# Performance work log

Measured on AMD Instinct MI355X. Metric: run time of the kernel, lower is better.

Reference implementation:

```python
"""Hybrid bidirectional encoder trunk: DEPTH residual layers with interleaved, parallel token mixers and a product-key expert-retrieval channel mixer.

Even layers: [Conformer convolution module | windowed GQA with per-head sink logit] as parallel head groups
  behind one combined input projection and one output projection.
Odd layers:  [dense GQA with per-head RMS-normalised q/k and 2-D axial rotary | chunked gMLP spatial gating]
  as parallel head groups behind one combined input projection and one output projection.
Every layer: pre-RMSNorm, mixer, residual; pre-RMSNorm, PEER channel mixer, residual. Final RMSNorm.

Input  x: (BATCH, SEQ, D_MODEL) float32.
Output  : (BATCH, SEQ, D_MODEL).
"""
import jax, jax.numpy as jnp
from jax import lax

D_MODEL = 1024
BATCH = 4
SEQ = 4096
DEPTH = 4

HEAD_DIM = 64
N_Q_HEADS = 8
N_KV_HEADS = 2
GQA_GROUPS = N_Q_HEADS // N_KV_HEADS
ATTN_WIDTH = N_Q_HEADS * HEAD_DIM
KV_WIDTH = N_KV_HEADS * HEAD_DIM
MIX_WIDTH = D_MODEL // 2
CONV_CH = MIX_WIDTH
CONV_WIDTH = 31
SGU_CH = MIX_WIDTH
SGU_GROUPS = 4
SGU_GROUP_CH = SGU_CH // SGU_GROUPS
CHUNK = 128
WINDOW = 128
BLOCK_Q = 128
GRID_W = 64
ROPE_THETA = 10000.0
IN_WIDTH = 2 * MIX_WIDTH + ATTN_WIDTH + 2 * KV_WIDTH
OUT_WIDTH = 2 * MIX_WIDTH
PEER_HEADS = 8
PEER_NKEYS = 128
PEER_EXPERTS = PEER_NKEYS * PEER_NKEYS
PEER_DKEY = 128
PEER_TOPK = 16
PEER_TOK_CHUNK = 128
EPS = 1e-6
NEG = -1e30
N_EVEN = (DEPTH + 1) // 2
N_ODD = DEPTH // 2


def rmsnorm(x, g):
    xf = x.astype(jnp.float32)
    y = xf * lax.rsqrt(jnp.mean(xf * xf, axis=-1, keepdims=True) + EPS)
    return (y * g.astype(jnp.float32)).astype(x.dtype)


def layernorm(x, g, b):
    xf = x.astype(jnp.float32)
    mu = jnp.mean(xf, axis=-1, keepdims=True)
    xc = xf - mu
    var = jnp.mean(xc * xc, axis=-1, keepdims=True)
    return (xc * lax.rsqrt(var + EPS) * g.astype(jnp.float32) + b.astype(jnp.float32)).astype(x.dtype)


def rope_angles(pos, dim):
    inv = ROPE_THETA ** (-jnp.arange(0, dim, 2, dtype=jnp.float32) / dim)
    ang = pos.astype(jnp.float32)[:, None] * inv[None, :]
    ang = jnp.concatenate([ang, ang], axis=-1)
    return jnp.cos(ang), jnp.sin(ang)


def apply_rope(x, cos, sin):
    xf = x.astype(jnp.float32)
    x1, x2 = jnp.split(xf, 2, axis=-1)
    rot = jnp.concatenate([-x2, x1], axis=-1)
    return (xf * cos[:, None, :] + rot * sin[:, None, :]).astype(x.dtype)


def apply_axial_rope(x, cos_r, sin_r, cos_c, sin_c):
    half = x.shape[-1] // 2
    return jnp.concatenate([apply_rope(x[..., :half], cos_r, sin_r),
                            apply_rope(x[..., half:], cos_c, sin_c)], axis=-1)


def conformer_conv(a_in, conv_w, conv_b, ln_g, ln_b):
    a = a_in[..., :CONV_CH] * jax.nn.sigmoid(a_in[..., CONV_CH:])
    a = lax.conv_general_dilated(a, conv_w.astype(a.dtype), window_strides=(1,),
                                 padding=[(CONV_WIDTH // 2, CONV_WIDTH // 2)],
                                 dimension_numbers=('NWC', 'WIO', 'NWC'),
                                 feature_group_count=CONV_CH)
    a = a + conv_b.astype(a.dtype)
    a = layernorm(a, ln_g, ln_b)
    return jax.nn.silu(a)


def windowed_sink_attention(q, k, v, sink):
    B, S, _, Dh = q.shape
    nb = S // BLOCK_Q
    qb = q.reshape(B, nb, BLOCK_Q, N_KV_HEADS, GQA_GROUPS, Dh)
    pad = ((0, 0), (BLOCK_Q, BLOCK_Q), (0, 0), (0, 0))
    kp = jnp.pad(k, pad).reshape(B, nb + 2, BLOCK_Q, N_KV_HEADS, Dh)
    vp = jnp.pad(v, pad).reshape(B, nb + 2, BLOCK_Q, N_KV_HEADS, Dh)
    kb = jnp.concatenate([kp[:, :-2], kp[:, 1:-1], kp[:, 2:]], axis=2)
    vb = jnp.concatenate([vp[:, :-2], vp[:, 1:-1], vp[:, 2:]], axis=2)
    s = jnp.einsum('bnqhgd,bnkhd->bhgnqk', qb, kb).astype(jnp.float32) * (Dh ** -0.5)
    blk = jnp.arange(nb)[:, None, None]
    qpos = blk * BLOCK_Q + jnp.arange(BLOCK_Q)[None, :, None]
    kpos = (blk - 1) * BLOCK_Q + jnp.arange(3 * BLOCK_Q)[None, None, :]
    mask = (jnp.abs(kpos - qpos) <= WINDOW) & (kpos >= 0) & (kpos < S)
    s = jnp.where(mask, s, NEG)
    sink_b = sink.astype(jnp.float32).reshape(1, N_KV_HEADS, GQA_GROUPS, 1, 1, 1)
    m = jnp.maximum(jnp.max(s, axis=-1, keepdims=True), sink_b)
    p = jnp.exp(s - m)
    denom = jnp.sum(p, axis=-1, keepdims=True) + jnp.exp(sink_b - m)
    p = (p / denom).astype(v.dtype)
    o = jnp.einsum('bhgnqk,bnkhd->bnqhgd', p, vb)
    return o.reshape(B, S, N_Q_HEADS * Dh)


def dense_block_attention(q, k, v):
    B, S, _, Dh = q.shape
    nb = S // BLOCK_Q
    qb = q.reshape(B, nb, BLOCK_Q, N_KV_HEADS, GQA_GROUPS, Dh).transpose(1, 0, 2, 3, 4, 5)
    scale = Dh ** -0.5

    def one_block(qblk):
        s = jnp.einsum('bqhgd,bkhd->bhgqk', qblk, k).astype(jnp.float32) * scale
        p = jax.nn.softmax(s, axis=-1).astype(v.dtype)
        return jnp.einsum('bhgqk,bkhd->bqhgd', p, v)

    o = lax.map(one_block, qb)
    return o.transpose(1, 0, 2, 3, 4, 5).reshape(B, S, N_Q_HEADS * Dh)


def spatial_gating(d_in, ln_g, ln_b, w_s, b_s):
    z = jax.nn.gelu(d_in)
    u, v = z[..., :SGU_CH], z[..., SGU_CH:]
    v = layernorm(v, ln_g, ln_b)
    B, S, _ = v.shape
    nc = S // CHUNK
    vc = v.reshape(B, nc, CHUNK, SGU_GROUPS, SGU_GROUP_CH)
    mixed = jnp.einsum('gpq,bnqgc->bnpgc', w_s.astype(v.dtype), vc) + b_s.T.astype(v.dtype)[:, :, None]
    return u * mixed.reshape(B, S, SGU_CH)


def peer(h, wq, subkeys, u_tab, v_tab):
    B, S, D = h.shape
    T = B * S
    ht = h.reshape(T, D)
    q = (ht @ wq).reshape(T, PEER_HEADS, 2, PEER_DKEY // 2)
    s = jnp.einsum('thpd,hpkd->thpk', q, subkeys.astype(q.dtype)).astype(jnp.float32)
    sv, si = lax.top_k(s, PEER_TOPK)
    cand = (sv[:, :, 0, :, None] + sv[:, :, 1, None, :]).reshape(T, PEER_HEADS, PEER_TOPK * PEER_TOPK)
    fv, fi = lax.top_k(cand, PEER_TOPK)
    i1 = jnp.take_along_axis(si[:, :, 0, :], fi // PEER_TOPK, axis=-1)
    i2 = jnp.take_along_axis(si[:, :, 1, :], fi % PEER_TOPK, axis=-1)
    eidx = i1 * PEER_NKEYS + i2
    gate = jax.nn.softmax(fv, axis=-1)
    nchunk = T // PEER_TOK_CHUNK

    def chunk_fn(args):
        xc, ec, gc = args
        uc = u_tab[ec]
        a = jnp.einsum('chkd,cd->chk', uc, xc).astype(jnp.float32)
        a = (jax.nn.gelu(a) * gc).astype(xc.dtype)
        vc = v_tab[ec]
        return jnp.einsum('chk,chkd->cd', a, vc)

    out = lax.map(chunk_fn, (ht.reshape(nchunk, PEER_TOK_CHUNK, D),
                             eidx.reshape(nchunk, PEER_TOK_CHUNK, PEER_HEADS, PEER_TOPK),
                             gate.reshape(nchunk, PEER_TOK_CHUNK, PEER_HEADS, PEER_TOPK)))
    return out.reshape(B, S, D)


def setup_inputs(seed: int = 0) -> dict:
    key = jax.random.key(seed)
    ks = jax.random.split(key, 24)
    f32 = jnp.float32

    def nrm(k, shape, scale):
        return jax.random.normal(k, shape, f32) * scale

    return {
        'x': nrm(ks[0], (BATCH, SEQ, D_MODEL), 1.0),
        'mix_norm_g': 1.0 + nrm(ks[1], (DEPTH, D_MODEL), 0.02),
        'ffn_norm_g': 1.0 + nrm(ks[2], (DEPTH, D_MODEL), 0.02),
        'final_norm_g': 1.0 + nrm(ks[3], (D_MODEL,), 0.02),
        'even_w_in': nrm(ks[4], (N_EVEN, D_MODEL, IN_WIDTH), D_MODEL ** -0.5),
        'even_w_out': nrm(ks[5], (N_EVEN, OUT_WIDTH, D_MODEL), OUT_WIDTH ** -0.5),
        'conv_w': nrm(ks[6], (N_EVEN, CONV_WIDTH, 1, CONV_CH), CONV_WIDTH ** -0.5),
        'conv_b': nrm(ks[7], (N_EVEN, CONV_CH), 0.02),
        'conv_ln_g': 1.0 + nrm(ks[8], (N_EVEN, CONV_CH), 0.02),
        'conv_ln_b': nrm(ks[9], (N_EVEN, CONV_CH), 0.02),
        'sink_logits': nrm(ks[10], (N_EVEN, N_Q_HEADS), 0.5),
        'odd_w_in': nrm(ks[11], (N_ODD, D_MODEL, IN_WIDTH), D_MODEL ** -0.5),
        'odd_w_out': nrm(ks[12], (N_ODD, OUT_WIDTH, D_MODEL), OUT_WIDTH ** -0.5),
        'q_norm_g': 1.0 + nrm(ks[13], (N_ODD, HEAD_DIM), 0.02),
        'k_norm_g': 1.0 + nrm(ks[14], (N_ODD, HEAD_DIM), 0.02),
        'sgu_ln_g': 1.0 + nrm(ks[15], (N_ODD, SGU_CH), 0.02),
        'sgu_ln_b': nrm(ks[16], (N_ODD, SGU_CH), 0.02),
        'sgu_w': nrm(ks[17], (N_ODD, SGU_GROUPS, CHUNK, CHUNK), CHUNK ** -0.5),
        'sgu_b': 1.0 + nrm(ks[18], (N_ODD, SGU_GROUPS, CHUNK), 0.02),
        'peer_wq': nrm(ks[19], (DEPTH, D_MODEL, PEER_HEADS * PEER_DKEY), D_MODEL ** -0.5),
        'peer_subkeys': nrm(ks[20], (DEPTH, PEER_HEADS, 2, PEER_NKEYS, PEER_DKEY // 2), (PEER_DKEY // 2) ** -0.5),
        'peer_u': nrm(ks[21], (DEPTH, PEER_EXPERTS, D_MODEL), D_MODEL ** -0.5),
        'peer_v': nrm(ks[22], (DEPTH, PEER_EXPERTS, D_MODEL), (PEER_HEADS * PEER_TOPK) ** -0.5),
    }


def reference(x, mix_norm_g, ffn_norm_g, final_norm_g, even_w_in, even_w_out, conv_w, conv_b,
              conv_ln_g, conv_ln_b, sink_logits, odd_w_in, odd_w_out, q_norm_g, k_norm_g,
              sgu_ln_g, sgu_ln_b, sgu_w, sgu_b, peer_wq, peer_subkeys, peer_u, peer_v):
    B, S, _ = x.shape
    ROWS = S // GRID_W
    pos = jnp.arange(S)
    cos1, sin1 = rope_angles(pos, HEAD_DIM)
    rows = jnp.repeat(jnp.arange(ROWS), GRID_W, total_repeat_length=S)
    cols = jnp.tile(jnp.arange(GRID_W), ROWS)
    cos_r, sin_r = rope_angles(rows, HEAD_DIM // 2)
    cos_c, sin_c = rope_angles(cols, HEAD_DIM // 2)
    o1 = 2 * MIX_WIDTH
    o2 = o1 + ATTN_WIDTH
    o3 = o2 + KV_WIDTH
    for layer in range(DEPTH):
        i = layer // 2
        h = rmsnorm(x, mix_norm_g[layer])
        if layer % 2 == 0:
            z = h @ even_w_in[i]
            a_out = conformer_conv(z[..., :o1], conv_w[i], conv_b[i], conv_ln_g[i], conv_ln_b[i])
            q = apply_rope(z[..., o1:o2].reshape(B, S, N_Q_HEADS, HEAD_DIM), cos1, sin1)
            k = apply_rope(z[..., o2:o3].reshape(B, S, N_KV_HEADS, HEAD_DIM), cos1, sin1)
            v = z[..., o3:].reshape(B, S, N_KV_HEADS, HEAD_DIM)
            b_out = windowed_sink_attention(q, k, v, sink_logits[i])
            y = jnp.concatenate([a_out, b_out], axis=-1) @ even_w_out[i]
        else:
            z = h @ odd_w_in[i]
            c1 = ATTN_WIDTH
            c2 = c1 + KV_WIDTH
            c3 = c2 + KV_WIDTH
            q = rmsnorm(z[..., :c1].reshape(B, S, N_Q_HEADS, HEAD_DIM), q_norm_g[i])
            k = rmsnorm(z[..., c1:c2].reshape(B, S, N_KV_HEADS, HEAD_DIM), k_norm_g[i])
            v = z[..., c2:c3].reshape(B, S, N_KV_HEADS, HEAD_DIM)
            q = apply_axial_rope(q, cos_r, sin_r, cos_c, sin_c)
            k = apply_axial_rope(k, cos_r, sin_r, cos_c, sin_c)
            c_out = dense_block_attention(q, k, v)
            d_out = spatial_gating(z[..., c3:], sgu_ln_g[i], sgu_ln_b[i], sgu_w[i], sgu_b[i])
            y = jnp.concatenate([c_out, d_out], axis=-1) @ odd_w_out[i]
        x = x + y
        h = rmsnorm(x, ffn_norm_g[layer])
        x = x + peer(h, peer_wq[layer], peer_subkeys[layer], peer_u[layer], peer_v[layer])
    return rmsnorm(x, final_norm_g)
```

## Files before the change

kernel.hip:

```cpp
#include <hip/hip_runtime.h>
#include <hip/hip_bf16.h>
#include <cmath>
#include <cstdio>
#include <cstdint>

#ifndef MK_ONE_LAUNCH
#define MK_ONE_LAUNCH 1
#endif
#ifndef PROBE_EMASK
#define PROBE_EMASK -1
#endif
#ifndef PROBE_PARITY
#define PROBE_PARITY -1
#endif
#ifndef PROBE_LITE
#define PROBE_LITE 0
#endif
#ifndef PROBE_STEP
#define PROBE_STEP -1
#endif

namespace {
constexpr int D = 1024, BATCH = 4, SEQ = 4096, T = BATCH * SEQ, DEPTH = 4;
constexpr int NIN = 1792, HD = 64, NQH = 8, NKVH = 2;
constexpr int PEER_E = 16384;
constexpr float EPS = 1e-6f;
constexpr float LOG2E = 1.4426950408889634f;
constexpr int NWAVES = 8, NT = NWAVES * 64;

constexpr size_t MiB = 1u << 20;
constexpr size_t WS_CTL = 0;
constexpr size_t WS_XRES = 1 * MiB;
constexpr size_t WS_HB = WS_XRES + 64 * MiB;
constexpr size_t WS_YCAT = WS_HB + 32 * MiB;
constexpr size_t WS_Z = WS_YCAT + 32 * MiB;
constexpr size_t WS_QP = WS_Z + 128 * MiB;
constexpr size_t WS_QB = WS_QP + 32 * MiB;
constexpr size_t WS_KB = WS_QB + 16 * MiB;
constexpr size_t WS_VT = WS_KB + 4 * MiB;
constexpr size_t WS_GLU = WS_VT + 4 * MiB;
constexpr size_t WS_VN = WS_GLU + 32 * MiB;
constexpr size_t WS_EIDX = WS_VN + 16 * MiB;
constexpr size_t WS_GATE = WS_EIDX + 8 * MiB;
constexpr size_t WS_WIN = WS_GATE + 8 * MiB;
constexpr size_t WS_WOUT = WS_WIN + 14 * MiB;
constexpr size_t WS_WQ = WS_WOUT + 8 * MiB;
constexpr size_t WS_SK = WS_WQ + 8 * MiB;
constexpr size_t WS_ROPE = WS_SK + 1 * MiB;
constexpr size_t WS_SCL = WS_ROPE + 2 * MiB;
constexpr size_t WS_X8 = WS_SCL + 1 * MiB;
constexpr size_t WS_SSQ = WS_X8 + 16 * MiB;
constexpr size_t WS_LNP = WS_SSQ + 8 * MiB;
constexpr size_t WS_WB = WS_LNP + 1 * MiB;
constexpr size_t WS_UB = WS_WB + 8 * MiB;
constexpr size_t WS_VB = WS_UB + 128 * MiB;
constexpr size_t WS_END = WS_VB + 128 * MiB;

constexpr int LDS_BYTES = 147456;

#define LAS __attribute__((address_space(3)))
typedef unsigned short bf16;
typedef short bf16x8 __attribute__((ext_vector_type(8)));
typedef float f32x4 __attribute__((ext_vector_type(4)));
typedef float f32x16 __attribute__((ext_vector_type(16)));
typedef unsigned u32x4 __attribute__((ext_vector_type(4)));
typedef unsigned u32x2 __attribute__((ext_vector_type(2)));
#define DI __device__ __forceinline__
#define MFMA32(a, b, c) __builtin_amdgcn_mfma_f32_32x32x16_bf16((a), (b), (c), 0, 0, 0)

typedef float f32x2 __attribute__((ext_vector_type(2)));
typedef __bf16 bf16x2_t __attribute__((ext_vector_type(2)));
DI unsigned f2bf(float f) { return (unsigned)__builtin_bit_cast(unsigned short, (__bf16)f); }
DI unsigned pk2(float lo, float hi) { const f32x2 v = {lo, hi}; return __builtin_bit_cast(unsigned, __builtin_convertvector(v, bf16x2_t)); }
DI float bf_lo(unsigned w) { return __uint_as_float(w << 16); }
DI float bf_hi(unsigned w) { return __uint_as_float(w & 0xffff0000u); }
DI float wave_sum(float v) {
#pragma unroll
    for (int o = 1; o < 64; o <<= 1) v += __shfl_xor(v, o);
    return v;
}
#define DPP_ADD(v, ctrl) ((v) + __builtin_bit_cast(float, __builtin_amdgcn_update_dpp(0, __builtin_bit_cast(int, (v)), (ctrl), 0xF, 0xF, true)))
DI float swap16_sum(float v) { const auto r = __builtin_amdgcn_permlane16_swap(__float_as_uint(v), __float_as_uint(v), false, false); return __uint_as_float(r[0]) + __uint_as_float(r[1]); }
DI float swap32_sum(float v) { const auto r = __builtin_amdgcn_permlane32_swap(__float_as_uint(v), __float_as_uint(v), false, false); return __uint_as_float(r[0]) + __uint_as_float(r[1]); }
DI float wave_sum_fast(float v) {
    v = DPP_ADD(v, 0xB1); v = DPP_ADD(v, 0x4E); v = DPP_ADD(v, 0x141); v = DPP_ADD(v, 0x140);
    v = swap16_sum(v); v = swap32_sum(v);
    return v;
}
DI float xor32f(float v, int lane) { const auto r = __builtin_amdgcn_permlane32_swap(__float_as_uint(v), __float_as_uint(v), false, false); return __uint_as_float((lane & 32) ? r[0] : r[1]); }
DI unsigned pack_i8x4(float a, float b, float c_, float d) {
    unsigned p = __builtin_amdgcn_cvt_pk_u8_f32(__builtin_rintf(a + 128.0f), 0, 0u);
    p = __builtin_amdgcn_cvt_pk_u8_f32(__builtin_rintf(b + 128.0f), 1, p);
    p = __builtin_amdgcn_cvt_pk_u8_f32(__builtin_rintf(c_ + 128.0f), 2, p);
    p = __builtin_amdgcn_cvt_pk_u8_f32(__builtin_rintf(d + 128.0f), 3, p);
    return p ^ 0x80808080u;
}
DI float sigmoidf_(float x) { return 1.0f / (1.0f + __expf(-x)); }
DI float gelu_tanh(float x) {
    const float u = 0.7978845608028654f * (x + 0.044715f * x * x * x);
    const float e = __expf(2.0f * u);
    const float th = 1.0f - 2.0f / (e + 1.0f);
    return 0.5f * x * (1.0f + th);
}
DI int crow(int reg, int h) { return (reg & 3) + 8 * (reg >> 2) + 4 * h; }

struct Args {
    const float* in[23];
    float* out;
    unsigned char* ws;
    int ph_lo, ph_hi;
};

struct Ctx {
    LAS unsigned char* lds;
    int tid, lane, wave, vcu, G, vid;
};
constexpr int ARGS_OFF = 147456 - 512;
DI const float* inp(const Ctx& c, int k) {
    volatile LAS unsigned* p = (volatile LAS unsigned*)(c.lds + ARGS_OFF) + 2 * k;
    const unsigned lo = __builtin_amdgcn_readfirstlane(p[0]), hi = __builtin_amdgcn_readfirstlane(p[1]);
    return (const float*)(const float __attribute__((address_space(1)))*)(((unsigned long long)hi << 32) | lo);
}

#define XB_TMO      128
#define XB_XCNT(j)  (256  + 64 * (j))
#define XB_XSUB(j)  (1280 + 64 * (j))
#define XB_XGEN(j)  (2304 + 64 * (j))
#define XB_TOP      3328
#define XB_TOPGEN   3392
#define XCD_BAR_WORDS 3456
#define XB_SPIN_CAP (1u << 22)
DI unsigned xb_ld(unsigned* p) { return __hip_atomic_load(p, __ATOMIC_RELAXED, __HIP_MEMORY_SCOPE_AGENT); }
DI unsigned xb_add(unsigned* p, unsigned v) { return __hip_atomic_fetch_add(p, v, __ATOMIC_RELAXED, __HIP_MEMORY_SCOPE_AGENT); }
DI unsigned xb_xcc_id() { return (unsigned)__builtin_amdgcn_s_getreg((3 << 11) | 20) & 0xFu; }
#define XB_SPIN(cond, bar) do { unsigned _sp = 0; while (cond) { __builtin_amdgcn_s_sleep(1); \
    if ((++_sp & 255u) == 0u) { if (xb_ld(&(bar)[XB_TMO])) break; if (_sp > XB_SPIN_CAP) { atomicAdd(&(bar)[XB_TMO], 1u); break; } } } } while (0)
struct XcdBarrier { unsigned* bar; unsigned x; volatile LAS unsigned* st; };
DI XcdBarrier xcd_barrier_post(unsigned* bar, volatile LAS unsigned* st) {
    XcdBarrier b; b.bar = bar; b.x = xb_xcc_id(); b.st = st;
    if (threadIdx.x == 0) st[2] = xb_add(&bar[XB_XCNT(b.x)], 1u);
    return b;
}
DI void xcd_barrier_complete(unsigned* bar, unsigned x, unsigned& nloc, unsigned& nx) {
    const unsigned G = gridDim.x * gridDim.y * gridDim.z;
    unsigned sum, cnt, mine, sp = 0u;
    for (;;) {
        sum = 0u; cnt = 0u; mine = 0u;
#pragma unroll
        for (unsigned j = 0; j < 16; ++j) { const unsigned c = xb_ld(&bar[XB_XCNT(j)]); sum += c; cnt += (c > 0u) ? 1u : 0u; mine = (j == x) ? c : mine; }
        if (sum == G) break;
        __builtin_amdgcn_s_sleep(1);
        if ((++sp & 255u) == 0u) { if (xb_ld(&bar[XB_TMO])) break; if (sp > XB_SPIN_CAP) { atomicAdd(&bar[XB_TMO], 1u); break; } }
    }
    nloc = mine > 0u ? mine : 1u; nx = cnt > 0u ? cnt : 1u;
}
DI void xcd_barrier(const XcdBarrier& b) {
    asm volatile("s_waitcnt vmcnt(0)" ::: "memory");
    __syncthreads();
    if (threadIdx.x == 0) {
        unsigned* bar = b.bar;
        __builtin_amdgcn_s_waitcnt(0);
        unsigned nloc = b.st[0], nx = b.st[1];
        if (nloc == 0u) { xcd_barrier_complete(bar, b.x, nloc, nx); b.st[0] = nloc; b.st[1] = nx; }
        const unsigned old = xb_add(&bar[XB_XSUB(b.x)], 1u);
        const unsigned gen = old / nloc;
        if (old + 1u == (gen + 1u) * nloc) {
            __builtin_amdgcn_fence(__ATOMIC_RELEASE, "agent");
            asm volatile("s_waitcnt vmcnt(0)" ::: "memory");
            const unsigned og = xb_add(&bar[XB_TOP], 1u);
            const unsigned tg = og / nx;
            if (og + 1u == (tg + 1u) * nx) xb_add(&bar[XB_TOPGEN], 1u);
            else XB_SPIN(xb_ld(&bar[XB_TOPGEN]) == tg, bar);
            __builtin_amdgcn_fence(__ATOMIC_ACQUIRE, "agent");
            xb_add(&bar[XB_XGEN(b.x)], 1u);
            asm volatile("s_waitcnt vmcnt(0)" ::: "memory");
        } else {
            XB_SPIN(xb_ld(&bar[XB_XGEN(b.x)]) == gen, bar);
            __builtin_amdgcn_fence(__ATOMIC_ACQUIRE, "agent");
            asm volatile("s_waitcnt vmcnt(0)" ::: "memory");
        }
    }
    __syncthreads();
}

DI int blkperm_even(int nb) {
    if (nb < 16) return 8 * (nb >> 2) + (nb & 3);
    if (nb < 32) { const int x = nb - 16; return 8 * (x >> 2) + 4 + (x & 3); }
    if (nb < 48) { const int x = nb - 32, head = x >> 1, half = x & 1; return 8 * (4 + (head >> 2)) + 4 * half + (head & 3); }
    if (nb < 52) { const int x = nb - 48, head = x >> 1, half = x & 1; return 48 + 4 * half + head; }
    { const int x = nb - 52, head = x >> 1, part = x & 1; return 48 + 4 * head + 2 + part; }
}
DI int blkperm_odd(int nb) {
    if (nb < 16) { const int head = nb >> 1, half = nb & 1; return 8 * (head >> 2) + 4 * half + (head & 3); }
    if (nb < 20) { const int x = nb - 16, head = x >> 1, half = x & 1; return 16 + 4 * half + head; }
    if (nb < 24) { const int x = nb - 20, head = x >> 1, part = x & 1; return 16 + 4 * head + 2 + part; }
    return nb;
}
DI void transpose_item(const float* W, int K, int N, bf16* WT, LAS float* scr, int item, int lane, const float* gk, int perm) {
    const int nblk = N / 32, kb = item / nblk, nb = item % nblk, k0 = 64 * kb, n0 = 32 * nb, nd0 = 32 * (perm == 1 ? blkperm_even(nb) : perm == 2 ? blkperm_odd(nb) : nb);
#pragma unroll
    for (int i = 0; i < 8; ++i) { const int kk = 8 * i + (lane >> 3), nn = 4 * (lane & 7);
        const f32x4 w4 = *(const f32x4*)(W + (size_t)(k0 + kk) * N + n0 + nn) * (gk ? gk[k0 + kk] : 1.0f);
        scr[kk * 33 + nn] = w4.x; scr[kk * 33 + nn + 1] = w4.y; scr[kk * 33 + nn + 2] = w4.z; scr[kk * 33 + nn + 3] = w4.w; }
    asm volatile("s_waitcnt lgkmcnt(0)" ::: "memory");
    const int c = lane & 7;
#pragma unroll
    for (int j = 0; j < 4; ++j) { const int n = (lane >> 3) + 8 * j; const LAS float* s = scr + (8 * c) * 33 + n;
        u32x4 o; o.x = pk2(s[0 * 33], s[1 * 33]); o.y = pk2(s[2 * 33], s[3 * 33]); o.z = pk2(s[4 * 33], s[5 * 33]); o.w = pk2(s[6 * 33], s[7 * 33]);
        *(u32x4*)(WT + (size_t)(nd0 + n) * K + k0 + 8 * c) = o; }
    asm volatile("s_waitcnt lgkmcnt(0)" ::: "memory");
}
DI void cvt_stream(const float* src, bf16* dst, size_t n8, size_t gtid, size_t gthreads) {
    for (size_t i = gtid; i < n8; i += gthreads) {
        const f32x4 a = *(const f32x4*)(src + i * 8), b = *(const f32x4*)(src + i * 8 + 4);
        u32x4 o; o.x = pk2(a.x, a.y); o.y = pk2(a.z, a.w); o.z = pk2(b.x, b.y); o.w = pk2(b.z, b.w);
        *(u32x4*)(dst + i * 8) = o;
    }
}

struct TabRow { f32x4 v[4]; };
DI void tabrow_load(TabRow& k, int lane, int lyr, int r, const float* usrc, const float* vsrc) {
    const int tab = r >= PEER_E, er = tab ? r - PEER_E : r;
    const f32x4* src = (const f32x4*)((tab ? vsrc : usrc) + ((size_t)lyr * PEER_E + er) * D) + lane;
#pragma unroll
    for (int j = 0; j < 4; ++j) k.v[j] = __builtin_nontemporal_load(src + 64 * j);
}
DI void tabrow_finish(TabRow& k, int lane, int lyr, int r, const float* fg, unsigned char* ws) {
    const int tab = r >= PEER_E, er = tab ? r - PEER_E : r;
    float am = 0.f;
#pragma unroll
    for (int j = 0; j < 4; ++j) { if (!tab) k.v[j] = k.v[j] * ((const f32x4*)(fg + (size_t)lyr * D))[lane + 64 * j];
        am = fmaxf(am, fmaxf(fmaxf(fabsf(k.v[j].x), fabsf(k.v[j].y)), fmaxf(fabsf(k.v[j].z), fabsf(k.v[j].w)))); }
    am = fmaxf(am, __builtin_bit_cast(float, __builtin_amdgcn_update_dpp(0, __builtin_bit_cast(int, am), 0xB1, 0xF, 0xF, true)));
    am = fmaxf(am, __builtin_bit_cast(float, __builtin_amdgcn_update_dpp(0, __builtin_bit_cast(int, am), 0x4E, 0xF, 0xF, true)));
    am = fmaxf(am, __builtin_bit_cast(float, __builtin_amdgcn_update_dpp(0, __builtin_bit_cast(int, am), 0x141, 0xF, 0xF, true)));
    am = fmaxf(am, __builtin_bit_cast(float, __builtin_amdgcn_update_dpp(0, __builtin_bit_cast(int, am), 0x140, 0xF, 0xF, true)));
    { const auto p = __builtin_amdgcn_permlane16_swap(__float_as_uint(am), __float_as_uint(am), false, false); am = fmaxf(__uint_as_float(p[0]), __uint_as_float(p[1])); }
    { const auto p = __builtin_amdgcn_permlane32_swap(__float_as_uint(am), __float_as_uint(am), false, false); am = fmaxf(__uint_as_float(p[0]), __uint_as_float(p[1])); }
    float sc = 1.f;
    if (am > 0.f) sc = tab ? __uint_as_float(__float_as_uint(448.0f / am) & 0x7F800000u) : 127.0f / am;
    unsigned char* dst = ws + (tab ? WS_VB : WS_UB) + (size_t)lyr * PEER_E * D + (size_t)er * 128 + ((4 * lane) & 127);
#pragma unroll
    for (int j = 0; j < 4; ++j) { int p = __builtin_amdgcn_cvt_pk_fp8_f32(k.v[j].x * sc, k.v[j].y * sc, 0, false); p = __builtin_amdgcn_cvt_pk_fp8_f32(k.v[j].z * sc, k.v[j].w * sc, p, true);
        if (!tab) p = (int)pack_i8x4(k.v[j].x * sc, k.v[j].y * sc, k.v[j].z * sc, k.v[j].w * sc);
        __builtin_nontemporal_store((unsigned)p, (unsigned*)(dst + (size_t)(2 * j + (lane >> 5)) * (PEER_E * 128))); }
    if (lane == 0) ((float*)(ws + WS_SCL))[(size_t)(tab * DEPTH + lyr) * PEER_E + er] = 1.0f / sc;
}
DI void phase_prologue(const Ctx& c, unsigned char* ws) {
    LAS float* scr = (LAS float*)(c.lds + c.wave * 8704);
    const int gw = c.vcu * NWAVES + c.wave, NGW = c.G * NWAVES;
    constexpr int I_IN = (D / 64) * (NIN / 32), I_SQ = (D / 64) * (D / 32), I_L = I_IN + 2 * I_SQ;
    for (int it = gw; it < DEPTH * I_L; it += NGW) {
        const int l = it / I_L; int r = it % I_L; const int i = l >> 1;
        if (r < I_IN) { const float* W = inp(c, (l & 1) ? 11 : 4) + (size_t)i * D * NIN;
            transpose_item(W, D, NIN, (bf16*)(ws + WS_WIN) + (size_t)l * NIN * D, scr, r, c.lane, inp(c, 1) + (size_t)l * D, (l & 1) ? 2 : 1); continue; }
        r -= I_IN;
        if (r < I_SQ) { const float* W = inp(c, (l & 1) ? 12 : 5) + (size_t)i * D * D;
            transpose_item(W, D, D, (bf16*)(ws + WS_WOUT) + (size_t)l * D * D, scr, r, c.lane, nullptr, 0); continue; }
        r -= I_SQ;
        transpose_item(inp(c, 19) + (size_t)l * D * D, D, D, (bf16*)(ws + WS_WQ) + (size_t)l * D * D, scr, r, c.lane, inp(c, 2) + (size_t)l * D, 0);
    }
    const size_t gtid = (size_t)c.vcu * NT + c.tid, gth = (size_t)c.G * NT;
    cvt_stream(inp(c, 20), (bf16*)(ws + WS_SK), (size_t)DEPTH * 16 * 128 * 64 / 8, gtid, gth);
    {
        const float* usrc = inp(c, 21); const float* vsrc = inp(c, 22); const float* fg = inp(c, 2);
        for (int r0 = gw; r0 < 2 * PEER_E; r0 += 4 * NGW) {
            TabRow R[4];
#pragma unroll
            for (int k = 0; k < 4; ++k) tabrow_load(R[k], c.lane, 0, r0 + k * NGW < 2 * PEER_E ? r0 + k * NGW : r0, usrc, vsrc);
#pragma unroll
            for (int k = 0; k < 4; ++k) if (r0 + k * NGW < 2 * PEER_E) tabrow_finish(R[k], c.lane, 0, r0 + k * NGW, fg, ws);
        }
    }
    { const float* xin = inp(c, 0); float* ssq = (float*)(ws + WS_SSQ);
      for (int m = gw; m < T; m += NGW) {
          const f32x4* xr = (const f32x4*)(xin + (size_t)m * D) + c.lane;
          u32x2* o8 = (u32x2*)(ws + WS_HB + (size_t)m * D * 2) + c.lane; float sq = 0.f;
#pragma unroll
          for (int j = 0; j < 4; ++j) { const f32x4 v = xr[64 * j]; sq += (v.x * v.x + v.y * v.y) + (v.z * v.z + v.w * v.w);
              u32x2 o; o.x = pk2(v.x, v.y); o.y = pk2(v.z, v.w); o8[64 * j] = o; }
          sq = wave_sum_fast(sq); if (c.lane < 8) ssq[(size_t)m * 8 + c.lane] = c.lane ? 0.f : sq; } }
    float* rope = (float*)(ws + WS_ROPE);
    for (size_t i = gtid; i < (size_t)SEQ * 32; i += gth) {
        const int pos = (int)(i >> 5), fi = (int)(i & 31);
        const float inv = exp2f(-(float)(2 * fi) * (13.287712379549449f / 64.0f));
        const float ang = (float)pos * inv;
        const float rh = ang * 0.15915493667125702f, re = fmaf(ang, 0.15915493667125702f, -rh) + ang * 6.4206382432985265e-09f;
        const float fr = (rh - rintf(rh)) + re;
        rope[i] = __builtin_amdgcn_cosf(fr); rope[(size_t)SEQ * 32 + i] = __builtin_amdgcn_sinf(fr);
    }
    for (size_t i = gtid; i < 64 * 16; i += gth) {
        const int pos = (int)(i >> 4), fi = (int)(i & 15);
        const float inv = exp2f(-(float)(2 * fi) * (13.287712379549449f / 32.0f));
        const float ang = (float)pos * inv;
        const float rh = ang * 0.15915493667125702f, re = fmaf(ang, 0.15915493667125702f, -rh) + ang * 6.4206382432985265e-09f;
        const float fr = (rh - rintf(rh)) + re;
        rope[(size_t)2 * SEQ * 32 + i] = __builtin_amdgcn_cosf(fr); rope[(size_t)2 * SEQ * 32 + 1024 + i] = __builtin_amdgcn_sinf(fr);
    }
}

DI void phase_final(const Ctx& c, const float* x, const float* g, float* out) {
    const int gw = c.vcu * NWAVES + c.wave, NGW = c.G * NWAVES;
    for (int m = gw; m < T; m += NGW) {
        const f32x4* xr = (const f32x4*)(x + (size_t)m * D) + c.lane;
        f32x4 v[4]; float s = 0.f;
#pragma unroll
        for (int j = 0; j < 4; ++j) { v[j] = xr[64 * j]; s += (v[j].x * v[j].x + v[j].y * v[j].y) + (v[j].z * v[j].z + v[j].w * v[j].w); }
        const float r = 1.0f / sqrtf(wave_sum(s) * (1.0f / D) + EPS);
        f32x4* o = (f32x4*)(out + (size_t)m * D) + c.lane;
#pragma unroll
        for (int j = 0; j < 4; ++j) { const f32x4 gg = ((const f32x4*)g)[c.lane + 64 * j]; o[64 * j] = v[j] * r * gg; }
    }
}

DI float rnorm8(const float* p) { const f32x4 a = ((const f32x4*)p)[0], b = ((const f32x4*)p)[1];
    return 1.0f / sqrtf((((a.x + a.y) + (a.z + a.w)) + ((b.x + b.y) + (b.z + b.w))) * (1.0f / 1024.0f) + EPS); }
DI float rnorm16(const float* p) { float s = 0.f;
#pragma unroll
    for (int j = 0; j < 4; ++j) { const f32x4 a = ((const f32x4*)p)[j]; s += (a.x + a.y) + (a.z + a.w); }
    return 1.0f / sqrtf(s * (1.0f / 1024.0f) + EPS); }
namespace pg8 {
#define PG8_LAS __attribute__((address_space(3)))
typedef unsigned short bf16_t;
typedef short bf16x8 __attribute__((ext_vector_type(8)));
typedef float f32x4 __attribute__((ext_vector_type(4)));
typedef unsigned u32x4 __attribute__((ext_vector_type(4)));
constexpr int BM = 256, BK = 64, HALF = 128, HTB = HALF * BK * 2  , STAGE_BYTES = 8 * HTB, NXCD = 8, WGM = 8;

__host__ __device__ __forceinline__ int lds_byte(int r, int c) { const int st = (r >> 4) * 2 + (c >> 5), rr = r & 15, cc = c & 31, ob = rr * 64 + cc * 2; return st * 1024 + (ob ^ (((ob >> 9) & 1) << 5)); }
__host__ __device__ __forceinline__ void stage_rc(int b, int& R, int& C) { const int st = b / 1024, sb = b % 1024, swz = sb ^ (((sb >> 9) & 1) << 5); R = (st >> 1) * 16 + swz / 64; C = (st & 1) * 32 + (swz % 64) / 2; }
__host__ __device__ __forceinline__ int perm32(int rho) { const int n = rho >> 4, i = rho & 15; return 8 * (i >> 2) + 4 * n + (i & 3); }

struct Unit { int pm, pn; };
struct Gemm { const bf16_t* A; const bf16_t* Bt; int M, N, K; };

struct StaticOrder {
    int nM, nN, nwg, G, c;
    __host__ __device__ void init(int M, int N, int G_, int c_) { nM = M / BM; nN = N / BM; nwg = nM * nN; G = G_; c = c_; }
    __host__ __device__ bool next(int i, Unit& u) const {
        const long L = (long)i * G + c; if (L >= nwg) return false;
        int wgid = (int)L; { const int q = nwg / NXCD, r = nwg % NXCD, xcd = wgid % NXCD, off = wgid / NXCD; wgid = (xcd < r ? xcd * (q + 1) : r * (q + 1) + (xcd - r) * q) + off; }
        const int nig = WGM * nN, gid = wgid / nig, fm = gid * WGM, gsz = (nM - fm) < WGM ? (nM - fm) : WGM;
        u.pm = fm + ((wgid % nig) % gsz); u.pn = (wgid % nig) / gsz; return true;
    }
    __device__ __forceinline__ void a_ready(const Unit&) const {}
    __device__ __forceinline__ void done(const Unit&) const {}
};

__device__ __forceinline__ unsigned cvt_pk_bf16(float lo, float hi) { unsigned r; asm volatile("v_cvt_pk_bf16_f32 %0, %1, %2" : "=v"(r) : "v"(lo), "v"(hi)); return r; }
typedef float f32x2 __attribute__((ext_vector_type(2)));
__device__ __forceinline__ f32x2 gelu_pk(f32x2 v) {
    const f32x2 av = __builtin_elementwise_abs(v), d = av * 0.2316418882f + 1.0f;
    f32x2 t; t.x = __builtin_amdgcn_rcpf(d.x); t.y = __builtin_amdgcn_rcpf(d.y);
    f32x2 q = t * 0.5307027145f + (-0.7265760135f); q = q * t + 0.7107068705f; q = q * t + (-0.142248368f); q = q * t + 0.127414796f; q = q * t;
    const f32x2 s = (v * v) * (-0.72134752044f);
    f32x2 e; e.x = __builtin_amdgcn_exp2f(s.x); e.y = __builtin_amdgcn_exp2f(s.y);
    const f32x2 m = v * (q * e), r = v - m;
    f32x2 o; o.x = v.x < 0.f ? m.x : r.x; o.y = v.y < 0.f ? m.y : r.y; return o;
}

template <int ACT  > struct EpiBf16 {
    static constexpr bool PERM = true, AFTER_DRAIN = false; static_assert(ACT == 0 || ACT == 1, "EpiBf16: ACT is 0 (none) or 1 (gelu_pk)");
    bf16_t* O; int ldc; const float* bias; int split_cols; size_t split_stride; float scale0;
    __device__ __forceinline__ void operator()(const f32x4 (&acc)[2][2][4][2], const Unit& u, int wr, int wc, int fr, int fq) const {
        const int row0 = u.pm * BM + wr * 64 + fr; int colt = u.pn * BM; bf16_t* base = O;
        float sc = 1.f; if (split_cols) { const int t = colt / split_cols; base += (size_t)t * split_stride; colt -= t * split_cols; if (t == 0) sc = scale0; }
        const int col0 = colt + wc * 32 + 8 * fq, bcol0 = u.pn * BM + wc * 32 + 8 * fq;
        f32x4 bv[2][2];
#pragma unroll
        for (int bj = 0; bj < 2; ++bj)
#pragma unroll
            for (int n = 0; n < 2; ++n) bv[bj][n] = bias ? *(const f32x4*)(bias + bcol0 + bj * HALF + 4 * n) : (f32x4){0.f, 0.f, 0.f, 0.f};
#pragma unroll
        for (int ai = 0; ai < 2; ++ai)
#pragma unroll
            for (int m = 0; m < 4; ++m) { bf16_t* rowp = base + (size_t)(row0 + ai * HALF + m * 16) * ldc + col0;
#pragma unroll
                for (int bj = 0; bj < 2; ++bj) { f32x4 v0 = acc[ai][bj][m][0] + bv[bj][0], v1 = acc[ai][bj][m][1] + bv[bj][1];
                    if (ACT == 1) { f32x2 a = gelu_pk((f32x2){v0[0], v0[1]}), b = gelu_pk((f32x2){v0[2], v0[3]}), c = gelu_pk((f32x2){v1[0], v1[1]}), d = gelu_pk((f32x2){v1[2], v1[3]});
                        v0 = (f32x4){a.x, a.y, b.x, b.y}; v1 = (f32x4){c.x, c.y, d.x, d.y}; }
                    v0 = v0 * sc; v1 = v1 * sc; u32x4 w; w.x = cvt_pk_bf16(v0[0], v0[1]); w.y = cvt_pk_bf16(v0[2], v0[3]); w.z = cvt_pk_bf16(v1[0], v1[1]); w.w = cvt_pk_bf16(v1[2], v1[3]);
                    *(u32x4*)(rowp + bj * HALF) = w; } }
    }
};

template <class Epi, class Sched, bool ALIGN_EPI = false, bool SP2 = false>
__device__ __forceinline__ void gemm_phase(PG8_LAS unsigned char* lds, const Gemm g, const Sched& S, const Epi& E, const int tid_in) {
    const int tid = tid_in, wid = __builtin_amdgcn_readfirstlane(tid >> 6), lane = tid & 63, wr = wid >> 2, wc = wid & 3, fr = lane & 15, fq = lane >> 4;
    const int K = g.K, nt = K / BK;
    unsigned voffA[2], voffB[2];
#pragma unroll
    for (int i = 0; i < 2; ++i) { int R, C; stage_rc(tid * 16 + i * 8192, R, C); const int Rb = Epi::PERM ? ((R & ~31) + perm32(R & 31)) : R;
        voffA[i] = (unsigned)(R * K + C) * 2u; voffB[i] = (unsigned)(Rb * K + C) * 2u; }
    const size_t kstep = (size_t)(BK * 2);
    const size_t hstep = (size_t)HALF * K * 2;
    const size_t tstep = 2 * hstep;
    const unsigned ldsw = (unsigned)wid * 1024u;
    const int aoff = lds_byte(wr * 64 + fr, fq * 8), boff = lds_byte(wc * 32 + fr, fq * 8);
#define PG8_SA(b, h) (((b) * 2 + (h)) * HTB)
#define PG8_SB(b, h) ((4 + (b) * 2 + (h)) * HTB)
#define PG8_STAGE(bufoff, gbase, voff) do { _Pragma("unroll") for (int _i = 0; _i < 2; ++_i) \
        __builtin_amdgcn_global_load_lds((const unsigned*)((const char*)(gbase) + (voff)[_i]), (PG8_LAS unsigned*)(lds + (bufoff) + ldsw + _i * 8192), 16, 0, 0); } while (0)
#define PG8_LDA(dst, b, h) do { _Pragma("unroll") for (int m = 0; m < 4; ++m) _Pragma("unroll") for (int k = 0; k < 2; ++k) dst[m][k] = *(const PG8_LAS bf16x8*)(lds + PG8_SA(b, h) + aoff + m * 2048 + k * 1024); } while (0)
#define PG8_LDB(dst, b, h) do { _Pragma("unroll") for (int n = 0; n < 2; ++n) _Pragma("unroll") for (int k = 0; k < 2; ++k) dst[n][k] = *(const PG8_LAS bf16x8*)(lds + PG8_SB(b, h) + boff + n * 2048 + k * 1024); } while (0)
#define PG8_MMA(ai, bj, At, Bt) do { __builtin_amdgcn_s_setprio(1); _Pragma("unroll") for (int m = 0; m < 4; ++m) _Pragma("unroll") for (int n = 0; n < 2; ++n) _Pragma("unroll") for (int k = 0; k < 2; ++k) \
        acc[ai][bj][m][n] = __builtin_amdgcn_mfma_f32_16x16x32_bf16(Bt[n][k], At[m][k], acc[ai][bj][m][n], 0, 0, 0); __builtin_amdgcn_s_setprio(0); } while (0)
#define PG8_WAIT_V(n) asm volatile("s_waitcnt vmcnt(" #n ")" ::: "memory")
#define PG8_WAIT_L(n) asm volatile("s_waitcnt lgkmcnt(" #n ")" ::: "memory")
#define PG8_BAR __builtin_amdgcn_s_barrier()
#define PG8_SCHED __builtin_amdgcn_sched_barrier(0)
    Unit cur, nxt; int ui = 0;
    if (!S.next(0, cur)) return;
    f32x4 acc[2][2][4][2];
#pragma unroll
    for (int a = 0; a < 2; ++a)
#pragma unroll
        for (int b = 0; b < 2; ++b)
#pragma unroll
            for (int m = 0; m < 4; ++m)
#pragma unroll
                for (int n = 0; n < 2; ++n) acc[a][b][m][n] = (f32x4){0.f, 0.f, 0.f, 0.f};
    bf16x8 At[4][2], B0[2][2], B1[2][2];
    const char* cA = (const char*)g.A + (size_t)cur.pm * tstep; const char* cB = (const char*)g.Bt + (size_t)cur.pn * tstep;
    S.a_ready(cur);
    if constexpr (SP2) {
        PG8_STAGE(PG8_SB(0, 0), cB, voffB); PG8_STAGE(PG8_SB(0, 1), cB + hstep, voffB); PG8_STAGE(PG8_SA(0, 0), cA, voffA); PG8_STAGE(PG8_SA(0, 1), cA + hstep, voffA);
        if (wr == 1) PG8_BAR;
        PG8_WAIT_V(2); PG8_BAR;
        PG8_STAGE(PG8_SB(1, 0), cB + kstep, voffB); PG8_STAGE(PG8_SA(1, 0), cA + kstep, voffA); PG8_STAGE(PG8_SB(1, 1), cB + hstep + kstep, voffB);
        PG8_WAIT_V(6); PG8_BAR;
    } else {
        PG8_STAGE(PG8_SB(0, 0), cB, voffB); PG8_STAGE(PG8_SA(0, 0), cA, voffA); PG8_STAGE(PG8_SB(0, 1), cB + hstep, voffB); PG8_STAGE(PG8_SA(0, 1), cA + hstep, voffA);
        if (wr == 1) PG8_BAR;
        PG8_WAIT_V(4); PG8_BAR;
        PG8_STAGE(PG8_SB(1, 0), cB + kstep, voffB); PG8_STAGE(PG8_SA(1, 0), cA + kstep, voffA); PG8_STAGE(PG8_SB(1, 1), cB + hstep + kstep, voffB);
        PG8_WAIT_V(6); PG8_BAR;
    }
    for (;;) {
        const bool has_next = S.next(ui + 1, nxt);
        const char* nA = has_next ? (const char*)g.A + (size_t)nxt.pm * tstep : cA; const char* nB = has_next ? (const char*)g.Bt + (size_t)nxt.pn * tstep : cB;
        for (int t = 0; t < nt; t += 2) {
            const bool last = (t == nt - 2);
            const char* a1 = cA + (size_t)(t + 1) * kstep;
            const char* a2 = last ? nA : cA + (size_t)(t + 2) * kstep; const char* b2 = last ? nB : cB + (size_t)(t + 2) * kstep;
            const char* a3 = a2 + kstep; const char* b3 = b2 + kstep;
            if (last && has_next) S.a_ready(nxt);
            if constexpr (SP2) {
            PG8_LDB(B0, 0, 0); PG8_LDB(B1, 0, 1); PG8_SCHED; PG8_LDA(At, 0, 0); PG8_STAGE(PG8_SA(1, 1), a1 + hstep, voffA);
            PG8_WAIT_V(8); PG8_WAIT_L(0); PG8_BAR; PG8_MMA(0, 0, At, B0); PG8_MMA(0, 1, At, B1); PG8_BAR; PG8_SCHED;
            PG8_LDA(At, 0, 1); PG8_STAGE(PG8_SB(0, 0), b2, voffB); PG8_STAGE(PG8_SB(0, 1), b2 + hstep, voffB); PG8_STAGE(PG8_SA(0, 0), a2, voffA);
            PG8_WAIT_V(8); PG8_WAIT_L(0); PG8_BAR; PG8_MMA(1, 0, At, B0); PG8_MMA(1, 1, At, B1); PG8_BAR; PG8_SCHED;
            PG8_LDB(B0, 1, 0); PG8_LDB(B1, 1, 1); PG8_SCHED; PG8_LDA(At, 1, 0); PG8_STAGE(PG8_SA(0, 1), a2 + hstep, voffA);
            PG8_WAIT_V(8); PG8_WAIT_L(0); PG8_BAR; PG8_MMA(0, 0, At, B0); PG8_MMA(0, 1, At, B1); PG8_BAR; PG8_SCHED;
            PG8_LDA(At, 1, 1); PG8_STAGE(PG8_SB(1, 0), b3, voffB); PG8_STAGE(PG8_SB(1, 1), b3 + hstep, voffB); PG8_STAGE(PG8_SA(1, 0), a3, voffA);
            PG8_WAIT_V(8); PG8_WAIT_L(0); PG8_BAR; PG8_MMA(1, 0, At, B0); PG8_MMA(1, 1, At, B1); PG8_BAR; PG8_SCHED;
            } else {
            PG8_LDB(B0, 0, 0); PG8_SCHED; PG8_LDA(At, 0, 0); PG8_STAGE(PG8_SA(1, 1), a1 + hstep, voffA);
            PG8_WAIT_L(8); PG8_BAR; PG8_WAIT_L(0); PG8_MMA(0, 0, At, B0); PG8_BAR; PG8_SCHED;
            PG8_LDB(B1, 0, 1); PG8_STAGE(PG8_SB(0, 0), b2, voffB);
            PG8_BAR; PG8_WAIT_L(0); PG8_MMA(0, 1, At, B1); PG8_BAR;
            PG8_LDA(At, 0, 1); PG8_STAGE(PG8_SA(0, 0), a2, voffA);
            PG8_BAR; PG8_WAIT_L(0); PG8_MMA(1, 0, At, B0); PG8_BAR; PG8_SCHED;
            PG8_STAGE(PG8_SB(0, 1), b2 + hstep, voffB);
            PG8_WAIT_V(6); PG8_BAR; PG8_MMA(1, 1, At, B1); PG8_BAR;
            PG8_LDB(B0, 1, 0); PG8_SCHED; PG8_LDA(At, 1, 0); PG8_STAGE(PG8_SA(0, 1), a2 + hstep, voffA);
            PG8_WAIT_L(8); PG8_BAR; PG8_WAIT_L(0); PG8_MMA(0, 0, At, B0); PG8_BAR; PG8_SCHED;
            PG8_LDB(B1, 1, 1); PG8_STAGE(PG8_SB(1, 0), b3, voffB);
            PG8_BAR; PG8_WAIT_L(0); PG8_MMA(0, 1, At, B1); PG8_BAR;
            PG8_LDA(At, 1, 1); PG8_STAGE(PG8_SA(1, 0), a3, voffA);
            PG8_BAR; PG8_WAIT_L(0); PG8_MMA(1, 0, At, B0); PG8_BAR; PG8_SCHED;
            PG8_STAGE(PG8_SB(1, 1), b3 + hstep, voffB);
            PG8_WAIT_V(6); PG8_BAR; PG8_MMA(1, 1, At, B1); PG8_BAR;
            }
        }
        if constexpr (ALIGN_EPI) { if (wr == 0) PG8_BAR; }
        if constexpr (!Epi::AFTER_DRAIN) { E(acc, cur, wr, wc, fr, fq); S.done(cur); }
        if (!has_next) break;
#pragma unroll
        for (int a = 0; a < 2; ++a)
#pragma unroll
            for (int b = 0; b < 2; ++b)
#pragma unroll
                for (int m = 0; m < 4; ++m)
#pragma unroll
                    for (int n = 0; n < 2; ++n) acc[a][b][m][n] = (f32x4){0.f, 0.f, 0.f, 0.f};
        cur = nxt; cA = nA; cB = nB; ++ui;
        if constexpr (ALIGN_EPI) { if (wr == 1) PG8_BAR; }
    }
    PG8_WAIT_V(0);
    if constexpr (!ALIGN_EPI) { if (wr == 0) PG8_BAR; }
    PG8_BAR;
    if constexpr (Epi::AFTER_DRAIN) { E.fused(acc, cur, wr, wc, fr, fq, lds, wid, lane); S.done(cur); }
#undef PG8_SA
#undef PG8_SB
#undef PG8_STAGE
#undef PG8_LDA
#undef PG8_LDB
#undef PG8_MMA
#undef PG8_WAIT_V
#undef PG8_WAIT_L
#undef PG8_BAR
#undef PG8_SCHED
}
}

namespace pg8 {
struct EpiF32 {
    static constexpr bool PERM = true, AFTER_DRAIN = false;
    float* C; int ldc; const float* ssq;
    __device__ __forceinline__ void operator()(const f32x4 (&acc)[2][2][4][2], const Unit& u, int wr, int wc, int fr, int fq) const {
        const int row0 = u.pm * BM + wr * 64 + fr, col0 = u.pn * BM + wc * 32 + 8 * fq;
#pragma unroll
        for (int ai = 0; ai < 2; ++ai)
#pragma unroll
            for (int m = 0; m < 4; ++m) { const int row = row0 + ai * HALF + m * 16; float* rowp = C + (size_t)row * ldc + col0;
                const float r = ssq ? rnorm8(ssq + (size_t)row * 8) : 1.0f;
#pragma unroll
                for (int bj = 0; bj < 2; ++bj) { *(f32x4*)(rowp + bj * HALF) = acc[ai][bj][m][0] * r; *(f32x4*)(rowp + bj * HALF + 4) = acc[ai][bj][m][1] * r; } }
    }
};
struct EpiRes {
    static constexpr bool PERM = true, AFTER_DRAIN = false;
    int ldc; bf16_t* Cb; float* ssq; unsigned char* X8;
    __device__ __forceinline__ void operator()(const f32x4 (&acc)[2][2][4][2], const Unit& u, int wr, int wc, int fr, int fq) const {
        const int row0 = u.pm * BM + wr * 64 + fr, col0 = u.pn * BM + wc * 32 + 8 * fq;
#pragma unroll
        for (int ai = 0; ai < 2; ++ai)
#pragma unroll
            for (int m = 0; m < 4; ++m) { const int row = row0 + ai * HALF + m * 16; bf16_t* rowb = Cb + (size_t)row * ldc + col0; float sq = 0.f;
#pragma unroll
                for (int bj = 0; bj < 2; ++bj) { const u32x4 xi = *(const u32x4*)(rowb + bj * HALF);
                    const f32x4 o0 = (f32x4){__uint_as_float(xi.x << 16), __uint_as_float(xi.x & 0xffff0000u), __uint_as_float(xi.y << 16), __uint_as_float(xi.y & 0xffff0000u)} + acc[ai][bj][m][0],
                                o1 = (f32x4){__uint_as_float(xi.z << 16), __uint_as_float(xi.z & 0xffff0000u), __uint_as_float(xi.w << 16), __uint_as_float(xi.w & 0xffff0000u)} + acc[ai][bj][m][1];
                    sq += (o0[0] * o0[0] + o0[1] * o0[1]) + (o0[2] * o0[2] + o0[3] * o0[3]) + (o1[0] * o1[0] + o1[1] * o1[1]) + (o1[2] * o1[2] + o1[3] * o1[3]);
                    u32x4 w; w.x = cvt_pk_bf16(o0[0], o0[1]); w.y = cvt_pk_bf16(o0[2], o0[3]); w.z = cvt_pk_bf16(o1[0], o1[1]); w.w = cvt_pk_bf16(o1[2], o1[3]); *(u32x4*)(rowb + bj * HALF) = w;
                    typedef unsigned u32x2v __attribute__((ext_vector_type(2)));
                    *(u32x2v*)(X8 + (size_t)row * ldc + col0 + bj * HALF) = (u32x2v){pack_i8x4(o0[0] * 16.0f, o0[1] * 16.0f, o0[2] * 16.0f, o0[3] * 16.0f), pack_i8x4(o1[0] * 16.0f, o1[1] * 16.0f, o1[2] * 16.0f, o1[3] * 16.0f)}; }
                sq = swap16_sum(sq); sq = swap32_sum(sq);
                if (fq == 0) ssq[(size_t)row * 16 + u.pn * 4 + wc] = sq; }
    }
};
struct EpiEven {
    static constexpr bool PERM = true, AFTER_DRAIN = false;
    const float* ssq; const float* rope; float* glu; bf16_t* qb; bf16_t* kb; bf16_t* vb;
    __device__ __forceinline__ void operator()(const f32x4 (&acc)[2][2][4][2], const Unit& u, int wr, int wc, int fr, int fq) const {
        const int row0 = u.pm * BM + wr * 64 + fr, c8 = wc * 32 + 8 * fq;
#pragma unroll
        for (int ai = 0; ai < 2; ++ai)
#pragma unroll
            for (int m = 0; m < 4; ++m) { const int row = row0 + ai * HALF + m * 16, b = row / SEQ, sq = row % SEQ; const float r = rnorm8(ssq + (size_t)row * 8);
                float xa[8], xb[8];
#pragma unroll
                for (int e = 0; e < 4; ++e) { xa[e] = acc[ai][0][m][0][e] * r; xa[4 + e] = acc[ai][0][m][1][e] * r; xb[e] = acc[ai][1][m][0][e] * r; xb[4 + e] = acc[ai][1][m][1][e] * r; }
                if (u.pn < 4) {
                    float* gp = glu + (size_t)row * 512 + u.pn * 128 + c8; f32x4 o0, o1;
#pragma unroll
                    for (int e = 0; e < 4; ++e) { o0[e] = xa[e] * sigmoidf_(xb[e]); o1[e] = xa[4 + e] * sigmoidf_(xb[4 + e]); }
                    *(f32x4*)gp = o0; *(f32x4*)(gp + 4) = o1;
                } else if (u.pn < 6 || wc < 2) {
                    const float* cs = rope + (size_t)sq * 32 + 8 * fq; const float* sn = cs + (size_t)SEQ * 32;
                    const f32x4 c0 = *(const f32x4*)cs, c1 = *(const f32x4*)(cs + 4), s0 = *(const f32x4*)sn, s1 = *(const f32x4*)(sn + 4);
                    const float sc = (u.pn < 6) ? 0.125f * LOG2E : 1.0f; float o1[8], o2[8];
#pragma unroll
                    for (int e = 0; e < 8; ++e) { const float cc = e < 4 ? c0[e & 3] : c1[e & 3], ss = e < 4 ? s0[e & 3] : s1[e & 3]; o1[e] = (xa[e] * cc - xb[e] * ss) * sc; o2[e] = (xb[e] * cc + xa[e] * ss) * sc; }
                    bf16_t* dst = (u.pn < 6) ? qb + ((size_t)(b * 8 + 4 * (u.pn - 4) + wc) * SEQ + sq) * 64 + 8 * fq : kb + ((size_t)(b * 2 + wc) * SEQ + sq) * 64 + 8 * fq;
                    u32x4 w1, w2; w1.x = cvt_pk_bf16(o1[0], o1[1]); w1.y = cvt_pk_bf16(o1[2], o1[3]); w1.z = cvt_pk_bf16(o1[4], o1[5]); w1.w = cvt_pk_bf16(o1[6], o1[7]);
                    w2.x = cvt_pk_bf16(o2[0], o2[1]); w2.y = cvt_pk_bf16(o2[2], o2[3]); w2.z = cvt_pk_bf16(o2[4], o2[5]); w2.w = cvt_pk_bf16(o2[6], o2[7]);
                    *(u32x4*)dst = w1; *(u32x4*)(dst + 32) = w2;
                } else {
                    bf16_t* d0 = vb + ((size_t)(b * 2) * SEQ + sq) * 64 + 32 * (wc - 2) + 8 * fq; bf16_t* d1 = d0 + (size_t)SEQ * 64;
                    u32x4 w1, w2; w1.x = cvt_pk_bf16(xa[0], xa[1]); w1.y = cvt_pk_bf16(xa[2], xa[3]); w1.z = cvt_pk_bf16(xa[4], xa[5]); w1.w = cvt_pk_bf16(xa[6], xa[7]);
                    w2.x = cvt_pk_bf16(xb[0], xb[1]); w2.y = cvt_pk_bf16(xb[2], xb[3]); w2.z = cvt_pk_bf16(xb[4], xb[5]); w2.w = cvt_pk_bf16(xb[6], xb[7]);
                    *(u32x4*)d0 = w1; *(u32x4*)d1 = w2;
                } }
    }
};
struct EpiOdd {
    static constexpr bool PERM = true, AFTER_DRAIN = false;
    const float* ssq; const float* axc; const float* qg; const float* kg; float* ug; bf16_t* vraw; float* lnp; bf16_t* qb; bf16_t* kb; bf16_t* vb; int lane;
    __device__ __forceinline__ void operator()(const f32x4 (&acc)[2][2][4][2], const Unit& u, int wr, int wc, int fr, int fq) const {
        const int row0 = u.pm * BM + wr * 64 + fr, c8 = wc * 32 + 8 * fq; const float* axs = axc + 1024;
#pragma unroll
        for (int ai = 0; ai < 2; ++ai)
#pragma unroll
            for (int m = 0; m < 4; ++m) { const int row = row0 + ai * HALF + m * 16, b = row / SEQ, sq = row % SEQ; const float r = rnorm8(ssq + (size_t)row * 8);
                float xa[8], xb[8];
#pragma unroll
                for (int e = 0; e < 4; ++e) { xa[e] = acc[ai][0][m][0][e] * r; xa[4 + e] = acc[ai][0][m][1][e] * r; xb[e] = acc[ai][1][m][0][e] * r; xb[4 + e] = acc[ai][1][m][1][e] * r; }
                if (u.pn < 2 || (u.pn == 2 && wc < 2)) {
                    const bool isq = u.pn < 2; const float* g = isq ? qg : kg;
                    float ss = 0.f;
#pragma unroll
                    for (int e = 0; e < 8; ++e) ss += xa[e] * xa[e] + xb[e] * xb[e];
                    ss = swap16_sum(ss); ss = swap32_sum(ss);
                    const float rr = 1.0f / sqrtf(ss * (1.0f / 64.0f) + EPS);
                    const f32x4 g10 = *(const f32x4*)(g + 8 * fq), g11 = *(const f32x4*)(g + 8 * fq + 4), g20 = *(const f32x4*)(g + 32 + 8 * fq), g21 = *(const f32x4*)(g + 32 + 8 * fq + 4);
                    const int fi = 8 * (fq & 1), pr = sq >> 6, pc = sq & 63;
                    const f32x4 cr0 = *(const f32x4*)(axc + pr * 16 + fi), cr1 = *(const f32x4*)(axc + pr * 16 + fi + 4), sr0 = *(const f32x4*)(axs + pr * 16 + fi), sr1 = *(const f32x4*)(axs + pr * 16 + fi + 4);
                    const f32x4 cc0 = *(const f32x4*)(axc + pc * 16 + fi), cc1 = *(const f32x4*)(axc + pc * 16 + fi + 4), sc0 = *(const f32x4*)(axs + pc * 16 + fi), sc1 = *(const f32x4*)(axs + pc * 16 + fi + 4);
                    const float sgn = (fq < 2) ? -1.0f : 1.0f, sc = isq ? 0.125f * LOG2E : 1.0f; float o1[8], o2[8];
#pragma unroll
                    for (int e = 0; e < 8; ++e) { const float x1 = xa[e] * rr * (e < 4 ? g10[e & 3] : g11[e & 3]), x2 = xb[e] * rr * (e < 4 ? g20[e & 3] : g21[e & 3]);
                        const float p1 = xor32f(x1, lane), p2 = xor32f(x2, lane);
                        o1[e] = (x1 * (e < 4 ? cr0[e & 3] : cr1[e & 3]) + sgn * p1 * (e < 4 ? sr0[e & 3] : sr1[e & 3])) * sc;
                        o2[e] = (x2 * (e < 4 ? cc0[e & 3] : cc1[e & 3]) + sgn * p2 * (e < 4 ? sc0[e & 3] : sc1[e & 3])) * sc; }
                    bf16_t* dst = isq ? qb + ((size_t)(b * 8 + 4 * u.pn + wc) * SEQ + sq) * 64 + 8 * fq : kb + ((size_t)(b * 2 + wc) * SEQ + sq) * 64 + 8 * fq;
                    u32x4 w1, w2; w1.x = cvt_pk_bf16(o1[0], o1[1]); w1.y = cvt_pk_bf16(o1[2], o1[3]); w1.z = cvt_pk_bf16(o1[4], o1[5]); w1.w = cvt_pk_bf16(o1[6], o1[7]);
                    w2.x = cvt_pk_bf16(o2[0], o2[1]); w2.y = cvt_pk_bf16(o2[2], o2[3]); w2.z = cvt_pk_bf16(o2[4], o2[5]); w2.w = cvt_pk_bf16(o2[6], o2[7]);
                    *(u32x4*)dst = w1; *(u32x4*)(dst + 32) = w2;
                } else if (u.pn == 2) {
                    bf16_t* d0 = vb + ((size_t)(b * 2) * SEQ + sq) * 64 + 32 * (wc - 2) + 8 * fq; bf16_t* d1 = d0 + (size_t)SEQ * 64;
                    u32x4 w1, w2; w1.x = cvt_pk_bf16(xa[0], xa[1]); w1.y = cvt_pk_bf16(xa[2], xa[3]); w1.z = cvt_pk_bf16(xa[4], xa[5]); w1.w = cvt_pk_bf16(xa[6], xa[7]);
                    w2.x = cvt_pk_bf16(xb[0], xb[1]); w2.y = cvt_pk_bf16(xb[2], xb[3]); w2.z = cvt_pk_bf16(xb[4], xb[5]); w2.w = cvt_pk_bf16(xb[6], xb[7]);
                    *(u32x4*)d0 = w1; *(u32x4*)d1 = w2;
                } else if (u.pn < 5) {
                    float* up = ug + (size_t)row * 512 + 256 * (u.pn - 3) + c8; f32x4 o0, o1, o2, o3;
#pragma unroll
                    for (int e = 0; e < 4; ++e) { o0[e] = gelu_tanh(xa[e]); o1[e] = gelu_tanh(xa[4 + e]); o2[e] = gelu_tanh(xb[e]); o3[e] = gelu_tanh(xb[4 + e]); }
                    *(f32x4*)up = o0; *(f32x4*)(up + 4) = o1; *(f32x4*)(up + 128) = o2; *(f32x4*)(up + 132) = o3;
                } else {
                    float s1 = 0.f, s2 = 0.f;
#pragma unroll
                    for (int e = 0; e < 8; ++e) { xa[e] = gelu_tanh(xa[e]); xb[e] = gelu_tanh(xb[e]); s1 += xa[e] + xb[e]; s2 += xa[e] * xa[e] + xb[e] * xb[e]; }
                    bf16_t* vp = vraw + (size_t)row * 512 + 256 * (u.pn - 5) + c8;
                    u32x4 w1, w2; w1.x = cvt_pk_bf16(xa[0], xa[1]); w1.y = cvt_pk_bf16(xa[2], xa[3]); w1.z = cvt_pk_bf16(xa[4], xa[5]); w1.w = cvt_pk_bf16(xa[6], xa[7]);
                    w2.x = cvt_pk_bf16(xb[0], xb[1]); w2.y = cvt_pk_bf16(xb[2], xb[3]); w2.z = cvt_pk_bf16(xb[4], xb[5]); w2.w = cvt_pk_bf16(xb[6], xb[7]);
                    *(u32x4*)vp = w1; *(u32x4*)(vp + 128) = w2;
                    s1 = swap16_sum(s1); s1 = swap32_sum(s1); s2 = swap16_sum(s2); s2 = swap32_sum(s2);
                    if (fq == 0) { float* lp = lnp + ((size_t)row * 8 + (u.pn - 5) * 4 + wc) * 2; lp[0] = s1; lp[1] = s2; }
                } }
    }
};
struct EpiBf16Scale {
    static constexpr bool PERM = true, AFTER_DRAIN = false;
    bf16_t* O; int ldc; const float* ssq;
    __device__ __forceinline__ void operator()(const f32x4 (&acc)[2][2][4][2], const Unit& u, int wr, int wc, int fr, int fq) const {
        const int row0 = u.pm * BM + wr * 64 + fr, col0 = u.pn * BM + wc * 32 + 8 * fq;
#pragma unroll
        for (int ai = 0; ai < 2; ++ai)
#pragma unroll
            for (int m = 0; m < 4; ++m) { const int row = row0 + ai * HALF + m * 16; bf16_t* rowp = O + (size_t)row * ldc + col0;
                const float r = rnorm16(ssq + (size_t)row * 16);
#pragma unroll
                for (int bj = 0; bj < 2; ++bj) { const f32x4 v0 = acc[ai][bj][m][0] * r, v1 = acc[ai][bj][m][1] * r;
                    u32x4 w; w.x = cvt_pk_bf16(v0[0], v0[1]); w.y = cvt_pk_bf16(v0[2], v0[3]); w.z = cvt_pk_bf16(v1[0], v1[1]); w.w = cvt_pk_bf16(v1[2], v1[3]); *(u32x4*)(rowp + bj * HALF) = w; } }
    }
};
}

DI void conv_item(const Ctx& c, int item, const float* glu, const float* cw, const float* cb, const float* lng, const float* lnb, bf16* ycat) {
    const int t0 = item * 32, b = t0 / SEQ, s0 = t0 % SEQ, ch = c.tid;
    LAS float* sc = (LAS float*)c.lds;
    float v[62], w[31];
#pragma unroll
    for (int i = 0; i < 62; ++i) { const int s = s0 + i - 15; v[i] = (s >= 0 && s < SEQ) ? glu[((size_t)b * SEQ + s) * 512 + ch] : 0.f; }
#pragma unroll
    for (int j = 0; j < 31; ++j) w[j] = cw[j * 512 + ch];
    const float bias = cb[ch];
    __syncthreads();
#pragma unroll
    for (int i = 0; i < 32; ++i) { float acc = bias;
#pragma unroll
        for (int j = 0; j < 31; ++j) acc += w[j] * v[i + j];
        sc[i * 512 + ch] = acc; }
    __syncthreads();
#pragma unroll
    for (int q = 0; q < 4; ++q) {
        const int i = c.wave * 4 + q; float x[8]; float sm = 0.f;
#pragma unroll
        for (int m = 0; m < 8; ++m) { x[m] = sc[i * 512 + c.lane + 64 * m]; sm += x[m]; }
        const float mean = wave_sum(sm) * (1.0f / 512.0f); float sq = 0.f;
#pragma unroll
        for (int m = 0; m < 8; ++m) { x[m] -= mean; sq += x[m] * x[m]; }
        const float rstd = 1.0f / sqrtf(wave_sum(sq) * (1.0f / 512.0f) + EPS);
#pragma unroll
        for (int m = 0; m < 8; ++m) { const int cc = c.lane + 64 * m; const float y = x[m] * rstd * lng[cc] + lnb[cc];
            ycat[(size_t)(t0 + i) * D + cc] = (bf16)f2bf(y * sigmoidf_(y)); }
    }
}

template <bool WIN>
DI void attn_item(const Ctx& c, int item, const bf16* qb, const bf16* kb, const bf16* vt, bf16* ycat, int ycol0, const float* sink) {
    const int qblk = item & 63, kvh = (item >> 6) & 1, b = item >> 7;
    const int tid = c.tid, lane = c.lane, l31 = lane & 31, h = lane >> 5;
    const int head = kvh * 4 + (c.wave & 3), q0 = qblk * 64 + (c.wave >> 2) * 32;
    const bf16* qrow = qb + ((size_t)(b * 8 + head) * SEQ + q0 + l31) * 64;
    bf16x8 qf[4];
#pragma unroll
    for (int kk = 0; kk < 4; ++kk) qf[kk] = *(const bf16x8*)(qrow + 16 * kk + 8 * h);
    f32x16 o0, o1;
#pragma unroll
    for (int i = 0; i < 16; ++i) { o0[i] = 0.f; o1[i] = 0.f; }
    float m, l;
    if (WIN) { m = sink[head] * LOG2E; l = (h == 0) ? 1.f : 0.f; } else { m = -1e30f; l = 0.f; }
    const bf16* kbase = kb + (size_t)(b * 2 + kvh) * SEQ * 64;
    const bf16* vbase = vt + (size_t)(b * 2 + kvh) * SEQ * 64;
    int t_lo = 0, t_hi = 63;
    if (WIN) { t_lo = qblk - 2 < 0 ? 0 : qblk - 2; t_hi = qblk + 2 > 63 ? 63 : qblk + 2; }
    LAS unsigned char* sK = c.lds; LAS unsigned char* sV = c.lds + 64 * 144;
    const int qpos = q0 + l31;
    u32x4 rk = *(const u32x4*)(kbase + (size_t)(t_lo * 64 + (tid >> 3)) * 64 + (tid & 7) * 8);
    u32x4 rv = *(const u32x4*)(vbase + (size_t)(t_lo * 64 + (tid >> 3)) * 64 + (tid & 7) * 8);
    for (int kt = t_lo; kt <= t_hi; ++kt) {
        __syncthreads();
        *(LAS u32x4*)(sK + (tid >> 3) * 144 + (tid & 7) * 16) = rk;
        *(LAS u32x4*)(sV + (tid >> 3) * 192 + (tid & 7) * 16) = rv;
        __syncthreads();
        { const int kn = kt < t_hi ? kt + 1 : kt;
          rk = *(const u32x4*)(kbase + (size_t)(kn * 64 + (tid >> 3)) * 64 + (tid & 7) * 8);
          rv = *(const u32x4*)(vbase + (size_t)(kn * 64 + (tid >> 3)) * 64 + (tid & 7) * 8); }
        f32x16 s0, s1;
#pragma unroll
        for (int i = 0; i < 16; ++i) { s0[i] = 0.f; s1[i] = 0.f; }
#pragma unroll
        for (int kk = 0; kk < 4; ++kk) {
            const bf16x8 k0 = *(const LAS bf16x8*)(sK + l31 * 144 + (16 * kk + 8 * h) * 2);
            const bf16x8 k1 = *(const LAS bf16x8*)(sK + (32 + l31) * 144 + (16 * kk + 8 * h) * 2);
            s0 = MFMA32(k0, qf[kk], s0); s1 = MFMA32(k1, qf[kk], s1);
        }
        if (WIN) {
#pragma unroll
            for (int r = 0; r < 16; ++r) {
                const int kp0 = kt * 64 + crow(r, h), kp1 = kp0 + 32;
                const int d0 = kp0 - qpos, d1 = kp1 - qpos;
                if (d0 > 128 || d0 < -128) s0[r] = -1e30f;
                if (d1 > 128 || d1 < -128) s1[r] = -1e30f;
            }
        }
        float mx = s0[0];
#pragma unroll
        for (int r = 1; r < 16; ++r) mx = fmaxf(mx, s0[r]);
#pragma unroll
        for (int r = 0; r < 16; ++r) mx = fmaxf(mx, s1[r]);
        mx = fmaxf(mx, __shfl_xor(mx, 32));
        const float mn = fmaxf(m, mx), alpha = __builtin_amdgcn_exp2f(m - mn); m = mn;
        float ls = 0.f;
#pragma unroll
        for (int r = 0; r < 16; ++r) { s0[r] = __builtin_amdgcn_exp2f(s0[r] - mn); s1[r] = __builtin_amdgcn_exp2f(s1[r] - mn); ls += s0[r] + s1[r]; }
        l = l * alpha + ls;
        if (__any(alpha != 1.0f)) {
#pragma unroll
            for (int i = 0; i < 16; ++i) { o0[i] *= alpha; o1[i] *= alpha; }
        }
#pragma unroll
        for (int tl = 0; tl < 2; ++tl)
#pragma unroll
            for (int st = 0; st < 2; ++st) {
                u32x4 pp;
                if (tl == 0) { pp.x = pk2(s0[8 * st], s0[8 * st + 1]); pp.y = pk2(s0[8 * st + 2], s0[8 * st + 3]); pp.z = pk2(s0[8 * st + 4], s0[8 * st + 5]); pp.w = pk2(s0[8 * st + 6], s0[8 * st + 7]); }
                else         { pp.x = pk2(s1[8 * st], s1[8 * st + 1]); pp.y = pk2(s1[8 * st + 2], s1[8 * st + 3]); pp.z = pk2(s1[8 * st + 4], s1[8 * st + 5]); pp.w = pk2(s1[8 * st + 6], s1[8 * st + 7]); }
                const bf16x8 pf = __builtin_bit_cast(bf16x8, pp);
                const int gi = lane & 15, gg = lane >> 4;
                const int vaddr = (tl * 32 + 16 * st + 4 * h + (gi >> 2)) * 192 + (16 * (gg & 1) + 4 * (gi & 3)) * 2;
                typedef short v4i16_t __attribute__((ext_vector_type(4)));
                {
                    const v4i16_t lo = __builtin_amdgcn_ds_read_tr16_b64_v4i16((LAS v4i16_t*)(sV + vaddr)), hi = __builtin_amdgcn_ds_read_tr16_b64_v4i16((LAS v4i16_t*)(sV + vaddr + 8 * 192));
                    const bf16x8 vf = {lo[0], lo[1], lo[2], lo[3], hi[0], hi[1], hi[2], hi[3]};
                    o0 = MFMA32(vf, pf, o0);
                }
                {
                    const v4i16_t lo = __builtin_amdgcn_ds_read_tr16_b64_v4i16((LAS v4i16_t*)(sV + vaddr + 64)), hi = __builtin_amdgcn_ds_read_tr16_b64_v4i16((LAS v4i16_t*)(sV + vaddr + 64 + 8 * 192));
                    const bf16x8 vf = {lo[0], lo[1], lo[2], lo[3], hi[0], hi[1], hi[2], hi[3]};
                    o1 = MFMA32(vf, pf, o1);
                }
            }
    }
    const float lt = l + __shfl_xor(l, 32), inv = 1.0f / lt;
    bf16* orow = ycat + (size_t)(b * SEQ + q0 + l31) * D + ycol0 + head * 64;
#pragma unroll
    for (int g = 0; g < 4; ++g) {
        u32x2 w0; w0.x = pk2(o0[4 * g] * inv, o0[4 * g + 1] * inv); w0.y = pk2(o0[4 * g + 2] * inv, o0[4 * g + 3] * inv);
        u32x2 w1; w1.x = pk2(o1[4 * g] * inv, o1[4 * g + 1] * inv); w1.y = pk2(o1[4 * g + 2] * inv, o1[4 * g + 3] * inv);
        *(u32x2*)(orow + 8 * g + 4 * h) = w0; *(u32x2*)(orow + 32 + 8 * g + 4 * h) = w1;
    }
    __syncthreads();
}

DI void sgu_item(const Ctx& c, int item, const float* sw, const float* sb, const bf16* vn, const float* lnp, const float* lng, const float* lnb, const float* ug, bf16* ycat) {
    const int g = item & 3, n = (item >> 2) & 31, b = item >> 7;
    const int tid = c.tid, lane = c.lane, l31 = lane & 31, h = lane >> 5;
    LAS unsigned char* sW = c.lds; LAS unsigned char* sV = c.lds + 128 * 272;
    const float* wg = sw + (size_t)g * 128 * 128;
    __syncthreads();
#pragma unroll
    for (int i = 0; i < 4; ++i) { const int idx = tid + NT * i, row = idx >> 4, ch = idx & 15;
        const f32x4 a = *(const f32x4*)(wg + row * 128 + ch * 8), bq = *(const f32x4*)(wg + row * 128 + ch * 8 + 4);
        u32x4 o; o.x = pk2(a.x, a.y); o.y = pk2(a.z, a.w); o.z = pk2(bq.x, bq.y); o.w = pk2(bq.z, bq.w);
        *(LAS u32x4*)(sW + row * 272 + ch * 16) = o;
        const size_t tk = (size_t)b * SEQ + n * 128 + row;
        const u32x4 vv = *(const u32x4*)(vn + tk * 512 + g * 128 + ch * 8);
        float s1 = 0.f, s2 = 0.f;
#pragma unroll
        for (int p = 0; p < 4; ++p) { const f32x4 t4 = ((const f32x4*)(lnp + tk * 16))[p]; s1 += t4.x + t4.z; s2 += t4.y + t4.w; }
        const float mean = s1 * (1.0f / 512.0f), rstd = 1.0f / sqrtf(fmaxf(s2 * (1.0f / 512.0f) - mean * mean, 0.f) + EPS);
        const f32x4 ga = *(const f32x4*)(lng + g * 128 + ch * 8), gb = *(const f32x4*)(lng + g * 128 + ch * 8 + 4), ba = *(const f32x4*)(lnb + g * 128 + ch * 8), bb = *(const f32x4*)(lnb + g * 128 + ch * 8 + 4);
        u32x4 vo;
        vo.x = pk2((bf_lo(vv.x) - mean) * rstd * ga.x + ba.x, (bf_hi(vv.x) - mean) * rstd * ga.y + ba.y); vo.y = pk2((bf_lo(vv.y) - mean) * rstd * ga.z + ba.z, (bf_hi(vv.y) - mean) * rstd * ga.w + ba.w);
        vo.z = pk2((bf_lo(vv.z) - mean) * rstd * gb.x + bb.x, (bf_hi(vv.z) - mean) * rstd * gb.y + bb.y); vo.w = pk2((bf_lo(vv.w) - mean) * rstd * gb.z + bb.z, (bf_hi(vv.w) - mean) * rstd * gb.w + bb.w);
        *(LAS u32x4*)(sV + row * 272 + ch * 16) = vo; }
    __syncthreads();
    const int ct = c.wave & 3, pt0 = (c.wave >> 2) * 2;
    f32x16 acc[2];
#pragma unroll
    for (int j = 0; j < 2; ++j)
#pragma unroll
        for (int i = 0; i < 16; ++i) acc[j][i] = 0.f;
#pragma unroll
    for (int kk = 0; kk < 8; ++kk) {
        bf16x8 bfr;
#pragma unroll
        for (int j = 0; j < 8; ++j) bfr[j] = *(const LAS short*)(sV + (16 * kk + 8 * h + j) * 272 + (ct * 32 + l31) * 2);
#pragma unroll
        for (int j = 0; j < 2; ++j) {
            const bf16x8 af = *(const LAS bf16x8*)(sW + ((pt0 + j) * 32 + l31) * 272 + (16 * kk + 8 * h) * 2);
            acc[j] = MFMA32(af, bfr, acc[j]);
        }
    }
#pragma unroll
    for (int j = 0; j < 2; ++j)
#pragma unroll
        for (int r = 0; r < 16; ++r) {
            const int p = (pt0 + j) * 32 + crow(r, h), cc = ct * 32 + l31; const size_t t = (size_t)b * SEQ + n * 128 + p;
            const float mixed = acc[j][r] + sb[g * 128 + p];
            ycat[t * D + 512 + g * 128 + cc] = (bf16)f2bf(ug[t * 512 + g * 128 + cc] * mixed);
        }
}

DI unsigned fkey(float f, unsigned code, unsigned mask) { const unsigned b = __float_as_uint(f); const unsigned s = b ^ ((unsigned)((int)b >> 31) | 0x80000000u); return (s & ~mask) | code; }
DI float keyval(unsigned k, unsigned mask, unsigned mid) { const unsigned s = (k & ~mask) | mid; const unsigned b = (s & 0x80000000u) ? (s ^ 0x80000000u) : ~s; return __uint_as_float(b); }
#define CE_DESC(x, y) do { const unsigned mx_ = (x) > (y) ? (x) : (y), mn_ = (x) > (y) ? (y) : (x); (x) = mx_; (y) = mn_; } while (0)
DI void sort16_desc(unsigned (&a)[16]) {
    CE_DESC(a[0], a[1]); CE_DESC(a[2], a[3]); CE_DESC(a[0], a[2]); CE_DESC(a[1], a[3]); CE_DESC(a[1], a[2]); CE_DESC(a[4], a[5]); CE_DESC(a[6], a[7]);
    CE_DESC(a[4], a[6]); CE_DESC(a[5], a[7]); CE_DESC(a[5], a[6]); CE_DESC(a[0], a[4]); CE_DESC(a[2], a[6]); CE_DESC(a[2], a[4]); CE_DESC(a[1], a[5]);
    CE_DESC(a[3], a[7]); CE_DESC(a[3], a[5]); CE_DESC(a[1], a[2]); CE_DESC(a[3], a[4]); CE_DESC(a[5], a[6]); CE_DESC(a[8], a[9]); CE_DESC(a[10], a[11]);
    CE_DESC(a[8], a[10]); CE_DESC(a[9], a[11]); CE_DESC(a[9], a[10]); CE_DESC(a[12], a[13]); CE_DESC(a[14], a[15]); CE_DESC(a[12], a[14]); CE_DESC(a[13], a[15]);
    CE_DESC(a[13], a[14]); CE_DESC(a[8], a[12]); CE_DESC(a[10], a[14]); CE_DESC(a[10], a[12]); CE_DESC(a[9], a[13]); CE_DESC(a[11], a[15]); CE_DESC(a[11], a[13]);
    CE_DESC(a[9], a[10]); CE_DESC(a[11], a[12]); CE_DESC(a[13], a[14]); CE_DESC(a[0], a[8]); CE_DESC(a[4], a[12]); CE_DESC(a[4], a[8]); CE_DESC(a[2], a[10]);
    CE_DESC(a[6], a[14]); CE_DESC(a[6], a[10]); CE_DESC(a[2], a[4]); CE_DESC(a[6], a[8]); CE_DESC(a[10], a[12]); CE_DESC(a[1], a[9]); CE_DESC(a[5], a[13]);
    CE_DESC(a[5], a[9]); CE_DESC(a[3], a[11]); CE_DESC(a[7], a[15]); CE_DESC(a[7], a[11]); CE_DESC(a[3], a[5]); CE_DESC(a[7], a[9]); CE_DESC(a[11], a[13]);
    CE_DESC(a[1], a[2]); CE_DESC(a[3], a[4]); CE_DESC(a[5], a[6]); CE_DESC(a[7], a[8]); CE_DESC(a[9], a[10]); CE_DESC(a[11], a[12]); CE_DESC(a[13], a[14]);
}
DI void merge16_desc(unsigned (&a)[16], const unsigned (&b)[16]) {
#pragma unroll
    for (int i = 0; i < 16; ++i) a[i] = a[i] > b[15 - i] ? a[i] : b[15 - i];
#pragma unroll
    for (int j = 8; j > 0; j >>= 1)
#pragma unroll
        for (int i = 0; i < 16; ++i) { const int l = i ^ j; if (l > i) CE_DESC(a[i], a[l]); }
}
DI void pair_merge16(unsigned (&a)[16]) {
    unsigned lo[16], hi[16];
#pragma unroll
    for (int i = 0; i < 16; ++i) { const auto r = __builtin_amdgcn_permlane32_swap(a[i], a[i], false, false); lo[i] = r[0]; hi[i] = r[1]; }
    merge16_desc(lo, hi);
#pragma unroll
    for (int i = 0; i < 16; ++i) a[i] = lo[i];
}
struct CandTab { int ci[64], cj[64]; constexpr CandTab() : ci(), cj() { int n = 0; for (int i = 0; i < 16; ++i) for (int j = 0; j < 16; ++j) if ((i + 1) * (j + 1) <= 16) { ci[n] = i; cj[n] = j; ++n; } for (; n < 64; ++n) { ci[n] = -1; cj[n] = -1; } } };
constexpr CandTab CAND{};
DI unsigned pick_byte(unsigned w0, unsigned w1, unsigned w2, unsigned w3, unsigned i) {
    const unsigned w = (i & 8u) ? ((i & 4u) ? w3 : w2) : ((i & 4u) ? w1 : w0);
    return (w >> ((i & 3u) * 8u)) & 0xFFu;
}
DI void route_item(const Ctx& c, int item, const bf16* qp, const bf16* sk, int* eidx, float* gate, bool stage, int lds_off = 0) {
    const int hd = item & 7, tb = item >> 3;
    const int tid = c.tid, lane = c.lane, l31 = lane & 31, h = lane >> 5;
    LAS unsigned char* sS = c.lds + lds_off;
    if (stage) {
    __syncthreads();
#pragma unroll
    for (int i = 0; i < 4; ++i) { const int idx = tid + NT * i, row = idx >> 3, ch = idx & 7;
        *(LAS u32x4*)(sS + row * 144 + ch * 16) = *(const u32x4*)(sk + (size_t)hd * 2 * 128 * 64 + (size_t)row * 64 + ch * 8); }
    }
    const int t = tb * 256 + c.wave * 32 + l31;
    const bf16* qrow = qp + (size_t)t * D + hd * 128;
    bf16x8 qf[8];
#pragma unroll
    for (int kk = 0; kk < 8; ++kk) qf[kk] = *(const bf16x8*)(qrow + 16 * kk + 8 * h);
    if (stage) __syncthreads();
    unsigned sv[2][16];
#pragma unroll
    for (int p = 0; p < 2; ++p) {
        unsigned top[16];
#pragma unroll
        for (int tl = 0; tl < 4; ++tl) {
            f32x16 acc;
#pragma unroll
            for (int i = 0; i < 16; ++i) acc[i] = 32.0f;
#pragma unroll
            for (int kk = 0; kk < 4; ++kk) {
                const bf16x8 af = *(const LAS bf16x8*)(sS + (p * 128 + tl * 32 + l31) * 144 + (16 * kk + 8 * h) * 2);
                acc = MFMA32(af, qf[p * 4 + kk], acc);
            }
            unsigned g[16];
#pragma unroll
            for (int r = 0; r < 16; ++r) g[r] = (__float_as_uint(acc[r]) & ~127u) | ((unsigned)(127 - (tl * 32 + (r & 3) + 8 * (r >> 2))) - 4u * (unsigned)h);
            sort16_desc(g);
            if (tl == 0) {
#pragma unroll
                for (int i = 0; i < 16; ++i) top[i] = g[i];
            } else merge16_desc(top, g);
        }
        pair_merge16(top);
#pragma unroll
        for (int i = 0; i < 16; ++i) sv[p][i] = top[i];
    }
    float v0[16], v1[16];
#pragma unroll
    for (int i = 0; i < 16; ++i) { v0[i] = __uint_as_float((sv[0][i] & ~127u) | 64u) - 32.0f; v1[i] = __uint_as_float((sv[1][i] & ~127u) | 64u) - 32.0f; }
    unsigned ca[16], cb[16];
#pragma unroll
    for (int m = 0; m < 32; ++m) {
        constexpr int dummy = 0; (void)dummy;
        const int ia = CAND.ci[m], ja = CAND.cj[m], ib = CAND.ci[32 + m], jb = CAND.cj[32 + m];
        const unsigned ka = fkey(v0[ia] + v1[ja], (unsigned)(255 - (ia * 16 + ja)), 255u);
        const int ibc = ib >= 0 ? ib : 0, jbc = jb >= 0 ? jb : 0;
        const unsigned kb2 = (ib >= 0) ? fkey(v0[ibc] + v1[jbc], (unsigned)(255 - (ibc * 16 + jbc)), 255u) : 0u;
        const unsigned kx = h ? kb2 : ka;
        if (m < 16) ca[m] = kx; else cb[m - 16] = kx;
    }
    sort16_desc(ca); sort16_desc(cb); merge16_desc(ca, cb);
    pair_merge16(ca);
    unsigned p0[4], p1[4];
#pragma unroll
    for (int w = 0; w < 4; ++w) { p0[w] = 0u; p1[w] = 0u;
#pragma unroll
        for (int q = 0; q < 4; ++q) { p0[w] |= (127u - (sv[0][4 * w + q] & 127u)) << (8 * q); p1[w] |= (127u - (sv[1][4 * w + q] & 127u)) << (8 * q); } }
    float fv[16]; int ex[16];
#pragma unroll
    for (int r = 0; r < 16; ++r) { const unsigned code = 255u - (ca[r] & 255u); fv[r] = keyval(ca[r], 255u, 128u);
        ex[r] = (int)(pick_byte(p0[0], p0[1], p0[2], p0[3], code >> 4) * 128u + pick_byte(p1[0], p1[1], p1[2], p1[3], code & 15u)); }
    float sum = 0.f; const float mxv = fv[0];
#pragma unroll
    for (int r = 0; r < 16; ++r) { fv[r] = __expf(fv[r] - mxv); sum += fv[r]; }
    const float inv = 1.0f / sum;
    int eo[8]; float go[8];
#pragma unroll
    for (int r = 0; r < 8; ++r) { eo[r] = h ? ex[8 + r] : ex[r]; go[r] = (h ? fv[8 + r] : fv[r]) * inv; }
    int* ep = eidx + (size_t)t * 128 + hd * 16 + 8 * h; float* gp = gate + (size_t)t * 128 + hd * 16 + 8 * h;
    typedef int i32x4 __attribute__((ext_vector_type(4)));
    i32x4 e0, e1; e0.x = eo[0]; e0.y = eo[1]; e0.z = eo[2]; e0.w = eo[3]; e1.x = eo[4]; e1.y = eo[5]; e1.z = eo[6]; e1.w = eo[7];
    f32x4 g0, g1; g0.x = go[0]; g0.y = go[1]; g0.z = go[2]; g0.w = go[3]; g1.x = go[4]; g1.y = go[5]; g1.z = go[6]; g1.w = go[7];
    *(i32x4*)ep = e0; *(i32x4*)(ep + 4) = e1; *(f32x4*)gp = g0; *(f32x4*)(gp + 4) = g1;
}

struct GuTok { u32x4 seg[16]; u32x4 h; };
DI void gu_issue(GuTok& k, int lane, int q, int t, int e0, int e1, const unsigned char* ub, const unsigned char* x8) {
    const int sub = lane >> 3, ch = lane & 7;
    k.h = *(const u32x4*)(x8 + ((unsigned)t * (unsigned)D + (unsigned)(q * 128 + ch * 16)));
#pragma unroll
    for (int i = 0; i < 16; ++i) { const int src = (8 * i + sub) & 63; const int e = __shfl(i < 8 ? e0 : e1, src);
        k.seg[i] = *(const u32x4*)(ub + (unsigned)(q * (PEER_E * 128) + e * 128 + ch * 16)); }
}
DI float lane_xor4(float v, bool b2) {
    int r = __builtin_amdgcn_update_dpp(0, __builtin_bit_cast(int, v), 0x104, 0xF, 0x5, false);
    r = __builtin_amdgcn_update_dpp(r, __builtin_bit_cast(int, v), 0x114, 0xF, 0xA, false);
    (void)b2; return __builtin_bit_cast(float, r);
}
DI void gu_finish(const GuTok& k, int lane, bf16* pa_t) {
    const int sub = lane >> 3;
    const bool b0 = lane & 1, b1 = lane & 2, b2 = lane & 4;
    float d[16];
#pragma unroll
    for (int i = 0; i < 16; ++i) { int di = __builtin_amdgcn_sdot4((int)k.seg[i].x, (int)k.h.x, 0, false); di = __builtin_amdgcn_sdot4((int)k.seg[i].y, (int)k.h.y, di, false);
        di = __builtin_amdgcn_sdot4((int)k.seg[i].z, (int)k.h.z, di, false); di = __builtin_amdgcn_sdot4((int)k.seg[i].w, (int)k.h.w, di, false); d[i] = (float)di; }
    float r8[8], r4[4], r2[2];
#pragma unroll
    for (int i = 0; i < 8; ++i) { const float mine = b0 ? d[8 + i] : d[i], send = b0 ? d[i] : d[8 + i];
        r8[i] = mine + __builtin_bit_cast(float, __builtin_amdgcn_update_dpp(0, __builtin_bit_cast(int, send), 0xB1, 0xF, 0xF, true)); }
#pragma unroll
    for (int i = 0; i < 4; ++i) { const float mine = b1 ? r8[4 + i] : r8[i], send = b1 ? r8[i] : r8[4 + i];
        r4[i] = mine + __builtin_bit_cast(float, __builtin_amdgcn_update_dpp(0, __builtin_bit_cast(int, send), 0x4E, 0xF, 0xF, true)); }
#pragma unroll
    for (int i = 0; i < 2; ++i) { const float mine = b2 ? r4[2 + i] : r4[i], send = b2 ? r4[i] : r4[2 + i]; r2[i] = mine + lane_xor4(send, b2); }
    const int i0 = (b0 ? 8 : 0) + (b1 ? 4 : 0) + (b2 ? 2 : 0);
    __builtin_nontemporal_store((bf16)f2bf(r2[0]), pa_t + 8 * i0 + sub); __builtin_nontemporal_store((bf16)f2bf(r2[1]), pa_t + 8 * (i0 + 1) + sub);
}
DI void gu_wave(const Ctx& c, int q, int t_first, int t_step, const unsigned char* hb, const int* eidx, const unsigned char* ub, bf16* pa,
                int cl, const float* usrc, const float* vsrc, const float* fg, unsigned char* ws) {
    const int lane = c.lane;
    const int n = (t_first < T) ? (T - t_first + t_step - 1) >> __builtin_ctz(t_step) : 0;
    if (n == 0) return;
#define GU_ROUTE(tt, E0, E1) do { const int t_ = (tt) < T ? (tt) : t_first; E0 = eidx[(size_t)t_ * 128 + lane]; E1 = eidx[(size_t)t_ * 128 + 64 + lane]; } while (0)
    int ea0, ea1, eb0, eb1;
    GU_ROUTE(t_first, ea0, ea1);
    GU_ROUTE(t_first + t_step, eb0, eb1);
    GuTok A, B;
    if (c.wave & 1) __builtin_amdgcn_s_sleep(32);
    gu_issue(A, lane, q, t_first, ea0, ea1, ub, hb);
    int i = 0;
    const int gwv = c.vid * NWAVES + c.wave, ngw = c.G * NWAVES;
    int cr = gwv; TabRow R;
    if (cl < DEPTH && cr < 2 * PEER_E) tabrow_load(R, lane, cl, cr, usrc, vsrc);
    for (; i + 1 < n; i += 2) {
        const int t = t_first + i * t_step;
        if (cl < DEPTH && cr < 2 * PEER_E) { tabrow_finish(R, lane, cl, cr, fg, ws); cr += ngw; if (cr < 2 * PEER_E) tabrow_load(R, lane, cl, cr, usrc, vsrc); }
        gu_issue(B, lane, q, t + t_step, eb0, eb1, ub, hb);
        GU_ROUTE(t + 2 * t_step, ea0, ea1);
        gu_finish(A, lane, pa + ((size_t)q * T + t) * 128);
        if (i + 2 < n) gu_issue(A, lane, q, t + 2 * t_step, ea0, ea1, ub, hb);
        GU_ROUTE(t + 3 * t_step, eb0, eb1);
        gu_finish(B, lane, pa + ((size_t)q * T + t + t_step) * 128);
    }
    if (i < n) gu_finish(A, lane, pa + ((size_t)q * T + t_first + i * t_step) * 128);
    while (cl < DEPTH && cr < 2 * PEER_E) { tabrow_finish(R, lane, cl, cr, fg, ws); cr += ngw; if (cr < 2 * PEER_E) tabrow_load(R, lane, cl, cr, usrc, vsrc); }
#undef GU_ROUTE
}
DI void phase_w(const Ctx& c, const bf16* pa, const int* eidx, const float* gate, const float* uinv, const float* vinv, const float* ssq, float* wbuf,
                int cl, const float* usrc, const float* vsrc, const float* fg, unsigned char* ws) {
    const unsigned gth = (unsigned)c.G * NT;
    for (unsigned i0 = (unsigned)c.vcu * NT + c.tid; i0 < (unsigned)T * 128; i0 += 8 * gth) {
        float a[8]; int e[8]; float g[8], sq[8];
#pragma unroll
        for (int j = 0; j < 8; ++j) { const unsigned i = i0 + j * gth < (unsigned)T * 128 ? i0 + j * gth : i0; a[j] = 0.f;
#pragma unroll
            for (int q = 0; q < 8; ++q) a[j] += __uint_as_float((unsigned)pa[(size_t)q * T * 128 + i] << 16);
            e[j] = eidx[i]; g[j] = gate[i];
            const unsigned tk = (unsigned)__builtin_amdgcn_readfirstlane((int)(i >> 7));
            sq[j] = rnorm16(ssq + (size_t)tk * 16); }
#pragma unroll
        for (int j = 0; j < 8; ++j) { const unsigned i = i0 + j * gth;
            if (i < (unsigned)T * 128) ((unsigned*)wbuf)[i] = (unsigned)e[j] | (f2bf(gelu_tanh(a[j] * uinv[e[j]] * sq[j] * 0.0625f) * g[j] * vinv[e[j]]) << 16); }
    }
    if (cl < DEPTH) {
        const int gw = c.vcu * NWAVES + c.wave, NGW = c.G * NWAVES;
        for (int r0 = gw; r0 < 2 * PEER_E; r0 += 4 * NGW) {
            TabRow R[4];
#pragma unroll
            for (int k = 0; k < 4; ++k) tabrow_load(R[k], c.lane, cl, r0 + k * NGW < 2 * PEER_E ? r0 + k * NGW : r0, usrc, vsrc);
#pragma unroll
            for (int k = 0; k < 4; ++k) if (r0 + k * NGW < 2 * PEER_E) tabrow_finish(R[k], c.lane, cl, r0 + k * NGW, fg, ws);
        }
    }
}
DI float lane_xor16(float v, bool odd_row) { const auto r = __builtin_amdgcn_permlane16_swap(__float_as_uint(v), __float_as_uint(v), false, false); return __uint_as_float(odd_row ? r[0] : r[1]); }
DI float lane_xor32(float v, bool hi) { const auto r = __builtin_amdgcn_permlane32_swap(__float_as_uint(v), __float_as_uint(v), false, false); return __uint_as_float(hi ? r[0] : r[1]); }
struct GmHalf { u32x4 seg[8]; };
DI void gm_issue(GmHalf& k, int lane, int q, unsigned ew, const unsigned char* vb, int emask) {
    const int sub = lane >> 3, ch = lane & 7;
#pragma unroll
    for (int i = 0; i < 8; ++i) { const int ei = (int)(__shfl(ew, 8 * i + sub) & 0xFFFFu) & emask; k.seg[i] = *(const u32x4*)(vb + (unsigned)(q * (PEER_E * 128) + ei * 128 + ch * 16)); }
}
DI float gm_prep(unsigned ew0, unsigned ew1, LAS unsigned char* wslot, int lane) {
    const float w0 = __uint_as_float(ew0 & 0xFFFF0000u), w1 = __uint_as_float(ew1 & 0xFFFF0000u);
    float m = fmaxf(fabsf(w0), fabsf(w1));
    m = fmaxf(m, __builtin_bit_cast(float, __builtin_amdgcn_update_dpp(0, __builtin_bit_cast(int, m), 0xB1, 0xF, 0xF, true)));
    m = fmaxf(m, __builtin_bit_cast(float, __builtin_amdgcn_update_dpp(0, __builtin_bit_cast(int, m), 0x4E, 0xF, 0xF, true)));
    m = fmaxf(m, __builtin_bit_cast(float, __builtin_amdgcn_update_dpp(0, __builtin_bit_cast(int, m), 0x141, 0xF, 0xF, true)));
    m = fmaxf(m, __builtin_bit_cast(float, __builtin_amdgcn_update_dpp(0, __builtin_bit_cast(int, m), 0x140, 0xF, 0xF, true)));
    { const auto p = __builtin_amdgcn_permlane16_swap(__float_as_uint(m), __float_as_uint(m), false, false); m = fmaxf(__uint_as_float(p[0]), __uint_as_float(p[1])); }
    { const auto p = __builtin_amdgcn_permlane32_swap(__float_as_uint(m), __float_as_uint(m), false, false); m = fmaxf(__uint_as_float(p[0]), __uint_as_float(p[1])); }
    unsigned em = (__float_as_uint(m) >> 23) & 0xFFu; em = em < 16u ? 16u : em;
    const float S = __uint_as_float((261u - em) << 23);
    const int p = __builtin_amdgcn_cvt_pk_fp8_f32(w0 * S, w1 * S, 0, false);
    wslot[lane] = (unsigned char)(p & 0xFF); wslot[64 + lane] = (unsigned char)((p >> 8) & 0xFF);
    return __uint_as_float((em - 7u) << 23);
}
DI void gm_accum(const GmHalf& k, const LAS unsigned char* wh, int lane, f32x4& alo, f32x4& ahi) {
    const unsigned sub = (unsigned)lane >> 3, sh = 8u * ((unsigned)lane & 7u), sel = 0x0C0C0C00u | sub;
    u32x4 W[4];
#pragma unroll
    for (int j = 0; j < 4; ++j) W[j] = *(const LAS u32x4*)(wh + 16 * j);
#pragma unroll
    for (int i = 0; i < 8; ++i) { const unsigned lo = (i & 1) ? W[i >> 1].z : W[i >> 1].x, hi = (i & 1) ? W[i >> 1].w : W[i >> 1].y;
        const long A = (long)((unsigned long long)__builtin_amdgcn_perm(hi, lo, sel) << sh);
        alo = __builtin_amdgcn_mfma_f32_16x16x32_fp8_fp8(A, (long)(((unsigned long long)k.seg[i].y << 32) | k.seg[i].x), alo, 0, 0, 0);
        ahi = __builtin_amdgcn_mfma_f32_16x16x32_fp8_fp8(A, (long)(((unsigned long long)k.seg[i].w << 32) | k.seg[i].z), ahi, 0, 0, 0); }
}
DI void gm_store(const f32x4 alo, const f32x4 ahi, float invS, int lane, int q, int t, bf16* xb, float* xf, float* ssq) {
    const int j = lane & 15, g = lane >> 4;
    float v[8];
#pragma unroll
    for (int r = 0; r < 4; ++r) { v[r] = alo[r]; v[4 + r] = ahi[r]; }
#pragma unroll
    for (int r = 0; r < 8; ++r) { const float p8 = __builtin_bit_cast(float, __builtin_amdgcn_update_dpp(0, __builtin_bit_cast(int, v[r]), 0x128, 0xF, 0xF, true));
        v[r] = (v[r] + lane_xor32(p8, lane >= 32)) * invS; }
    const bool own = (j < 8) && (g < 2);
    float sq = 0.f;
    if (own) { const unsigned off = (unsigned)t * (unsigned)D + (unsigned)(q * 128 + 16 * j + 4 * g);
        const u32x2 xa = *(const u32x2*)(xb + off), xc = *(const u32x2*)(xb + off + 8);
        f32x4 a = {bf_lo(xa.x) + v[0], bf_hi(xa.x) + v[1], bf_lo(xa.y) + v[2], bf_hi(xa.y) + v[3]}, b = {bf_lo(xc.x) + v[4], bf_hi(xc.x) + v[5], bf_lo(xc.y) + v[6], bf_hi(xc.y) + v[7]};
        if (xf) { *(f32x4*)(xf + off) = a; *(f32x4*)(xf + off + 8) = b; }
        if (ssq) { u32x2 w0; w0.x = pk2(a.x, a.y); w0.y = pk2(a.z, a.w); u32x2 w1; w1.x = pk2(b.x, b.y); w1.y = pk2(b.z, b.w); *(u32x2*)(xb + off) = w0; *(u32x2*)(xb + off + 8) = w1; }
        sq = (a.x * a.x + a.y * a.y) + (a.z * a.z + a.w * a.w) + (b.x * b.x + b.y * b.y) + (b.z * b.z + b.w * b.w); }
    if (ssq) { sq = wave_sum_fast(sq); if (lane == 0) ssq[(unsigned)t * 8u + (unsigned)q] = sq; }
}
DI void gv_wave(const Ctx& c, int q, int t_first, int t_step, const int* eidx, const float* wbuf, const unsigned char* vb, int emask, bf16* xb, float* xf, float* ssq) {
    const int lane = c.lane;
    const int n = (t_first < T) ? (T - t_first + t_step - 1) >> __builtin_ctz(t_step) : 0;
    if (n == 0) return;
    (void)eidx;
    LAS unsigned char* wl = c.lds + c.wave * 512;
#define TOK(k) (t_first + (k) * t_step)
#define GV_RT(k, E0, E1) do { const unsigned o_ = (unsigned)TOK(k) * 128u + (unsigned)lane; E0 = ewb[o_]; E1 = ewb[o_ + 64u]; } while (0)
    const unsigned* ewb = (const unsigned*)wbuf;
    unsigned r00, r01, rx0, rx1, ry0, ry1, rz0, rz1;
    GV_RT(0, r00, r01); GV_RT(1, rx0, rx1); GV_RT(2, ry0, ry1); GV_RT(3, rz0, rz1);
    float is0 = gm_prep(r00, r01, wl + 0, lane), is1 = gm_prep(rx0, rx1, wl + 128, lane);
    GmHalf U0, U1, U2, U3;
    gm_issue(U0, lane, q, r00, vb, emask); gm_issue(U1, lane, q, r01, vb, emask); gm_issue(U2, lane, q, rx0, vb, emask);
    for (int i = 0; i < n; i += 2) {
        unsigned rn0, rn1;
        GV_RT(i + 4, rn0, rn1);
        const float is2 = gm_prep(ry0, ry1, wl + 128 * ((i + 2) & 3), lane);
        f32x4 alo = {0.f, 0.f, 0.f, 0.f}, ahi = {0.f, 0.f, 0.f, 0.f};
        gm_issue(U3, lane, q, rx1, vb, emask);
        gm_accum(U0, wl + 128 * (i & 3), lane, alo, ahi);
        gm_issue(U0, lane, q, ry0, vb, emask);
        gm_accum(U1, wl + 128 * (i & 3) + 64, lane, alo, ahi);
        gm_store(alo, ahi, is0, lane, q, TOK(i), xb, xf, ssq);
        gm_issue(U1, lane, q, ry1, vb, emask);
        unsigned rm0, rm1;
        GV_RT(i + 5, rm0, rm1);
        const float is3 = gm_prep(rz0, rz1, wl + 128 * ((i + 3) & 3), lane);
        alo = (f32x4){0.f, 0.f, 0.f, 0.f}; ahi = (f32x4){0.f, 0.f, 0.f, 0.f};
        gm_accum(U2, wl + 128 * ((i + 1) & 3), lane, alo, ahi);
        gm_issue(U2, lane, q, rz0, vb, emask);
        gm_accum(U3, wl + 128 * ((i + 1) & 3) + 64, lane, alo, ahi);
        if (i + 1 < n) gm_store(alo, ahi, is1, lane, q, TOK(i + 1), xb, xf, ssq);
        rx1 = rz1; ry0 = rn0; ry1 = rn1; rz0 = rm0; rz1 = rm1; is0 = is2; is1 = is3;
    }
#undef GV_RT
#undef TOK
}

namespace attn_body {
using bf16=__hip_bfloat16;
using bf16x8=__attribute__((ext_vector_type(8)))short;
using s16x4=__attribute__((ext_vector_type(4)))short;
using f32x16=__attribute__((ext_vector_type(16)))float;
using u32x4=__attribute__((ext_vector_type(4)))unsigned;
constexpr int BATCH=4,NHEAD=8,NKV=2,SEQ=4096,D=64;
constexpr int QP=64,KP=64,VP=64,OP=1024;
constexpr int NW=8,QBLK=32,QB=QBLK*NW,KVBLK=64,NQB=SEQ/QB;
constexpr int ATTN_UNIT_ROWS=QB;
__device__ __forceinline__ int crow(int r,int hi){return (r&3)+8*(r>>2)+4*hi;}
#define SBAR() __builtin_amdgcn_sched_barrier(0)
__device__ __forceinline__ void cmask(f32x16&p0,f32x16&p1,int jb,int qrel,int hi){
  const float NEG=-INFINITY; int kb=64*jb+4*hi;
  #pragma unroll
  for(int r=0;r<16;++r){int kv=kb+(r&3)+8*(r>>2); if(kv>qrel)p0[r]=NEG; if(kv+32>qrel)p1[r]=NEG;}
}

constexpr int NSLOT=3, SLOTB=8192;
constexpr int LDS_K=0, LDS_V=NSLOT*SLOTB, LDS_WS=2*NSLOT*SLOTB, LDS_OST=LDS_WS+NW*64*4, LDS_BYTES=LDS_OST+NW*4096;
constexpr float C2=0.125f*1.4426950408889634f;
__device__ __forceinline__ void glds16(const void*gsrc,unsigned lds_dst){unsigned keep;
  asm volatile("s_mov_b32 %0, m0\n\ts_mov_b32 m0, %2\n\ts_nop 0\n\tglobal_load_lds_dwordx4 %1, off\n\ts_mov_b32 m0, %0":"=&s"(keep):"v"(gsrc),"s"(lds_dst):"memory");}
__device__ __forceinline__ float max3f(float a,float b,float c){float r;asm("v_max3_f32 %0, %1, %2, %3":"=v"(r):"v"(a),"v"(b),"v"(c));return r;}
__device__ __forceinline__ float max2f(float a,float b){float r;asm("v_max_f32_e32 %0, %1, %2":"=v"(r):"v"(a),"v"(b));return r;}
__device__ __forceinline__ float fadd_s(float a,float b){float r;asm("v_add_f32_e32 %0, %1, %2":"=v"(r):"v"(a),"v"(b));return r;}
__device__ __forceinline__ float fsub_s(float a,float b){float r;asm("v_sub_f32_e32 %0, %1, %2":"=v"(r):"v"(a),"v"(b));return r;}
typedef float f32x2_t __attribute__((ext_vector_type(2))); typedef __bf16 bf16x2_t __attribute__((ext_vector_type(2)));
__device__ __forceinline__ unsigned cvtpk_s(float lo,float hi){f32x2_t v={lo,hi};bf16x2_t b=__builtin_convertvector(v,bf16x2_t);return __builtin_bit_cast(unsigned,b);}
#define WAIT_BAR(N) asm volatile("s_waitcnt vmcnt(" #N ") lgkmcnt(0)\n\ts_barrier":::"memory")

__device__ __forceinline__ void qkt(f32x16&p0,f32x16&p1,const char*Kslot,const bf16x8*qr,const f32x16&negm,int r32,int hi){
  const char*kb=Kslot+hi*1024+r32*16;
  #pragma unroll
  for(int d0=0;d0<4;++d0){
    const bf16x8 b0=*reinterpret_cast<const bf16x8*>(kb+d0*2048);
    const bf16x8 b1=*reinterpret_cast<const bf16x8*>(kb+d0*2048+512);
    if(d0==0){p0=__builtin_amdgcn_mfma_f32_32x32x16_bf16(b0,qr[0],negm,0,0,0);p1=__builtin_amdgcn_mfma_f32_32x32x16_bf16(b1,qr[0],negm,0,0,0);}
    else{p0=__builtin_amdgcn_mfma_f32_32x32x16_bf16(b0,qr[d0],p0,0,0,0);p1=__builtin_amdgcn_mfma_f32_32x32x16_bf16(b1,qr[d0],p1,0,0,0);}}
}
typedef __attribute__((address_space(3))) const char* lds_cptr;
typedef short v4i16_t __attribute__((ext_vector_type(4)));
__device__ __forceinline__ void kload8(bf16x8*kf,lds_cptr kp){
  kf[0]=*(const __attribute__((address_space(3))) bf16x8*)(kp);      kf[1]=*(const __attribute__((address_space(3))) bf16x8*)(kp+512);
  kf[2]=*(const __attribute__((address_space(3))) bf16x8*)(kp+2048); kf[3]=*(const __attribute__((address_space(3))) bf16x8*)(kp+2560);
  kf[4]=*(const __attribute__((address_space(3))) bf16x8*)(kp+4096); kf[5]=*(const __attribute__((address_space(3))) bf16x8*)(kp+4608);
  kf[6]=*(const __attribute__((address_space(3))) bf16x8*)(kp+6144); kf[7]=*(const __attribute__((address_space(3))) bf16x8*)(kp+6656);
}
__device__ __forceinline__ void kload2(bf16x8*kf,lds_cptr kp,int j){ kf[2*j]=*(const __attribute__((address_space(3))) bf16x8*)(kp+j*2048); kf[2*j+1]=*(const __attribute__((address_space(3))) bf16x8*)(kp+j*2048+512); }
__device__ __forceinline__ s16x4 vtr(lds_cptr p){ return __builtin_bit_cast(s16x4,__builtin_amdgcn_ds_read_tr16_b64_v4i16((__attribute__((address_space(3))) v4i16_t*)p)); }
__device__ __forceinline__ float rowmax(const f32x16&p0,const f32x16&p1){
  float a=max3f(p0[0],p0[1],p1[0]),b=max3f(p0[2],p0[3],p1[1]);a=max3f(a,p1[2],p1[3]);
  #pragma unroll
  for(int r=4;r<16;r+=4){a=max3f(a,p0[r],p0[r+1]);b=max3f(b,p0[r+2],p0[r+3]);a=max3f(a,p1[r],p1[r+1]);b=max3f(b,p1[r+2],p1[r+3]);}
  const float m=max2f(a,b);
  auto rr=__builtin_amdgcn_permlane32_swap(__float_as_uint(m),__float_as_uint(m),false,false);
  return max2f(__uint_as_float(rr[0]),__uint_as_float(rr[1]));
}
__device__ __forceinline__ void pv(f32x16*o,int vb,bf16x8 pa0,bf16x8 pa1,bf16x8 pa2,bf16x8 pa3){
  #pragma unroll
  for(int d0=0;d0<2;++d0){s16x4 lo[4],hi[4];
    #pragma unroll
    for(int ks=0;ks<4;++ks){
      asm volatile("ds_read_b64_tr_b16 %0,%1 offset:%c2":"=&v"(lo[ks]):"v"(vb),"i"(d0*4096+ks*1024):"memory");
      asm volatile("ds_read_b64_tr_b16 %0,%1 offset:%c2":"=&v"(hi[ks]):"v"(vb),"i"(d0*4096+ks*1024+512):"memory");}
    asm volatile("s_waitcnt lgkmcnt(0)":::"memory");SBAR();
    #define PK(k) (bf16x8){lo[k][0],lo[k][1],lo[k][2],lo[k][3],hi[k][0],hi[k][1],hi[k][2],hi[k][3]}
    o[d0]=__builtin_amdgcn_mfma_f32_32x32x16_bf16(pa0,PK(0),o[d0],0,0,0);
    o[d0]=__builtin_amdgcn_mfma_f32_32x32x16_bf16(pa1,PK(1),o[d0],0,0,0);
    o[d0]=__builtin_amdgcn_mfma_f32_32x32x16_bf16(pa2,PK(2),o[d0],0,0,0);
    o[d0]=__builtin_amdgcn_mfma_f32_32x32x16_bf16(pa3,PK(3),o[d0],0,0,0);
    #undef PK
  }
}

#ifndef ATTN_STORE16
#define ATTN_STORE16(p,v) (*(u32x4*)(p)=(v))
#endif
template<int THRL> __device__ __forceinline__ void attn_unit(int b,int h,int qb,const bf16*Q,const bf16*K,const bf16*V,bf16*O,char*shm,const int tid){
  const int lane=tid&63,r32=lane&31,hi=lane>>5; const int wid=__builtin_amdgcn_readfirstlane(tid>>6);
  const long rowbase=(long)b*SEQ; const int q0=qb*QB;
  const bf16*Qw=Q+(((long)b*NHEAD+h)*SEQ+q0+wid*QBLK)*QP;
  const bf16*Kh=K+((long)b*NKV+(h>>2))*SEQ*KP,*Vh=V+((long)b*NKV+(h>>2))*SEQ*VP;
  const unsigned lds0=(unsigned)(uintptr_t)shm;
  float*wsf=(float*)(shm+LDS_WS)+wid*64;
  const bf16*ksrc=Kh+(long)lane*KP+wid*8;
  const bf16*vsrc=Vh+(long)(16*(wid&3)+(lane>>2))*VP+(wid>>2)*32+(lane&3)*8;
  const unsigned kdst=lds0+LDS_K+wid*1024, vdst=lds0+LDS_V+wid*1024;
  #define DMA_K(t,slot) glds16(ksrc+(long)(t)*KVBLK*KP,(unsigned)__builtin_amdgcn_readfirstlane(kdst+(slot)))
  #define DMA_V(t,slot) glds16(vsrc+(long)(t)*KVBLK*VP,(unsigned)__builtin_amdgcn_readfirstlane(vdst+(slot)))
  const int vb0=(int)(lds0+LDS_V)+((lane>>4)&1)*32+(lane&3)*8+(4*hi+((lane&15)>>2))*64;
  const char*Kbase=shm+LDS_K; bf16x8 kf[8];
  const lds_cptr shm3=(lds_cptr)shm; const lds_cptr kp0=shm3+LDS_K+hi*1024+r32*16; const lds_cptr vp0=shm3+LDS_V+((lane>>4)&1)*32+(lane&3)*8+(4*hi+((lane&15)>>2))*64;
  const int NT=SEQ/KVBLK;
  DMA_K(0,0);DMA_V(0,0);DMA_K(1,SLOTB);
  bf16x8 qr[4];
  #pragma unroll
  for(int d0=0;d0<4;++d0)qr[d0]=*reinterpret_cast<const bf16x8*>(&Qw[(long)r32*QP+d0*16+hi*8]);
  float mhat=0.f,l_reg=0.f;f32x16 o[2],negm;{float z0=(float)(tid>>12);asm volatile("":"+v"(z0));
  _Pragma("unroll") for(int r=0;r<16;++r){o[0][r]=z0;o[1][r]=z0;negm[r]=z0;}}asm volatile("":"+v"(negm));
  const int qrel=wid*QBLK+r32;
  #define CMASK(P0,P1,t) do{}while(0)
  bool resc=false;
  #define START(P0,P1) do{ const float rm=rowmax(P0,P1); resc=false; \
    { const float dl=rm; mhat=fadd_s(mhat,dl); \
      _Pragma("unroll") for(int r=0;r<16;++r){P0[r]=fsub_s(P0[r],dl);P1[r]=fsub_s(P1[r],dl);} \
      _Pragma("unroll") for(int r=0;r<16;++r)negm[r]=-mhat; asm volatile("":"+v"(negm)); } \
    _Pragma("unroll") for(int r=0;r<16;++r)P0[r]=__builtin_amdgcn_exp2f(P0[r]); }while(0)
  #define RESC() do{ if(resc){ asm volatile("s_waitcnt lgkmcnt(0)":::"memory"); \
      _Pragma("unroll") for(int d_=0;d_<2;++d_) _Pragma("unroll") for(int r=0;r<16;++r)o[d_][r]*=wsf[crow(r,hi)]; } }while(0)
  f32x16 pA0,pA1,pB0,pB1;
  int sl_prev=0,sl_cur=0,sl_next=SLOTB;
  #define ROT() do{sl_prev=sl_cur;sl_cur=sl_next;sl_next=(sl_next==(NSLOT-1)*SLOTB)?0:sl_next+SLOTB;}while(0)
  DMA_K(2,2*SLOTB);
  WAIT_BAR(3);
  qkt(pA0,pA1,Kbase,qr,negm,r32,hi);asm volatile("s_nop 15\n\ts_nop 7":"+v"(pA0),"+v"(pA1));CMASK(pA0,pA1,0);
  START(pA0,pA1);
  _Pragma("unroll") for(int r=0;r<16;++r)pA1[r]=__builtin_amdgcn_exp2f(pA1[r]);
  WAIT_BAR(0);
  DMA_K(3,0);DMA_V(1,SLOTB);
  ROT();
  kload8(kf,kp0+sl_cur);
  WAIT_BAR(2);
  s16x4 vlo[8],vhi[8]; u32x4 pw0,pw1,pw2,pw3;
  #define PKW(P,B) cvtpk_s(P[B],P[B+1])
  #define PAF(k) __builtin_bit_cast(bf16x8,pw##k)
  #define VFR(i) (bf16x8){vlo[i][0],vlo[i][1],vlo[i][2],vlo[i][3],vhi[i][0],vhi[i][1],vhi[i][2],vhi[i][3]}
  #define PIN(x) asm volatile("":"+v"(x))
  #define MX3(a,b,c) __builtin_fmaxf(__builtin_fmaxf((a),(b)),(c))
  #define GAPA(MF,A0,A1,A2,A3,W0,W1,PW) do{ MF; sacc+=A0; sacc+=A1; sacc+=A2; sacc+=A3; PIN(sacc); W0; W1; PIN(PW); SBAR(); }while(0)
  #define EX(v) __builtin_amdgcn_exp2f(v)
  #define GAPB(MF,X,B) do{ MF; X[B]=EX(X[B]); X[B+1]=EX(X[B+1]); X[B+2]=EX(X[B+2]); X[B+3]=EX(X[B+3]); PIN(X); SBAR(); }while(0)
  #define VRD(i) do{ vlo[i]=vtr(vp_+(((i)>>2)*4096+((i)&3)*1024)); vhi[i]=vtr(vp_+(((i)>>2)*4096+((i)&3)*1024+512)); }while(0)
  #define KRD(G,j) do{ if(G){ kload2(kf,kp0+sl_next,j); SBAR(); } }while(0)
  #define STEP(C0,C1,P0,P1,t,GK,GV,GL) do{ SBAR(); \
    const lds_cptr vp_=vp0+sl_prev; \
    VRD(0); SBAR(); float sacc=(P0[0]+P0[1]); \
    GAPA(C0=__builtin_amdgcn_mfma_f32_32x32x16_bf16(kf[0],qr[0],negm,0,0,0), P0[2],P0[3],P0[4],P0[5],     pw0[0]=PKW(P0,0), pw0[1]=PKW(P0,2), pw0); \
    VRD(4); SBAR(); GAPA(C1=__builtin_amdgcn_mfma_f32_32x32x16_bf16(kf[1],qr[0],negm,0,0,0), P0[6],P0[7],P0[8],P0[9],     pw0[2]=PKW(P0,4), pw0[3]=PKW(P0,6), pw0); \
    VRD(1); SBAR(); GAPA(C0=__builtin_amdgcn_mfma_f32_32x32x16_bf16(kf[2],qr[1],C0,0,0,0),   P0[10],P0[11],P0[12],P0[13], pw1[0]=PKW(P0,8), pw1[1]=PKW(P0,10), pw1); \
    VRD(5); SBAR(); GAPA(C1=__builtin_amdgcn_mfma_f32_32x32x16_bf16(kf[3],qr[1],C1,0,0,0),   P0[14],P0[15],P1[0],P1[1],   pw1[2]=PKW(P0,12),pw1[3]=PKW(P0,14), pw1); \
    VRD(2); SBAR(); GAPA(C0=__builtin_amdgcn_mfma_f32_32x32x16_bf16(kf[4],qr[2],C0,0,0,0),   P1[2],P1[3],P1[4],P1[5],     pw2[0]=PKW(P1,0), pw2[1]=PKW(P1,2), pw2); \
    VRD(6); SBAR(); GAPA(C1=__builtin_amdgcn_mfma_f32_32x32x16_bf16(kf[5],qr[2],C1,0,0,0),   P1[6],P1[7],P1[8],P1[9],     pw2[2]=PKW(P1,4), pw2[3]=PKW(P1,6), pw2); \
    VRD(3); SBAR(); GAPA(C0=__builtin_amdgcn_mfma_f32_32x32x16_bf16(kf[6],qr[3],C0,0,0,0),   P1[10],P1[11],P1[12],P1[13], pw3[0]=PKW(P1,8), pw3[1]=PKW(P1,10), pw3); \
    VRD(7); SBAR(); GAPA(C1=__builtin_amdgcn_mfma_f32_32x32x16_bf16(kf[7],qr[3],C1,0,0,0),   P1[14],P1[15],0.f,0.f,       pw3[2]=PKW(P1,12),pw3[3]=PKW(P1,14), pw3); \
    l_reg+=sacc; \
    if(GK){DMA_K((t)+3,sl_cur);} if(GV){DMA_V((t)+1,sl_next);} \
    CMASK(C0,C1,t); \
    { float a=MX3(C0[0],C0[1],C1[0]),b=MX3(C0[2],C0[3],C1[1]); a=MX3(a,C1[2],C1[3]); \
      _Pragma("unroll") for(int r=4;r<16;r+=4){a=MX3(a,C0[r],C0[r+1]);b=MX3(b,C0[r+2],C0[r+3]);a=MX3(a,C1[r],C1[r+1]);b=MX3(b,C1[r+2],C1[r+3]);} \
      float rm=__builtin_fmaxf(a,b); { auto rr=__builtin_amdgcn_permlane32_swap(__float_as_uint(rm),__float_as_uint(rm),false,false); rm=__builtin_fmaxf(__uint_as_float(rr[0]),__uint_as_float(rr[1])); } \
      resc=false; \
      if(__builtin_expect(__any(rm>(float)THRL),0)){ const float dl=__builtin_fmaxf(rm,0.f); mhat+=dl; \
        _Pragma("unroll") for(int r=0;r<16;++r){C0[r]-=dl;C1[r]-=dl;} \
        _Pragma("unroll") for(int r=0;r<16;++r)negm[r]=-mhat; asm volatile("":"+v"(negm)); \
        const float f=__builtin_amdgcn_exp2f(-dl); l_reg*=f; if(hi==0)wsf[r32]=f; resc=true; } } \
    SBAR(); \
    GAPB(o[0]=__builtin_amdgcn_mfma_f32_32x32x16_bf16(PAF(0),VFR(0),o[0],0,0,0), C0,0); \
    GAPB(o[1]=__builtin_amdgcn_mfma_f32_32x32x16_bf16(PAF(0),VFR(4),o[1],0,0,0), C0,4); \
    KRD(GL,0); GAPB(o[0]=__builtin_amdgcn_mfma_f32_32x32x16_bf16(PAF(1),VFR(1),o[0],0,0,0), C0,8); \
    KRD(GL,1); GAPB(o[1]=__builtin_amdgcn_mfma_f32_32x32x16_bf16(PAF(1),VFR(5),o[1],0,0,0), C0,12); \
    KRD(GL,2); GAPB(o[0]=__builtin_amdgcn_mfma_f32_32x32x16_bf16(PAF(2),VFR(2),o[0],0,0,0), C1,0); \
    KRD(GL,3); GAPB(o[1]=__builtin_amdgcn_mfma_f32_32x32x16_bf16(PAF(2),VFR(6),o[1],0,0,0), C1,4); \
    GAPB(o[0]=__builtin_amdgcn_mfma_f32_32x32x16_bf16(PAF(3),VFR(3),o[0],0,0,0), C1,8); \
    GAPB(o[1]=__builtin_amdgcn_mfma_f32_32x32x16_bf16(PAF(3),VFR(7),o[1],0,0,0), C1,12); \
    }while(0)
  int t=1;
  #undef CMASK
  #define CMASK(P0,P1,t) do{}while(0)
  for(;t+5<NT;t+=2){
    STEP(pB0,pB1,pA0,pA1,t,true,true,true);     WAIT_BAR(2); RESC(); ROT();
    STEP(pA0,pA1,pB0,pB1,t+1,true,true,true);   WAIT_BAR(2); RESC(); ROT();
  }
  #undef CMASK
  #define CMASK(P0,P1,t) do{}while(0)
  #define ENDW(tt) do{ if((tt)+3<NT){WAIT_BAR(2);} else if((tt)+2<NT){WAIT_BAR(1);} else {WAIT_BAR(0);} }while(0)
  for(;t+1<NT;t+=2){
    STEP(pB0,pB1,pA0,pA1,t,(t+3<NT),(t+1<NT),(t+1<NT));       ENDW(t);   RESC(); ROT();
    STEP(pA0,pA1,pB0,pB1,t+1,(t+4<NT),(t+2<NT),(t+2<NT));     ENDW(t+1); RESC(); ROT();
  }
  STEP(pB0,pB1,pA0,pA1,NT-1,false,false,false); RESC();
  { float sacc=pB0[0]+pB0[1]; _Pragma("unroll") for(int r=2;r<16;++r)sacc+=pB0[r]; _Pragma("unroll") for(int r=0;r<16;++r)sacc+=pB1[r]; l_reg+=sacc;
    pw0=(u32x4){PKW(pB0,0),PKW(pB0,2),PKW(pB0,4),PKW(pB0,6)};pw1=(u32x4){PKW(pB0,8),PKW(pB0,10),PKW(pB0,12),PKW(pB0,14)};pw2=(u32x4){PKW(pB1,0),PKW(pB1,2),PKW(pB1,4),PKW(pB1,6)};pw3=(u32x4){PKW(pB1,8),PKW(pB1,10),PKW(pB1,12),PKW(pB1,14)};
    SBAR(); pv(o,vb0+sl_cur,PAF(0),PAF(1),PAF(2),PAF(3)); }
  #undef PKW
  #undef PAF
  #undef VFR
  #undef PIN
  #undef MX3
  #undef GAPA
  #undef GAPB
  #undef EX
  #undef VRD
  #undef KRD
  #undef STEP
  #undef ENDW
  {auto rr=__builtin_amdgcn_permlane32_swap(__float_as_uint(l_reg),__float_as_uint(l_reg),false,false);l_reg=__uint_as_float(rr[0])+__uint_as_float(rr[1]);}
  if(hi==0)wsf[32+r32]=l_reg;asm volatile("s_waitcnt lgkmcnt(0)":::"memory");
  float rli[16];
  #pragma unroll
  for(int r=0;r<16;++r)rli[r]=__builtin_amdgcn_rcpf(wsf[32+crow(r,hi)]);
  bf16*Ow=O+(rowbase+q0+wid*QBLK)*OP+h*D;
  { bf16*stg=(bf16*)(shm+LDS_OST)+wid*2048;
    #pragma unroll
    for(int r=0;r<16;++r){const int orow=crow(r,hi);
      #pragma unroll
      for(int d0=0;d0<2;++d0)stg[orow*64+d0*32+r32]=__float2bfloat16(o[d0][r]*rli[r]);}
    asm volatile("s_waitcnt lgkmcnt(0)":::"memory");
    #pragma unroll
    for(int i=0;i<4;++i){const int row=i*8+(lane>>3),ch=lane&7; const u32x4 v=*(const u32x4*)(stg+row*64+ch*8); ATTN_STORE16(Ow+(long)row*OP+ch*8,v);} }
  asm volatile("s_waitcnt lgkmcnt(0)\n\ts_barrier":::"memory");
  #undef DMA_K
  #undef DMA_V
  #undef CMASK
  #undef START
  #undef RESC
  #undef ROT
}
constexpr int ATTN_LDS_BYTES=LDS_BYTES;
__device__ __forceinline__ void attn_phase_dense(char*lds,const bf16*Q,const bf16*K,const bf16*V,bf16*O,int vcu,int G,const int tid){
  for(int u=vcu;u<512;u+=G){ const int x=u>>6, j=u&63; attn_unit<8>(x>>1, 4*(x&1)+(j>>4), j&15, Q,K,V,O,lds,tid); }
}
#undef SBAR
#undef WAIT_BAR
}

constexpr int STEPS_PER_LAYER = 7;
constexpr int NPHASES = 1 + DEPTH * STEPS_PER_LAYER + 1;

__global__ void __launch_bounds__(NT, 2) mk_fwd(Args args) {
    extern __shared__ __attribute__((aligned(16))) unsigned char lds_raw[];
    Ctx c0;
    c0.lds = (LAS unsigned char*)lds_raw;
    c0.tid = threadIdx.x; c0.lane = c0.tid & 63; c0.wave = __builtin_amdgcn_readfirstlane(c0.tid >> 6);
    c0.G = gridDim.x; { const int bx = blockIdx.x; c0.vcu = (c0.G % 8 == 0) ? (bx % 8) * (c0.G / 8) + bx / 8 : bx; }
    volatile LAS unsigned* misc = (volatile LAS unsigned*)(c0.lds + LDS_BYTES - 64);
    if (c0.tid < 16) misc[c0.tid] = 0u;
    if (c0.tid < 25) { const unsigned long long v = (c0.tid < 23) ? (unsigned long long)args.in[c0.tid] : (c0.tid == 23 ? (unsigned long long)args.out : (unsigned long long)args.ws);
        volatile LAS unsigned* p = (volatile LAS unsigned*)(c0.lds + ARGS_OFF) + 2 * c0.tid; p[0] = (unsigned)v; p[1] = (unsigned)(v >> 32); }
    __syncthreads();
    const int ph_lo = args.ph_lo, ph_hi = args.ph_hi;
    XcdBarrier bar; bar.bar = nullptr; bar.x = 0; bar.st = misc;
    const bool multi = (ph_hi - ph_lo) > 1;
    bool vid_done = false; c0.vid = c0.vcu;
    if (multi) bar = xcd_barrier_post((unsigned*)((unsigned char*)inp(c0, 24) + WS_CTL) + 4096, misc);

    for (int pc = 2 * ph_lo; pc < 2 * ph_hi; ++pc) {
        const int ph = pc >> 1, rep = pc & 1;
        const int st_ = (ph == 0) ? 20 : ((ph == NPHASES - 1) ? 21 : (ph - 1) % STEPS_PER_LAYER);
        if (rep && (st_ != PROBE_STEP || (PROBE_PARITY >= 0 && st_ < 20 && (((ph - 1) / STEPS_PER_LAYER) & 1) != PROBE_PARITY))) continue;
        if (pc > 2 * ph_lo) {
            xcd_barrier(bar);
            if (PROBE_STEP == 30) { xcd_barrier(bar); xcd_barrier(bar); xcd_barrier(bar); }
            if (!vid_done) {
                if (c0.tid == 0) { unsigned before = 0u;
#pragma unroll
                    for (unsigned j = 0; j < 16; ++j) { const unsigned n = xb_ld(&bar.bar[XB_XCNT(j)]); before += (j < bar.x) ? n : 0u; }
                    misc[3] = before + misc[2]; }
                __syncthreads();
                c0.vid = __builtin_amdgcn_readfirstlane((int)misc[3]); vid_done = true;
            }
        }
        Ctx c = c0;
        int zero_ = 0;
        asm volatile("" : "+s"(c.wave), "+s"(c.vcu), "+s"(c.vid), "+s"(zero_));
        c.lane = (int)__builtin_amdgcn_mbcnt_hi(~0u, __builtin_amdgcn_mbcnt_lo(~0u, (unsigned)zero_)); c.tid = c.wave * 64 + c.lane;
        unsigned char* ws = (unsigned char*)inp(c, 24);
#define xres ((float*)(ws + WS_XRES))
#define hb ((bf16*)(ws + WS_HB))
#define ycat ((bf16*)(ws + WS_YCAT))
#define z ((float*)(ws + WS_Z))
#define qp ((bf16*)(ws + WS_QP))
#define qb ((bf16*)(ws + WS_QB))
#define kb ((bf16*)(ws + WS_KB))
#define vt ((bf16*)(ws + WS_VT))
#define glu ((float*)(ws + WS_GLU))
#define vn ((bf16*)(ws + WS_VN))
#define eidx ((int*)(ws + WS_EIDX))
#define gate ((float*)(ws + WS_GATE))
#define rope ((const float*)(ws + WS_ROPE))
#define SSQA(l_) ((float*)(ws + WS_SSQ) + (size_t)(l_) * T * 8)
#define SSQB(l_) ((float*)(ws + WS_SSQ) + (size_t)5 * T * 8 + (size_t)(l_) * T * 16)
        if (ph == 0) phase_prologue(c, ws);
        else if (ph == NPHASES - 1) phase_final(c, xres, inp(c, 3), (float*)inp(c, 23));
        else {
            const int l = (ph - 1) / STEPS_PER_LAYER, st = (ph - 1) % STEPS_PER_LAYER, i = l >> 1; const bool odd = l & 1;
            switch (st) {
            case 0: { pg8::Gemm g{hb, (const bf16*)(ws + WS_WIN) + (size_t)l * NIN * D, T, NIN, D}; pg8::StaticOrder S; S.init(T, NIN, c.G, (int)blockIdx.x);
                if (!odd) { pg8::EpiEven E{SSQA(l), rope, glu, qb, kb, vt}; pg8::gemm_phase<pg8::EpiEven, pg8::StaticOrder, true, true>(c.lds, g, S, E, c.tid); }
                else { pg8::EpiOdd E{SSQA(l), rope + (size_t)2 * SEQ * 32, inp(c, 13) + i * 64, inp(c, 14) + i * 64, glu, vn, (float*)(ws + WS_LNP), qb, kb, vt, c.lane};
                       pg8::gemm_phase<pg8::EpiOdd, pg8::StaticOrder, true, true>(c.lds, g, S, E, c.tid); } } break;
            case 1:
                if (!odd) {
                    for (int it = c.vcu; it < 512; it += c.G) attn_item<true>(c, it, qb, kb, vt, ycat, 512, inp(c, 10) + i * 8);
                    for (int it = c.vcu; it < 512; it += c.G) conv_item(c, it, glu, inp(c, 6) + (size_t)i * 31 * 512, inp(c, 7) + i * 512, inp(c, 8) + i * 512, inp(c, 9) + i * 512, ycat);
                } else {
                    attn_body::attn_phase_dense((char*)lds_raw, (const __hip_bfloat16*)qb, (const __hip_bfloat16*)kb, (const __hip_bfloat16*)vt, (__hip_bfloat16*)ycat, c.vcu, c.G, c.tid);
                    for (int it = c.vcu; it < 512; it += c.G) sgu_item(c, it, inp(c, 17) + (size_t)i * 4 * 128 * 128, inp(c, 18) + i * 512, vn, (const float*)(ws + WS_LNP), inp(c, 15) + i * 512, inp(c, 16) + i * 512, glu, ycat);
                }
                break;
            case 2: { pg8::Gemm g{ycat, (const bf16*)(ws + WS_WOUT) + (size_t)l * D * D, T, D, D}; pg8::StaticOrder S; S.init(T, D, c.G, (int)blockIdx.x);
                if (rep) { pg8::EpiF32 E{z, D, nullptr}; pg8::gemm_phase<pg8::EpiF32, pg8::StaticOrder, true, true>(c.lds, g, S, E, c.tid); }
                else { pg8::EpiRes E{D, hb, SSQB(l), ws + WS_X8}; pg8::gemm_phase<pg8::EpiRes, pg8::StaticOrder, false, true>(c.lds, g, S, E, c.tid); } } break;
            case 3: { pg8::Gemm g{hb, (const bf16*)(ws + WS_WQ) + (size_t)l * D * D, T, D, D}; pg8::StaticOrder S; S.init(T, D, c.G, (int)blockIdx.x); pg8::EpiBf16Scale E{qp, D, SSQB(l)};
                pg8::gemm_phase<pg8::EpiBf16Scale, pg8::StaticOrder, true, true>(c.lds, g, S, E, c.tid);
                pg8::Unit u;
                for (int ui = 0; S.next(ui, u); ++ui) {
                    const bf16* skl = (const bf16*)(ws + WS_SK) + (size_t)l * 16 * 128 * 64;
                    __syncthreads();
#pragma unroll
                    for (int i2 = 0; i2 < 8; ++i2) { const int idx = c.tid + NT * i2, row = idx >> 3, ch = idx & 7;
                        *(LAS u32x4*)(c.lds + row * 144 + ch * 16) = *(const u32x4*)(skl + (size_t)(2 * u.pn) * 2 * 128 * 64 + (size_t)row * 64 + ch * 8); }
                    __syncthreads();
                    for (int hh = 0; hh < 2; ++hh) route_item(c, u.pm * 8 + 2 * u.pn + hh, qp, skl, eidx, gate, false, hh * 256 * 144);
                } } break;
            case 4: { const int lg = __builtin_ctz(c.G) - 3, nq = 1 << lg, q = c.vid >> lg, rq = c.vid & (nq - 1);
                gu_wave(c, q, rq * NWAVES + c.wave, nq * NWAVES, ws + WS_X8, eidx, ws + WS_UB + (size_t)l * PEER_E * D, (bf16*)z, DEPTH, inp(c, 21), inp(c, 22), inp(c, 2), ws); } break;
            case 5: phase_w(c, (const bf16*)z, eidx, gate, (const float*)(ws + WS_SCL) + (size_t)l * PEER_E, (const float*)(ws + WS_SCL) + (size_t)(DEPTH + l) * PEER_E, SSQB(l), (float*)(ws + WS_WB), rep ? DEPTH : l + 1, inp(c, 21), inp(c, 22), inp(c, 2), ws); break;
            case 6: { const int lg = __builtin_ctz(c.G) - 3, nq = 1 << lg, q = c.vid >> lg, rq = c.vid & (nq - 1);
                gv_wave(c, q, rq * NWAVES + c.wave, nq * NWAVES, eidx, (const float*)(ws + WS_WB), ws + WS_VB + (size_t)l * PEER_E * D, rep ? PROBE_EMASK : -1, hb, (!rep && l == DEPTH - 1) ? xres : nullptr, rep ? nullptr : SSQA(l + 1)); } break;
            }
        }
    }
}
#undef xres
#undef hb
#undef ycat
#undef z
#undef qp
#undef qb
#undef kb
#undef vt
#undef glu
#undef vn
#undef eidx
#undef gate
#undef rope
#undef SSQA
#undef SSQB
}

extern "C" void kernel_launch(void* const* d_in, const int* in_sizes, int n_in, void* d_out, int out_size, void* d_ws, size_t ws_size, hipStream_t stream) {
    static int grid = 0;
    if (grid == 0) {
        if (n_in != 23 || out_size != T * D || ws_size < WS_END) { fprintf(stderr, "kernel_launch: unexpected shapes n_in %d out %d ws %zu (need %zu)\n", n_in, out_size, ws_size, (size_t)WS_END); grid = -1; return; }
        int dev = 0, cus = 0;
        if (hipGetDevice(&dev) != hipSuccess || hipDeviceGetAttribute(&cus, hipDeviceAttributeMultiprocessorCount, dev) != hipSuccess) { grid = -1; return; }
        if (hipFuncSetAttribute((const void*)mk_fwd, hipFuncAttributeMaxDynamicSharedMemorySize, LDS_BYTES) != hipSuccess) { fprintf(stderr, "kernel_launch: hipFuncSetAttribute failed\n"); grid = -1; return; }
        (void)hipGetLastError();
        grid = 8; while (grid * 2 <= cus) grid *= 2;
    }
    if (grid < 0) return;
    (void)hipMemsetAsync((char*)d_ws + WS_CTL, 0, 1 * MiB, stream);
    Args a{};
    for (int i = 0; i < 23; ++i) a.in[i] = (const float*)d_in[i];
    a.out = (float*)d_out; a.ws = (unsigned char*)d_ws;
#if MK_ONE_LAUNCH
    a.ph_lo = 0; a.ph_hi = NPHASES;
    hipLaunchKernelGGL(mk_fwd, dim3(grid), dim3(NT), LDS_BYTES, stream, a);
#else
    for (int p = 0; p < NPHASES; ++p) { a.ph_lo = p; a.ph_hi = p + 1; hipLaunchKernelGGL(mk_fwd, dim3(grid), dim3(NT), LDS_BYTES, stream, a); }
#endif
}
```

Baseline: 2.529 ms.

## Overlap PEER table conversion with routing and mixer, pipeline conv loads, tune epilogues

The next layer's PEER expert table quantization moves out of the prologue and the W phase and is interleaved into the routing loop, the first-layer mixer and the conv work, so its memory traffic hides behind compute. Conv items double-buffer their input loads. SGU uses ds_read_tr transposed LDS reads and prefetches its gate values. The final norm reads the bf16 residual. The window mask is skipped for off-diagonal tiles, sigmoid and GELU use exp2/rcp intrinsics, and the residual epilogue preloads its inputs. This adds register pressure and scheduling complexity, and reading the bf16 residual in the final norm may change numerics.

```diff
diff --git a/kernel.hip b/kernel.hip
--- a/kernel.hip
+++ b/kernel.hip
@@ -15,6 +15,19 @@
 #endif
 #ifndef PROBE_LITE
 #define PROBE_LITE 0
+#endif
+#ifndef CONV_SITE
+#define CONV_SITE 1
+#endif
+#ifndef TABLES0_IN_MIXER
+#define TABLES0_IN_MIXER 1
+#endif
+#ifndef CONV_SHADOW
+#define CONV_SHADOW 1
+#endif
+constexpr int SHADOW_RR = 12 * 2048;
+#ifndef W_PREFETCH
+#define W_PREFETCH 1
 #endif
 #ifndef PROBE_STEP
 #define PROBE_STEP -1
@@ -95,12 +108,10 @@
     p = __builtin_amdgcn_cvt_pk_u8_f32(__builtin_rintf(d + 128.0f), 3, p);
     return p ^ 0x80808080u;
 }
-DI float sigmoidf_(float x) { return 1.0f / (1.0f + __expf(-x)); }
+DI float sigmoidf_(float x) { return __builtin_amdgcn_rcpf(1.0f + __builtin_amdgcn_exp2f(-1.4426950408889634f * x)); }
 DI float gelu_tanh(float x) {
-    const float u = 0.7978845608028654f * (x + 0.044715f * x * x * x);
-    const float e = __expf(2.0f * u);
-    const float th = 1.0f - 2.0f / (e + 1.0f);
-    return 0.5f * x * (1.0f + th);
+    const float t = x * x, p = fmaf(t, -2.0f * 0.7978845608028654f * 1.4426950408889634f * 0.044715f, -2.0f * 0.7978845608028654f * 1.4426950408889634f);
+    return x * __builtin_amdgcn_rcpf(1.0f + __builtin_amdgcn_exp2f(x * p));
 }
 DI int crow(int reg, int h) { return (reg & 3) + 8 * (reg >> 2) + 4 * h; }
 
@@ -154,10 +165,8 @@
     }
     nloc = mine > 0u ? mine : 1u; nx = cnt > 0u ? cnt : 1u;
 }
-DI void xcd_barrier(const XcdBarrier& b) {
-    asm volatile("s_waitcnt vmcnt(0)" ::: "memory");
-    __syncthreads();
-    if (threadIdx.x == 0) {
+DI void xcd_barrier_thread0(const XcdBarrier& b) {
+    {
         unsigned* bar = b.bar;
         __builtin_amdgcn_s_waitcnt(0);
         unsigned nloc = b.st[0], nx = b.st[1];
@@ -180,6 +189,11 @@
             asm volatile("s_waitcnt vmcnt(0)" ::: "memory");
         }
     }
+}
+DI void xcd_barrier(const XcdBarrier& b) {
+    asm volatile("s_waitcnt vmcnt(0)" ::: "memory");
+    __syncthreads();
+    if (threadIdx.x == 0) xcd_barrier_thread0(b);
     __syncthreads();
 }
 
@@ -221,16 +235,20 @@
 struct TabRow { f32x4 v[4]; };
 DI void tabrow_load(TabRow& k, int lane, int lyr, int r, const float* usrc, const float* vsrc) {
     const int tab = r >= PEER_E, er = tab ? r - PEER_E : r;
-    const f32x4* src = (const f32x4*)((tab ? vsrc : usrc) + ((size_t)lyr * PEER_E + er) * D) + lane;
-#pragma unroll
-    for (int j = 0; j < 4; ++j) k.v[j] = __builtin_nontemporal_load(src + 64 * j);
-}
-DI void tabrow_finish(TabRow& k, int lane, int lyr, int r, const float* fg, unsigned char* ws) {
+    const unsigned char* srow = (const unsigned char*)((tab ? vsrc : usrc) + ((size_t)lyr * PEER_E + er) * D);
+#pragma unroll
+    for (int j = 0; j < 4; ++j) k.v[j] = __builtin_nontemporal_load((const f32x4*)(srow + (unsigned)(lane * 16 + j * 1024)));
+}
+template <typename GP>
+DI void tabrow_finish(TabRow& k, int lane, int lyr, int r, GP fgl, unsigned char* ws) {
     const int tab = r >= PEER_E, er = tab ? r - PEER_E : r;
     float am = 0.f;
-#pragma unroll
-    for (int j = 0; j < 4; ++j) { if (!tab) k.v[j] = k.v[j] * ((const f32x4*)(fg + (size_t)lyr * D))[lane + 64 * j];
-        am = fmaxf(am, fmaxf(fmaxf(fabsf(k.v[j].x), fabsf(k.v[j].y)), fmaxf(fabsf(k.v[j].z), fabsf(k.v[j].w)))); }
+    if (!tab) {
+#pragma unroll
+        for (int j = 0; j < 4; ++j) k.v[j] = k.v[j] * fgl[lane + 64 * j];
+    }
+#pragma unroll
+    for (int j = 0; j < 4; ++j) am = fmaxf(am, fmaxf(fmaxf(fabsf(k.v[j].x), fabsf(k.v[j].y)), fmaxf(fabsf(k.v[j].z), fabsf(k.v[j].w))));
     am = fmaxf(am, __builtin_bit_cast(float, __builtin_amdgcn_update_dpp(0, __builtin_bit_cast(int, am), 0xB1, 0xF, 0xF, true)));
     am = fmaxf(am, __builtin_bit_cast(float, __builtin_amdgcn_update_dpp(0, __builtin_bit_cast(int, am), 0x4E, 0xF, 0xF, true)));
     am = fmaxf(am, __builtin_bit_cast(float, __builtin_amdgcn_update_dpp(0, __builtin_bit_cast(int, am), 0x141, 0xF, 0xF, true)));
@@ -239,11 +257,17 @@
     { const auto p = __builtin_amdgcn_permlane32_swap(__float_as_uint(am), __float_as_uint(am), false, false); am = fmaxf(__uint_as_float(p[0]), __uint_as_float(p[1])); }
     float sc = 1.f;
     if (am > 0.f) sc = tab ? __uint_as_float(__float_as_uint(448.0f / am) & 0x7F800000u) : 127.0f / am;
-    unsigned char* dst = ws + (tab ? WS_VB : WS_UB) + (size_t)lyr * PEER_E * D + (size_t)er * 128 + ((4 * lane) & 127);
-#pragma unroll
-    for (int j = 0; j < 4; ++j) { int p = __builtin_amdgcn_cvt_pk_fp8_f32(k.v[j].x * sc, k.v[j].y * sc, 0, false); p = __builtin_amdgcn_cvt_pk_fp8_f32(k.v[j].z * sc, k.v[j].w * sc, p, true);
-        if (!tab) p = (int)pack_i8x4(k.v[j].x * sc, k.v[j].y * sc, k.v[j].z * sc, k.v[j].w * sc);
-        __builtin_nontemporal_store((unsigned)p, (unsigned*)(dst + (size_t)(2 * j + (lane >> 5)) * (PEER_E * 128))); }
+    unsigned char* drow = ws + (tab ? WS_VB : WS_UB) + (size_t)lyr * PEER_E * D + (size_t)er * 128;
+    const unsigned dlo = (unsigned)(((4 * lane) & 127) + (lane >> 5) * (PEER_E * 128));
+    if (tab) {
+#pragma unroll
+        for (int j = 0; j < 4; ++j) { int p = __builtin_amdgcn_cvt_pk_fp8_f32(k.v[j].x * sc, k.v[j].y * sc, 0, false); p = __builtin_amdgcn_cvt_pk_fp8_f32(k.v[j].z * sc, k.v[j].w * sc, p, true);
+            __builtin_nontemporal_store((unsigned)p, (unsigned*)(drow + (size_t)(2 * j) * (PEER_E * 128) + dlo)); }
+    } else {
+#pragma unroll
+        for (int j = 0; j < 4; ++j) { const unsigned p = pack_i8x4(k.v[j].x * sc, k.v[j].y * sc, k.v[j].z * sc, k.v[j].w * sc);
+            __builtin_nontemporal_store(p, (unsigned*)(drow + (size_t)(2 * j) * (PEER_E * 128) + dlo)); }
+    }
     if (lane == 0) ((float*)(ws + WS_SCL))[(size_t)(tab * DEPTH + lyr) * PEER_E + er] = 1.0f / sc;
 }
 DI void phase_prologue(const Ctx& c, unsigned char* ws) {
@@ -262,14 +286,14 @@
     }
     const size_t gtid = (size_t)c.vcu * NT + c.tid, gth = (size_t)c.G * NT;
     cvt_stream(inp(c, 20), (bf16*)(ws + WS_SK), (size_t)DEPTH * 16 * 128 * 64 / 8, gtid, gth);
-    {
+    if (!TABLES0_IN_MIXER) {
         const float* usrc = inp(c, 21); const float* vsrc = inp(c, 22); const float* fg = inp(c, 2);
         for (int r0 = gw; r0 < 2 * PEER_E; r0 += 4 * NGW) {
             TabRow R[4];
 #pragma unroll
             for (int k = 0; k < 4; ++k) tabrow_load(R[k], c.lane, 0, r0 + k * NGW < 2 * PEER_E ? r0 + k * NGW : r0, usrc, vsrc);
 #pragma unroll
-            for (int k = 0; k < 4; ++k) if (r0 + k * NGW < 2 * PEER_E) tabrow_finish(R[k], c.lane, 0, r0 + k * NGW, fg, ws);
+            for (int k = 0; k < 4; ++k) if (r0 + k * NGW < 2 * PEER_E) tabrow_finish(R[k], c.lane, 0, r0 + k * NGW, (const f32x4*)fg, ws);
         }
     }
     { const float* xin = inp(c, 0); float* ssq = (float*)(ws + WS_SSQ);
@@ -299,17 +323,28 @@
     }
 }
 
-DI void phase_final(const Ctx& c, const float* x, const float* g, float* out) {
+DI void phase_final(const Ctx& c, const bf16* xb, const float* g, float* out) {
     const int gw = c.vcu * NWAVES + c.wave, NGW = c.G * NWAVES;
-    for (int m = gw; m < T; m += NGW) {
-        const f32x4* xr = (const f32x4*)(x + (size_t)m * D) + c.lane;
-        f32x4 v[4]; float s = 0.f;
-#pragma unroll
-        for (int j = 0; j < 4; ++j) { v[j] = xr[64 * j]; s += (v[j].x * v[j].x + v[j].y * v[j].y) + (v[j].z * v[j].z + v[j].w * v[j].w); }
-        const float r = 1.0f / sqrtf(wave_sum(s) * (1.0f / D) + EPS);
-        f32x4* o = (f32x4*)(out + (size_t)m * D) + c.lane;
-#pragma unroll
-        for (int j = 0; j < 4; ++j) { const f32x4 gg = ((const f32x4*)g)[c.lane + 64 * j]; o[64 * j] = v[j] * r * gg; }
+    f32x4 gg[2][2];
+#pragma unroll
+    for (int j = 0; j < 2; ++j) { gg[j][0] = ((const f32x4*)g)[2 * (c.lane + 64 * j)]; gg[j][1] = ((const f32x4*)g)[2 * (c.lane + 64 * j) + 1]; }
+    for (int m = gw; m < T; m += 2 * NGW) {
+        u32x4 a[2][2];
+#pragma unroll
+        for (int k = 0; k < 2; ++k) { const int row = m + k * NGW < T ? m + k * NGW : m;
+#pragma unroll
+            for (int j = 0; j < 2; ++j) a[k][j] = ((const u32x4*)(xb + (size_t)row * D))[c.lane + 64 * j]; }
+#pragma unroll
+        for (int k = 0; k < 2; ++k) { const int row = m + k * NGW;
+            f32x4 v[2][2]; float s = 0.f;
+#pragma unroll
+            for (int j = 0; j < 2; ++j) { v[j][0] = (f32x4){bf_lo(a[k][j].x), bf_hi(a[k][j].x), bf_lo(a[k][j].y), bf_hi(a[k][j].y)}; v[j][1] = (f32x4){bf_lo(a[k][j].z), bf_hi(a[k][j].z), bf_lo(a[k][j].w), bf_hi(a[k][j].w)};
+                s += ((v[j][0].x * v[j][0].x + v[j][0].y * v[j][0].y) + (v[j][0].z * v[j][0].z + v[j][0].w * v[j][0].w)) + ((v[j][1].x * v[j][1].x + v[j][1].y * v[j][1].y) + (v[j][1].z * v[j][1].z + v[j][1].w * v[j][1].w)); }
+            const float r = 1.0f / sqrtf(wave_sum(s) * (1.0f / D) + EPS);
+            if (row < T) { f32x4* o = (f32x4*)(out + (size_t)row * D);
+#pragma unroll
+                for (int j = 0; j < 2; ++j) { o[2 * (c.lane + 64 * j)] = v[j][0] * r * gg[j][0]; o[2 * (c.lane + 64 * j) + 1] = v[j][1] * r * gg[j][1]; } }
+        }
     }
 }
 
@@ -337,7 +372,7 @@
 struct StaticOrder {
     int nM, nN, nwg, G, c;
     __host__ __device__ void init(int M, int N, int G_, int c_) { nM = M / BM; nN = N / BM; nwg = nM * nN; G = G_; c = c_; }
-    __host__ __device__ bool next(int i, Unit& u) const {
+    __host__ __device__ __forceinline__ bool next(int i, Unit& u) const {
         const long L = (long)i * G + c; if (L >= nwg) return false;
         int wgid = (int)L; { const int q = nwg / NXCD, r = nwg % NXCD, xcd = wgid % NXCD, off = wgid / NXCD; wgid = (xcd < r ? xcd * (q + 1) : r * (q + 1) + (xcd - r) * q) + off; }
         const int nig = WGM * nN, gid = wgid / nig, fm = gid * WGM, gsz = (nM - fm) < WGM ? (nM - fm) : WGM;
@@ -524,12 +559,19 @@
     int ldc; bf16_t* Cb; float* ssq; unsigned char* X8;
     __device__ __forceinline__ void operator()(const f32x4 (&acc)[2][2][4][2], const Unit& u, int wr, int wc, int fr, int fq) const {
         const int row0 = u.pm * BM + wr * 64 + fr, col0 = u.pn * BM + wc * 32 + 8 * fq;
+        u32x4 xin[2][4][2];
 #pragma unroll
         for (int ai = 0; ai < 2; ++ai)
 #pragma unroll
+            for (int m = 0; m < 4; ++m)
+#pragma unroll
+                for (int bj = 0; bj < 2; ++bj) xin[ai][m][bj] = *(const u32x4*)(Cb + (size_t)(row0 + ai * HALF + m * 16) * ldc + col0 + bj * HALF);
+#pragma unroll
+        for (int ai = 0; ai < 2; ++ai)
+#pragma unroll
             for (int m = 0; m < 4; ++m) { const int row = row0 + ai * HALF + m * 16; bf16_t* rowb = Cb + (size_t)row * ldc + col0; float sq = 0.f;
 #pragma unroll
-                for (int bj = 0; bj < 2; ++bj) { const u32x4 xi = *(const u32x4*)(rowb + bj * HALF);
+                for (int bj = 0; bj < 2; ++bj) { const u32x4 xi = xin[ai][m][bj];
                     const f32x4 o0 = (f32x4){__uint_as_float(xi.x << 16), __uint_as_float(xi.x & 0xffff0000u), __uint_as_float(xi.y << 16), __uint_as_float(xi.y & 0xffff0000u)} + acc[ai][bj][m][0],
                                 o1 = (f32x4){__uint_as_float(xi.z << 16), __uint_as_float(xi.z & 0xffff0000u), __uint_as_float(xi.w << 16), __uint_as_float(xi.w & 0xffff0000u)} + acc[ai][bj][m][1];
                     sq += (o0[0] * o0[0] + o0[1] * o0[1]) + (o0[2] * o0[2] + o0[3] * o0[3]) + (o1[0] * o1[0] + o1[1] * o1[1]) + (o1[2] * o1[2] + o1[3] * o1[3]);
@@ -648,15 +690,14 @@
 };
 }
 
-DI void conv_item(const Ctx& c, int item, const float* glu, const float* cw, const float* cb, const float* lng, const float* lnb, bf16* ycat) {
+DI void conv_loadv(float (&v)[62], const Ctx& c, int item, const float* glu) {
     const int t0 = item * 32, b = t0 / SEQ, s0 = t0 % SEQ, ch = c.tid;
+#pragma unroll
+    for (int i = 0; i < 62; ++i) { const int s = s0 + i - 15; v[i] = (s >= 0 && s < SEQ) ? glu[((size_t)b * SEQ + s) * 512 + ch] : 0.f; }
+}
+DI void conv_compute(const float (&v)[62], const float (&w)[31], float bias, const Ctx& c, int item, const float* lng, const float* lnb, bf16* ycat) {
+    const int t0 = item * 32, ch = c.tid;
     LAS float* sc = (LAS float*)c.lds;
-    float v[62], w[31];
-#pragma unroll
-    for (int i = 0; i < 62; ++i) { const int s = s0 + i - 15; v[i] = (s >= 0 && s < SEQ) ? glu[((size_t)b * SEQ + s) * 512 + ch] : 0.f; }
-#pragma unroll
-    for (int j = 0; j < 31; ++j) w[j] = cw[j * 512 + ch];
-    const float bias = cb[ch];
     __syncthreads();
 #pragma unroll
     for (int i = 0; i < 32; ++i) { float acc = bias;
@@ -676,6 +717,21 @@
 #pragma unroll
         for (int m = 0; m < 8; ++m) { const int cc = c.lane + 64 * m; const float y = x[m] * rstd * lng[cc] + lnb[cc];
             ycat[(size_t)(t0 + i) * D + cc] = (bf16)f2bf(y * sigmoidf_(y)); }
+    }
+}
+DI void conv_items(const Ctx& c, int first, int step, const float* glu, const float* cw, const float* cb, const float* lng, const float* lnb, bf16* ycat) {
+    if (first >= 512) return;
+    float w[31];
+#pragma unroll
+    for (int j = 0; j < 31; ++j) w[j] = cw[j * 512 + c.tid];
+    const float bias = cb[c.tid];
+    float va[62], vb[62];
+    conv_loadv(va, c, first, glu);
+    for (int it = first; it < 512; it += 2 * step) {
+        const int itb = it + step, itn = itb + step;
+        if (itb < 512) conv_loadv(vb, c, itb, glu);
+        conv_compute(va, w, bias, c, it, lng, lnb, ycat);
+        if (itb < 512) { if (itn < 512) conv_loadv(va, c, itn, glu); conv_compute(vb, w, bias, c, itb, lng, lnb, ycat); }
     }
 }
 
@@ -718,7 +774,7 @@
             const bf16x8 k1 = *(const LAS bf16x8*)(sK + (32 + l31) * 144 + (16 * kk + 8 * h) * 2);
             s0 = MFMA32(k0, qf[kk], s0); s1 = MFMA32(k1, qf[kk], s1);
         }
-        if (WIN) {
+        if (WIN && (kt < qblk - 1 || kt > qblk + 1)) {
 #pragma unroll
             for (int r = 0; r < 16; ++r) {
                 const int kp0 = kt * 64 + crow(r, h), kp1 = kp0 + 32;
@@ -800,6 +856,13 @@
         *(LAS u32x4*)(sV + row * 272 + ch * 16) = vo; }
     __syncthreads();
     const int ct = c.wave & 3, pt0 = (c.wave >> 2) * 2;
+    float uv[2][16], bv[2][16];
+    int l31e = l31, he = h; asm volatile("" : "+v"(l31e), "+v"(he));
+#pragma unroll
+    for (int j = 0; j < 2; ++j)
+#pragma unroll
+        for (int r = 0; r < 16; ++r) { const int p = (pt0 + j) * 32 + crow(r, he);
+            uv[j][r] = (ug + ((size_t)b * SEQ + n * 128) * 512 + g * 128 + ct * 32)[(unsigned)(p * 512 + l31e)]; bv[j][r] = (sb + g * 128)[(unsigned)p]; }
     f32x16 acc[2];
 #pragma unroll
     for (int j = 0; j < 2; ++j)
@@ -807,9 +870,11 @@
         for (int i = 0; i < 16; ++i) acc[j][i] = 0.f;
 #pragma unroll
     for (int kk = 0; kk < 8; ++kk) {
-        bf16x8 bfr;
-#pragma unroll
-        for (int j = 0; j < 8; ++j) bfr[j] = *(const LAS short*)(sV + (16 * kk + 8 * h + j) * 272 + (ct * 32 + l31) * 2);
+        typedef short v4i16_t __attribute__((ext_vector_type(4)));
+        const int gi = lane & 15, gg = lane >> 4;
+        const int baddr = (16 * kk + 8 * h + (gi >> 2)) * 272 + (ct * 32 + 16 * (gg & 1) + 4 * (gi & 3)) * 2;
+        const v4i16_t blo = __builtin_amdgcn_ds_read_tr16_b64_v4i16((LAS v4i16_t*)(sV + baddr)), bhi = __builtin_amdgcn_ds_read_tr16_b64_v4i16((LAS v4i16_t*)(sV + baddr + 4 * 272));
+        const bf16x8 bfr = {blo[0], blo[1], blo[2], blo[3], bhi[0], bhi[1], bhi[2], bhi[3]};
 #pragma unroll
         for (int j = 0; j < 2; ++j) {
             const bf16x8 af = *(const LAS bf16x8*)(sW + ((pt0 + j) * 32 + l31) * 272 + (16 * kk + 8 * h) * 2);
@@ -820,9 +885,9 @@
     for (int j = 0; j < 2; ++j)
 #pragma unroll
         for (int r = 0; r < 16; ++r) {
-            const int p = (pt0 + j) * 32 + crow(r, h), cc = ct * 32 + l31; const size_t t = (size_t)b * SEQ + n * 128 + p;
-            const float mixed = acc[j][r] + sb[g * 128 + p];
-            ycat[t * D + 512 + g * 128 + cc] = (bf16)f2bf(ug[t * 512 + g * 128 + cc] * mixed);
+            const int p = (pt0 + j) * 32 + crow(r, he);
+            const float mixed = acc[j][r] + bv[j][r];
+            (ycat + ((size_t)b * SEQ + n * 128) * D + 512 + g * 128 + ct * 32)[(unsigned)(p * D + l31e)] = (bf16)f2bf(uv[j][r] * mixed);
         }
 }
 
@@ -862,7 +927,17 @@
     const unsigned w = (i & 8u) ? ((i & 4u) ? w3 : w2) : ((i & 4u) ? w1 : w0);
     return (w >> ((i & 3u) * 8u)) & 0xFFu;
 }
-DI void route_item(const Ctx& c, int item, const bf16* qp, const bf16* sk, int* eidx, float* gate, bool stage, int lds_off = 0) {
+constexpr int RC_GAIN_OFF = 512 * 144;
+struct RConv { int cl, cr, ngw; const float* usrc; const float* vsrc; const LAS f32x4* fgl; unsigned char* ws; int hi; };
+DI void rconv_slot(RConv& k, TabRow& R, int lane) {
+    asm volatile("" : "+v"(lane));
+    tabrow_finish(R, lane, k.cl, k.cr, k.fgl, k.ws);
+    const int nx = k.cr + 2 * k.ngw;
+    tabrow_load(R, lane, k.cl, nx < k.hi ? nx : 0, k.usrc, k.vsrc);
+    k.cr += k.ngw;
+}
+template <int CONV>
+DI void route_item(const Ctx& c, int item, const bf16* qp, const bf16* sk, int* eidx, float* gate, bool stage, int lds_off, RConv& rc, TabRow& R0, TabRow& R1) {
     const int hd = item & 7, tb = item >> 3;
     const int tid = c.tid, lane = c.lane, l31 = lane & 31, h = lane >> 5;
     LAS unsigned char* sS = c.lds + lds_off;
@@ -884,6 +959,7 @@
         unsigned top[16];
 #pragma unroll
         for (int tl = 0; tl < 4; ++tl) {
+            if ((p * 4 + tl) < CONV) rconv_slot(rc, ((p * 4 + tl) & 1) ? R1 : R0, lane);
             f32x16 acc;
 #pragma unroll
             for (int i = 0; i < 16; ++i) acc[i] = 32.0f;
@@ -892,9 +968,9 @@
                 const bf16x8 af = *(const LAS bf16x8*)(sS + (p * 128 + tl * 32 + l31) * 144 + (16 * kk + 8 * h) * 2);
                 acc = MFMA32(af, qf[p * 4 + kk], acc);
             }
-            unsigned g[16];
-#pragma unroll
-            for (int r = 0; r < 16; ++r) g[r] = (__float_as_uint(acc[r]) & ~127u) | ((unsigned)(127 - (tl * 32 + (r & 3) + 8 * (r >> 2))) - 4u * (unsigned)h);
+            unsigned g[16]; unsigned h4 = 4u * (unsigned)h; asm volatile("" : "+v"(h4));
+#pragma unroll
+            for (int r = 0; r < 16; ++r) g[r] = (__float_as_uint(acc[r]) & ~127u) | ((unsigned)(127 - (tl * 32 + (r & 3) + 8 * (r >> 2))) - h4);
             sort16_desc(g);
             if (tl == 0) {
 #pragma unroll
@@ -951,6 +1027,7 @@
 #pragma unroll
     for (int i = 0; i < 16; ++i) { const int src = (8 * i + sub) & 63; const int e = __shfl(i < 8 ? e0 : e1, src);
         k.seg[i] = *(const u32x4*)(ub + (unsigned)(q * (PEER_E * 128) + e * 128 + ch * 16)); }
+    __builtin_amdgcn_sched_barrier(0);
 }
 DI float lane_xor4(float v, bool b2) {
     int r = __builtin_amdgcn_update_dpp(0, __builtin_bit_cast(int, v), 0x104, 0xF, 0x5, false);
@@ -976,51 +1053,129 @@
     const int i0 = (b0 ? 8 : 0) + (b1 ? 4 : 0) + (b2 ? 2 : 0);
     __builtin_nontemporal_store((bf16)f2bf(r2[0]), pa_t + 8 * i0 + sub); __builtin_nontemporal_store((bf16)f2bf(r2[1]), pa_t + 8 * (i0 + 1) + sub);
 }
+template <bool CONV>
 DI void gu_wave(const Ctx& c, int q, int t_first, int t_step, const unsigned char* hb, const int* eidx, const unsigned char* ub, bf16* pa,
-                int cl, const float* usrc, const float* vsrc, const float* fg, unsigned char* ws) {
+                int cl, const float* usrc, const float* vsrc, const LAS f32x4* fgl, unsigned char* ws) {
     const int lane = c.lane;
     const int n = (t_first < T) ? (T - t_first + t_step - 1) >> __builtin_ctz(t_step) : 0;
     if (n == 0) return;
 #define GU_ROUTE(tt, E0, E1) do { const int t_ = (tt) < T ? (tt) : t_first; E0 = eidx[(size_t)t_ * 128 + lane]; E1 = eidx[(size_t)t_ * 128 + 64 + lane]; } while (0)
     int ea0, ea1, eb0, eb1;
+    const int gwv = c.vid * NWAVES + c.wave, ngw = c.G * NWAVES;
+    int cr = gwv; TabRow R;
+    if (CONV) tabrow_load(R, lane, cl, cr, usrc, vsrc);
     GU_ROUTE(t_first, ea0, ea1);
     GU_ROUTE(t_first + t_step, eb0, eb1);
     GuTok A, B;
     if (c.wave & 1) __builtin_amdgcn_s_sleep(32);
     gu_issue(A, lane, q, t_first, ea0, ea1, ub, hb);
     int i = 0;
-    const int gwv = c.vid * NWAVES + c.wave, ngw = c.G * NWAVES;
-    int cr = gwv; TabRow R;
-    if (cl < DEPTH && cr < 2 * PEER_E) tabrow_load(R, lane, cl, cr, usrc, vsrc);
+    if (CONV) {
+        for (; i + 3 < n && cr < 2 * PEER_E; i += 2) {
+            const int t = t_first + i * t_step;
+            { int ln = lane; asm volatile("" : "+v"(ln)); tabrow_finish(R, ln, cl, cr, fgl, ws); cr += ngw; tabrow_load(R, ln, cl, cr < 2 * PEER_E ? cr : 0, usrc, vsrc); }
+            GU_ROUTE(t + 2 * t_step, ea0, ea1);
+            gu_issue(B, lane, q, t + t_step, eb0, eb1, ub, hb);
+            gu_finish(A, lane, pa + ((size_t)q * T + t) * 128);
+            GU_ROUTE(t + 3 * t_step, eb0, eb1);
+            gu_issue(A, lane, q, t + 2 * t_step, ea0, ea1, ub, hb);
+            gu_finish(B, lane, pa + ((size_t)q * T + t + t_step) * 128);
+        }
+    }
+    for (; i + 3 < n; i += 2) {
+        const int t = t_first + i * t_step;
+        GU_ROUTE(t + 2 * t_step, ea0, ea1);
+        gu_issue(B, lane, q, t + t_step, eb0, eb1, ub, hb);
+        gu_finish(A, lane, pa + ((size_t)q * T + t) * 128);
+        GU_ROUTE(t + 3 * t_step, eb0, eb1);
+        gu_issue(A, lane, q, t + 2 * t_step, ea0, ea1, ub, hb);
+        gu_finish(B, lane, pa + ((size_t)q * T + t + t_step) * 128);
+    }
     for (; i + 1 < n; i += 2) {
         const int t = t_first + i * t_step;
-        if (cl < DEPTH && cr < 2 * PEER_E) { tabrow_finish(R, lane, cl, cr, fg, ws); cr += ngw; if (cr < 2 * PEER_E) tabrow_load(R, lane, cl, cr, usrc, vsrc); }
+        GU_ROUTE(t + 2 * t_step, ea0, ea1);
         gu_issue(B, lane, q, t + t_step, eb0, eb1, ub, hb);
-        GU_ROUTE(t + 2 * t_step, ea0, ea1);
         gu_finish(A, lane, pa + ((size_t)q * T + t) * 128);
+        GU_ROUTE(t + 3 * t_step, eb0, eb1);
         if (i + 2 < n) gu_issue(A, lane, q, t + 2 * t_step, ea0, ea1, ub, hb);
-        GU_ROUTE(t + 3 * t_step, eb0, eb1);
         gu_finish(B, lane, pa + ((size_t)q * T + t + t_step) * 128);
     }
     if (i < n) gu_finish(A, lane, pa + ((size_t)q * T + t_first + i * t_step) * 128);
-    while (cl < DEPTH && cr < 2 * PEER_E) { tabrow_finish(R, lane, cl, cr, fg, ws); cr += ngw; if (cr < 2 * PEER_E) tabrow_load(R, lane, cl, cr, usrc, vsrc); }
+    if (CONV) while (cr < 2 * PEER_E) { tabrow_finish(R, lane, cl, cr, fgl, ws); cr += ngw; tabrow_load(R, lane, cl, cr < 2 * PEER_E ? cr : 0, usrc, vsrc); }
 #undef GU_ROUTE
 }
+DI void conv_rows(const Ctx& c, int cl, int first, int step, int hi, const float* usrc, const float* vsrc, const float* fg, unsigned char* ws) {
+    int ln = c.lane; asm volatile("" : "+v"(ln));
+    for (int r0 = first; r0 < hi; r0 += 4 * step) {
+        TabRow R[4];
+#pragma unroll
+        for (int k = 0; k < 4; ++k) tabrow_load(R[k], ln, cl, r0 + k * step < hi ? r0 + k * step : r0, usrc, vsrc);
+#pragma unroll
+        for (int k = 0; k < 4; ++k) if (r0 + k * step < hi) tabrow_finish(R[k], ln, cl, r0 + k * step, (const f32x4*)(fg + (size_t)cl * D), ws);
+    }
+}
+DI bool w_stash_ok(const Ctx& c) { return 16u * (unsigned)c.G * NT >= (unsigned)T * 128; }
+DI void w_prefetch(const Ctx& c, const int* eidx, const float* gate, const float* uinv, const float* vinv, const float* ssq) {
+    const unsigned gth = (unsigned)c.G * NT; typedef int i32x4 __attribute__((ext_vector_type(4)));
+    const unsigned b0 = ((unsigned)c.vcu * NT + c.tid) * 8u;
+    LAS unsigned* st = (LAS unsigned*)c.lds + c.tid;
+    i32x4 e0[2], e1[2]; f32x4 g0[2], g1[2]; float sq[2];
+#pragma unroll
+    for (int k = 0; k < 2; ++k) { const unsigned bb = b0 + k * 8 * gth < (unsigned)T * 128 ? b0 + k * 8 * gth : b0;
+        e0[k] = *(const i32x4*)(eidx + bb); e1[k] = *(const i32x4*)(eidx + bb + 4);
+        g0[k] = *(const f32x4*)(gate + bb); g1[k] = *(const f32x4*)(gate + bb + 4);
+        sq[k] = rnorm16(ssq + (size_t)(bb >> 7) * 16) * 0.0625f; }
+#pragma unroll
+    for (int k = 0; k < 2; ++k) { const int e[8] = {e0[k].x, e0[k].y, e0[k].z, e0[k].w, e1[k].x, e1[k].y, e1[k].z, e1[k].w}; const float g[8] = {g0[k].x, g0[k].y, g0[k].z, g0[k].w, g1[k].x, g1[k].y, g1[k].z, g1[k].w};
+#pragma unroll
+        for (int j = 0; j < 8; ++j) { st[(k * 24 + j) * NT] = (unsigned)e[j]; st[(k * 24 + 8 + j) * NT] = __float_as_uint(uinv[e[j]] * sq[k]); st[(k * 24 + 16 + j) * NT] = __float_as_uint(g[j] * vinv[e[j]]); } }
+}
 DI void phase_w(const Ctx& c, const bf16* pa, const int* eidx, const float* gate, const float* uinv, const float* vinv, const float* ssq, float* wbuf,
-                int cl, const float* usrc, const float* vsrc, const float* fg, unsigned char* ws) {
+                int cl, const float* usrc, const float* vsrc, const float* fg, unsigned char* ws, bool pre) {
     const unsigned gth = (unsigned)c.G * NT;
-    for (unsigned i0 = (unsigned)c.vcu * NT + c.tid; i0 < (unsigned)T * 128; i0 += 8 * gth) {
-        float a[8]; int e[8]; float g[8], sq[8];
-#pragma unroll
-        for (int j = 0; j < 8; ++j) { const unsigned i = i0 + j * gth < (unsigned)T * 128 ? i0 + j * gth : i0; a[j] = 0.f;
-#pragma unroll
-            for (int q = 0; q < 8; ++q) a[j] += __uint_as_float((unsigned)pa[(size_t)q * T * 128 + i] << 16);
-            e[j] = eidx[i]; g[j] = gate[i];
-            const unsigned tk = (unsigned)__builtin_amdgcn_readfirstlane((int)(i >> 7));
-            sq[j] = rnorm16(ssq + (size_t)tk * 16); }
-#pragma unroll
-        for (int j = 0; j < 8; ++j) { const unsigned i = i0 + j * gth;
-            if (i < (unsigned)T * 128) ((unsigned*)wbuf)[i] = (unsigned)e[j] | (f2bf(gelu_tanh(a[j] * uinv[e[j]] * sq[j] * 0.0625f) * g[j] * vinv[e[j]]) << 16); }
+    typedef int i32x4 __attribute__((ext_vector_type(4)));
+    if (pre) {
+        const unsigned b0 = ((unsigned)c.vcu * NT + c.tid) * 8u;
+        const LAS unsigned* st = (const LAS unsigned*)c.lds + c.tid;
+        float a[2][8];
+#pragma unroll
+        for (int k = 0; k < 2; ++k) { const unsigned bb = b0 + k * 8 * gth < (unsigned)T * 128 ? b0 + k * 8 * gth : b0;
+#pragma unroll
+            for (int j = 0; j < 8; ++j) a[k][j] = 0.f;
+#pragma unroll
+            for (int q = 0; q < 8; ++q) { const u32x4 w = *(const u32x4*)(pa + (size_t)q * T * 128 + bb);
+                a[k][0] += bf_lo(w.x); a[k][1] += bf_hi(w.x); a[k][2] += bf_lo(w.y); a[k][3] += bf_hi(w.y); a[k][4] += bf_lo(w.z); a[k][5] += bf_hi(w.z); a[k][6] += bf_lo(w.w); a[k][7] += bf_hi(w.w); } }
+#pragma unroll
+        for (int k = 0; k < 2; ++k) { const unsigned bb = b0 + k * 8 * gth;
+            unsigned w[8];
+#pragma unroll
+            for (int j = 0; j < 8; ++j) w[j] = st[(k * 24 + j) * NT] | (f2bf(gelu_tanh(a[k][j] * __uint_as_float(st[(k * 24 + 8 + j) * NT])) * __uint_as_float(st[(k * 24 + 16 + j) * NT])) << 16);
+            if (bb < (unsigned)T * 128) { *(u32x4*)((unsigned*)wbuf + bb) = (u32x4){w[0], w[1], w[2], w[3]}; *(u32x4*)((unsigned*)wbuf + bb + 4) = (u32x4){w[4], w[5], w[6], w[7]}; } }
+    } else
+    for (unsigned b0 = ((unsigned)c.vcu * NT + c.tid) * 8u; b0 < (unsigned)T * 128; b0 += 16 * gth) {
+        float a[2][8]; i32x4 e0[2], e1[2]; f32x4 g0[2], g1[2]; float sq[2];
+#pragma unroll
+        for (int k = 0; k < 2; ++k) { const unsigned bb = b0 + k * 8 * gth < (unsigned)T * 128 ? b0 + k * 8 * gth : b0;
+#pragma unroll
+            for (int j = 0; j < 8; ++j) a[k][j] = 0.f;
+#pragma unroll
+            for (int q = 0; q < 8; ++q) { const u32x4 w = *(const u32x4*)(pa + (size_t)q * T * 128 + bb);
+                a[k][0] += bf_lo(w.x); a[k][1] += bf_hi(w.x); a[k][2] += bf_lo(w.y); a[k][3] += bf_hi(w.y); a[k][4] += bf_lo(w.z); a[k][5] += bf_hi(w.z); a[k][6] += bf_lo(w.w); a[k][7] += bf_hi(w.w); }
+            e0[k] = *(const i32x4*)(eidx + bb); e1[k] = *(const i32x4*)(eidx + bb + 4);
+            g0[k] = *(const f32x4*)(gate + bb); g1[k] = *(const f32x4*)(gate + bb + 4);
+            sq[k] = rnorm16(ssq + (size_t)(bb >> 7) * 16) * 0.0625f; }
+        float ui[2][8], vi[2][8];
+#pragma unroll
+        for (int k = 0; k < 2; ++k) { const int e[8] = {e0[k].x, e0[k].y, e0[k].z, e0[k].w, e1[k].x, e1[k].y, e1[k].z, e1[k].w};
+#pragma unroll
+            for (int j = 0; j < 8; ++j) { ui[k][j] = uinv[e[j]]; vi[k][j] = vinv[e[j]]; } }
+#pragma unroll
+        for (int k = 0; k < 2; ++k) { const unsigned bb = b0 + k * 8 * gth;
+            const int e[8] = {e0[k].x, e0[k].y, e0[k].z, e0[k].w, e1[k].x, e1[k].y, e1[k].z, e1[k].w}; const float g[8] = {g0[k].x, g0[k].y, g0[k].z, g0[k].w, g1[k].x, g1[k].y, g1[k].z, g1[k].w};
+            unsigned w[8];
+#pragma unroll
+            for (int j = 0; j < 8; ++j) w[j] = (unsigned)e[j] | (f2bf(gelu_tanh(a[k][j] * ui[k][j] * sq[k]) * g[j] * vi[k][j]) << 16);
+            if (bb < (unsigned)T * 128) { *(u32x4*)((unsigned*)wbuf + bb) = (u32x4){w[0], w[1], w[2], w[3]}; *(u32x4*)((unsigned*)wbuf + bb + 4) = (u32x4){w[4], w[5], w[6], w[7]}; } }
     }
     if (cl < DEPTH) {
         const int gw = c.vcu * NWAVES + c.wave, NGW = c.G * NWAVES;
@@ -1029,17 +1184,17 @@
 #pragma unroll
             for (int k = 0; k < 4; ++k) tabrow_load(R[k], c.lane, cl, r0 + k * NGW < 2 * PEER_E ? r0 + k * NGW : r0, usrc, vsrc);
 #pragma unroll
-            for (int k = 0; k < 4; ++k) if (r0 + k * NGW < 2 * PEER_E) tabrow_finish(R[k], c.lane, cl, r0 + k * NGW, fg, ws);
+            for (int k = 0; k < 4; ++k) if (r0 + k * NGW < 2 * PEER_E) tabrow_finish(R[k], c.lane, cl, r0 + k * NGW, (const f32x4*)(fg + (size_t)cl * D), ws);
         }
     }
 }
 DI float lane_xor16(float v, bool odd_row) { const auto r = __builtin_amdgcn_permlane16_swap(__float_as_uint(v), __float_as_uint(v), false, false); return __uint_as_float(odd_row ? r[0] : r[1]); }
 DI float lane_xor32(float v, bool hi) { const auto r = __builtin_amdgcn_permlane32_swap(__float_as_uint(v), __float_as_uint(v), false, false); return __uint_as_float(hi ? r[0] : r[1]); }
 struct GmHalf { u32x4 seg[8]; };
-DI void gm_issue(GmHalf& k, int lane, int q, unsigned ew, const unsigned char* vb, int emask) {
+DI void gm_issue(GmHalf& k, int lane, int q, const LAS unsigned* wp, const unsigned char* vb, int emask) {
     const int sub = lane >> 3, ch = lane & 7;
 #pragma unroll
-    for (int i = 0; i < 8; ++i) { const int ei = (int)(__shfl(ew, 8 * i + sub) & 0xFFFFu) & emask; k.seg[i] = *(const u32x4*)(vb + (unsigned)(q * (PEER_E * 128) + ei * 128 + ch * 16)); }
+    for (int i = 0; i < 8; ++i) { const int ei = (int)(wp[8 * i + sub] & 0xFFFFu) & emask; k.seg[i] = *(const u32x4*)(vb + (unsigned)(q * (PEER_E * 128) + ei * 128 + ch * 16)); }
 }
 DI float gm_prep(unsigned ew0, unsigned ew1, LAS unsigned char* wslot, int lane) {
     const float w0 = __uint_as_float(ew0 & 0xFFFF0000u), w1 = __uint_as_float(ew1 & 0xFFFF0000u);
@@ -1067,7 +1222,12 @@
         alo = __builtin_amdgcn_mfma_f32_16x16x32_fp8_fp8(A, (long)(((unsigned long long)k.seg[i].y << 32) | k.seg[i].x), alo, 0, 0, 0);
         ahi = __builtin_amdgcn_mfma_f32_16x16x32_fp8_fp8(A, (long)(((unsigned long long)k.seg[i].w << 32) | k.seg[i].z), ahi, 0, 0, 0); }
 }
-DI void gm_store(const f32x4 alo, const f32x4 ahi, float invS, int lane, int q, int t, bf16* xb, float* xf, float* ssq) {
+DI void gm_xload(u32x2& xa, u32x2& xc, int lane, int q, int t, const bf16* xb) {
+    const int j = lane & 15, g = lane >> 4;
+    xa = (u32x2){0u, 0u}; xc = (u32x2){0u, 0u};
+    if ((j < 8) && (g < 2)) { const unsigned off = (unsigned)t * (unsigned)D + (unsigned)(q * 128 + 16 * j + 4 * g); xa = *(const u32x2*)(xb + off); xc = *(const u32x2*)(xb + off + 8); }
+}
+DI void gm_store(const f32x4 alo, const f32x4 ahi, float invS, int lane, int q, int t, bf16* xb, float* xf, float* ssq, const u32x2 xa, const u32x2 xc) {
     const int j = lane & 15, g = lane >> 4;
     float v[8];
 #pragma unroll
@@ -1078,7 +1238,6 @@
     const bool own = (j < 8) && (g < 2);
     float sq = 0.f;
     if (own) { const unsigned off = (unsigned)t * (unsigned)D + (unsigned)(q * 128 + 16 * j + 4 * g);
-        const u32x2 xa = *(const u32x2*)(xb + off), xc = *(const u32x2*)(xb + off + 8);
         f32x4 a = {bf_lo(xa.x) + v[0], bf_hi(xa.x) + v[1], bf_lo(xa.y) + v[2], bf_hi(xa.y) + v[3]}, b = {bf_lo(xc.x) + v[4], bf_hi(xc.x) + v[5], bf_lo(xc.y) + v[6], bf_hi(xc.y) + v[7]};
         if (xf) { *(f32x4*)(xf + off) = a; *(f32x4*)(xf + off + 8) = b; }
         if (ssq) { u32x2 w0; w0.x = pk2(a.x, a.y); w0.y = pk2(a.z, a.w); u32x2 w1; w1.x = pk2(b.x, b.y); w1.y = pk2(b.z, b.w); *(u32x2*)(xb + off) = w0; *(u32x2*)(xb + off + 8) = w1; }
@@ -1091,35 +1250,40 @@
     if (n == 0) return;
     (void)eidx;
     LAS unsigned char* wl = c.lds + c.wave * 512;
+    LAS unsigned* wr = (LAS unsigned*)(c.lds + 4096 + c.wave * 4096);
 #define TOK(k) (t_first + (k) * t_step)
+#define WS_(k) (wr + (((k) & 7) << 7))
 #define GV_RT(k, E0, E1) do { const unsigned o_ = (unsigned)TOK(k) * 128u + (unsigned)lane; E0 = ewb[o_]; E1 = ewb[o_ + 64u]; } while (0)
     const unsigned* ewb = (const unsigned*)wbuf;
-    unsigned r00, r01, rx0, rx1, ry0, ry1, rz0, rz1;
-    GV_RT(0, r00, r01); GV_RT(1, rx0, rx1); GV_RT(2, ry0, ry1); GV_RT(3, rz0, rz1);
-    float is0 = gm_prep(r00, r01, wl + 0, lane), is1 = gm_prep(rx0, rx1, wl + 128, lane);
+#pragma unroll
+    for (int k = 0; k < 6; ++k) { unsigned a_, b_; GV_RT(k, a_, b_); WS_(k)[lane] = a_; WS_(k)[64 + lane] = b_; }
+    float is0 = gm_prep(WS_(0)[lane], WS_(0)[64 + lane], wl + 0, lane), is1 = gm_prep(WS_(1)[lane], WS_(1)[64 + lane], wl + 128, lane);
     GmHalf U0, U1, U2, U3;
-    gm_issue(U0, lane, q, r00, vb, emask); gm_issue(U1, lane, q, r01, vb, emask); gm_issue(U2, lane, q, rx0, vb, emask);
+    gm_issue(U0, lane, q, WS_(0), vb, emask); __builtin_amdgcn_sched_barrier(0); gm_issue(U1, lane, q, WS_(0) + 64, vb, emask); __builtin_amdgcn_sched_barrier(0);
+    gm_issue(U2, lane, q, WS_(1), vb, emask); __builtin_amdgcn_sched_barrier(0);
     for (int i = 0; i < n; i += 2) {
-        unsigned rn0, rn1;
-        GV_RT(i + 4, rn0, rn1);
-        const float is2 = gm_prep(ry0, ry1, wl + 128 * ((i + 2) & 3), lane);
+        unsigned n6a, n6b, n7a, n7b;
+        GV_RT(i + 6, n6a, n6b); GV_RT(i + 7, n7a, n7b);
+        u32x2 xa0, xc0; gm_xload(xa0, xc0, lane, q, TOK(i), xb);
+        const float is2 = gm_prep(WS_(i + 2)[lane], WS_(i + 2)[64 + lane], wl + 128 * ((i + 2) & 3), lane);
         f32x4 alo = {0.f, 0.f, 0.f, 0.f}, ahi = {0.f, 0.f, 0.f, 0.f};
-        gm_issue(U3, lane, q, rx1, vb, emask);
+        gm_issue(U3, lane, q, WS_(i + 1) + 64, vb, emask);
         gm_accum(U0, wl + 128 * (i & 3), lane, alo, ahi);
-        gm_issue(U0, lane, q, ry0, vb, emask);
+        gm_issue(U0, lane, q, WS_(i + 2), vb, emask);
         gm_accum(U1, wl + 128 * (i & 3) + 64, lane, alo, ahi);
-        gm_store(alo, ahi, is0, lane, q, TOK(i), xb, xf, ssq);
-        gm_issue(U1, lane, q, ry1, vb, emask);
-        unsigned rm0, rm1;
-        GV_RT(i + 5, rm0, rm1);
-        const float is3 = gm_prep(rz0, rz1, wl + 128 * ((i + 3) & 3), lane);
+        gm_store(alo, ahi, is0, lane, q, TOK(i), xb, xf, ssq, xa0, xc0);
+        u32x2 xa1, xc1; gm_xload(xa1, xc1, lane, q, TOK(i + 1), xb);
+        gm_issue(U1, lane, q, WS_(i + 2) + 64, vb, emask);
+        const float is3 = gm_prep(WS_(i + 3)[lane], WS_(i + 3)[64 + lane], wl + 128 * ((i + 3) & 3), lane);
         alo = (f32x4){0.f, 0.f, 0.f, 0.f}; ahi = (f32x4){0.f, 0.f, 0.f, 0.f};
         gm_accum(U2, wl + 128 * ((i + 1) & 3), lane, alo, ahi);
-        gm_issue(U2, lane, q, rz0, vb, emask);
+        gm_issue(U2, lane, q, WS_(i + 3), vb, emask);
         gm_accum(U3, wl + 128 * ((i + 1) & 3) + 64, lane, alo, ahi);
-        if (i + 1 < n) gm_store(alo, ahi, is1, lane, q, TOK(i + 1), xb, xf, ssq);
-        rx1 = rz1; ry0 = rn0; ry1 = rn1; rz0 = rm0; rz1 = rm1; is0 = is2; is1 = is3;
-    }
+        if (i + 1 < n) gm_store(alo, ahi, is1, lane, q, TOK(i + 1), xb, xf, ssq, xa1, xc1);
+        WS_(i + 6)[lane] = n6a; WS_(i + 6)[64 + lane] = n6b; WS_(i + 7)[lane] = n7a; WS_(i + 7)[64 + lane] = n7b;
+        is0 = is2; is1 = is3;
+    }
+#undef WS_
 #undef GV_RT
 #undef TOK
 }
@@ -1375,6 +1539,25 @@
         const int st_ = (ph == 0) ? 20 : ((ph == NPHASES - 1) ? 21 : (ph - 1) % STEPS_PER_LAYER);
         if (rep && (st_ != PROBE_STEP || (PROBE_PARITY >= 0 && st_ < 20 && (((ph - 1) / STEPS_PER_LAYER) & 1) != PROBE_PARITY))) continue;
         if (pc > 2 * ph_lo) {
+            const int lbar = (ph - 1) / STEPS_PER_LAYER, tlay = (st_ == 0) ? lbar : lbar + 1, sslot = (st_ == 0) ? 4 : (st_ == 6 ? 3 : st_ - 2);
+            const bool cshadow = CONV_SHADOW && CONV_SITE == 1 && !rep && st_ < 20 && st_ != 5 && st_ != 1 && ph > 1 && c0.G == 256 && tlay >= 1 && tlay < DEPTH;
+            if ((W_PREFETCH && st_ == 5 && !rep && w_stash_ok(c0)) || cshadow) {
+                asm volatile("s_waitcnt vmcnt(0)" ::: "memory");
+                __syncthreads();
+                if (threadIdx.x == 0) xcd_barrier_thread0(bar);
+                { Ctx cb = c0; int zb = 0; asm volatile("" : "+s"(cb.wave), "+s"(cb.vcu), "+s"(zb));
+                  cb.lane = (int)__builtin_amdgcn_mbcnt_hi(~0u, __builtin_amdgcn_mbcnt_lo(~0u, (unsigned)zb)); cb.tid = cb.wave * 64 + cb.lane;
+                  unsigned char* wsb_ = (unsigned char*)inp(cb, 24);
+                  if (st_ == 5) {
+                      w_prefetch(cb, (const int*)(wsb_ + WS_EIDX), (const float*)(wsb_ + WS_GATE), (const float*)(wsb_ + WS_SCL) + (size_t)lbar * PEER_E, (const float*)(wsb_ + WS_SCL) + (size_t)(DEPTH + lbar) * PEER_E,
+                                 (const float*)(wsb_ + WS_SSQ) + (size_t)T * 8 * (DEPTH + 1) + (size_t)lbar * T * 16);
+                  } else if (cb.wave != 0) {
+                      const int r0 = 2 * PEER_E - 1 - ((sslot * 7 + (cb.wave - 1)) * cb.G + cb.vcu);
+                      if (r0 >= SHADOW_RR) { TabRow Ra; int ln = cb.lane; asm volatile("" : "+v"(ln));
+                          tabrow_load(Ra, ln, tlay, r0, inp(cb, 21), inp(cb, 22)); tabrow_finish(Ra, ln, tlay, r0, (const f32x4*)(inp(cb, 2) + (size_t)tlay * D), wsb_); }
+                  } }
+                __syncthreads();
+            } else
             xcd_barrier(bar);
             if (PROBE_STEP == 30) { xcd_barrier(bar); xcd_barrier(bar); xcd_barrier(bar); }
             if (!vid_done) {
@@ -1407,7 +1590,7 @@
 #define SSQA(l_) ((float*)(ws + WS_SSQ) + (size_t)(l_) * T * 8)
 #define SSQB(l_) ((float*)(ws + WS_SSQ) + (size_t)5 * T * 8 + (size_t)(l_) * T * 16)
         if (ph == 0) phase_prologue(c, ws);
-        else if (ph == NPHASES - 1) phase_final(c, xres, inp(c, 3), (float*)inp(c, 23));
+        else if (ph == NPHASES - 1) phase_final(c, hb, inp(c, 3), (float*)inp(c, 23));
         else {
             const int l = (ph - 1) / STEPS_PER_LAYER, st = (ph - 1) % STEPS_PER_LAYER, i = l >> 1; const bool odd = l & 1;
             switch (st) {
@@ -1417,8 +1600,11 @@
                        pg8::gemm_phase<pg8::EpiOdd, pg8::StaticOrder, true, true>(c.lds, g, S, E, c.tid); } } break;
             case 1:
                 if (!odd) {
+                    if (c.vcu & 1) conv_items(c, c.vcu, c.G, glu, inp(c, 6) + (size_t)i * 31 * 512, inp(c, 7) + i * 512, inp(c, 8) + i * 512, inp(c, 9) + i * 512, ycat);
+                    if (c.vcu & 1) { if (TABLES0_IN_MIXER && l == 0 && !rep) conv_rows(c, 0, c.vcu * NWAVES + c.wave, c.G * NWAVES, 2 * PEER_E, inp(c, 21), inp(c, 22), inp(c, 2), ws); }
                     for (int it = c.vcu; it < 512; it += c.G) attn_item<true>(c, it, qb, kb, vt, ycat, 512, inp(c, 10) + i * 8);
-                    for (int it = c.vcu; it < 512; it += c.G) conv_item(c, it, glu, inp(c, 6) + (size_t)i * 31 * 512, inp(c, 7) + i * 512, inp(c, 8) + i * 512, inp(c, 9) + i * 512, ycat);
+                    if (!(c.vcu & 1)) { if (TABLES0_IN_MIXER && l == 0 && !rep) conv_rows(c, 0, c.vcu * NWAVES + c.wave, c.G * NWAVES, 2 * PEER_E, inp(c, 21), inp(c, 22), inp(c, 2), ws); }
+                    if (!(c.vcu & 1)) conv_items(c, c.vcu, c.G, glu, inp(c, 6) + (size_t)i * 31 * 512, inp(c, 7) + i * 512, inp(c, 8) + i * 512, inp(c, 9) + i * 512, ycat);
                 } else {
                     attn_body::attn_phase_dense((char*)lds_raw, (const __hip_bfloat16*)qb, (const __hip_bfloat16*)kb, (const __hip_bfloat16*)vt, (__hip_bfloat16*)ycat, c.vcu, c.G, c.tid);
                     for (int it = c.vcu; it < 512; it += c.G) sgu_item(c, it, inp(c, 17) + (size_t)i * 4 * 128 * 128, inp(c, 18) + i * 512, vn, (const float*)(ws + WS_LNP), inp(c, 15) + i * 512, inp(c, 16) + i * 512, glu, ycat);
@@ -1426,24 +1612,46 @@
                 break;
             case 2: { pg8::Gemm g{ycat, (const bf16*)(ws + WS_WOUT) + (size_t)l * D * D, T, D, D}; pg8::StaticOrder S; S.init(T, D, c.G, (int)blockIdx.x);
                 if (rep) { pg8::EpiF32 E{z, D, nullptr}; pg8::gemm_phase<pg8::EpiF32, pg8::StaticOrder, true, true>(c.lds, g, S, E, c.tid); }
-                else { pg8::EpiRes E{D, hb, SSQB(l), ws + WS_X8}; pg8::gemm_phase<pg8::EpiRes, pg8::StaticOrder, false, true>(c.lds, g, S, E, c.tid); } } break;
+                else { pg8::EpiRes E{D, hb, SSQB(l), ws + WS_X8}; pg8::gemm_phase<pg8::EpiRes, pg8::StaticOrder, true, true>(c.lds, g, S, E, c.tid); } } break;
             case 3: { pg8::Gemm g{hb, (const bf16*)(ws + WS_WQ) + (size_t)l * D * D, T, D, D}; pg8::StaticOrder S; S.init(T, D, c.G, (int)blockIdx.x); pg8::EpiBf16Scale E{qp, D, SSQB(l)};
                 pg8::gemm_phase<pg8::EpiBf16Scale, pg8::StaticOrder, true, true>(c.lds, g, S, E, c.tid);
                 pg8::Unit u;
-                for (int ui = 0; S.next(ui, u); ++ui) {
-                    const bf16* skl = (const bf16*)(ws + WS_SK) + (size_t)l * 16 * 128 * 64;
-                    __syncthreads();
-#pragma unroll
-                    for (int i2 = 0; i2 < 8; ++i2) { const int idx = c.tid + NT * i2, row = idx >> 3, ch = idx & 7;
-                        *(LAS u32x4*)(c.lds + row * 144 + ch * 16) = *(const u32x4*)(skl + (size_t)(2 * u.pn) * 2 * 128 * 64 + (size_t)row * 64 + ch * 8); }
-                    __syncthreads();
-                    for (int hh = 0; hh < 2; ++hh) route_item(c, u.pm * 8 + 2 * u.pn + hh, qp, skl, eidx, gate, false, hh * 256 * 144);
-                } } break;
+                const bool shad = CONV_SHADOW && c.G == 256;
+                RConv rc{(CONV_SITE == 1 && !rep) ? l + 1 : DEPTH, c.vcu * NWAVES + c.wave, c.G * NWAVES, inp(c, 21), inp(c, 22), (const LAS f32x4*)(c.lds + RC_GAIN_OFF), ws, shad ? SHADOW_RR : 2 * PEER_E};
+                const bf16* skl = (const bf16*)(ws + WS_SK) + (size_t)l * 16 * 128 * 64;
+#define ROUTE_STAGE() do { typedef float f32x2v __attribute__((ext_vector_type(2))); u32x4 skr_[8]; f32x2v gnr_;     \
+                    { const int cld = rc.cl < DEPTH ? rc.cl : DEPTH - 1; gnr_ = *(const f32x2v*)(inp(c, 2) + (size_t)cld * D + c.tid * 2); } \
+                    _Pragma("unroll") for (int i2 = 0; i2 < 8; ++i2) { const int idx = c.tid + NT * i2, row = idx >> 3, ch = idx & 7; \
+                        skr_[i2] = *(const u32x4*)(skl + (size_t)(2 * u.pn) * 2 * 128 * 64 + (size_t)row * 64 + ch * 8); } \
+                    __syncthreads();    \
+                    *(LAS f32x2v*)(c.lds + RC_GAIN_OFF + c.tid * 8) = gnr_; \
+                    _Pragma("unroll") for (int i2 = 0; i2 < 8; ++i2) { const int idx = c.tid + NT * i2, row = idx >> 3, ch = idx & 7;     \
+                        *(LAS u32x4*)(c.lds + row * 144 + ch * 16) = skr_[i2]; } \
+                    __syncthreads(); } while (0)
+                if (rc.cl < DEPTH) {
+                    TabRow R0, R1;
+                    tabrow_load(R0, c.lane, rc.cl, rc.cr, rc.usrc, rc.vsrc); tabrow_load(R1, c.lane, rc.cl, rc.cr + rc.ngw, rc.usrc, rc.vsrc);
+                    if (shad) { for (int ui = 0; S.next(ui, u); ++ui) { ROUTE_STAGE();
+                        route_item<8>(c, u.pm * 8 + 2 * u.pn, qp, skl, eidx, gate, false, 0, rc, R0, R1); route_item<4>(c, u.pm * 8 + 2 * u.pn + 1, qp, skl, eidx, gate, false, 256 * 144, rc, R0, R1); } }
+                    else { for (int ui = 0; S.next(ui, u); ++ui) { ROUTE_STAGE();
+                        for (int hh = 0; hh < 2; ++hh) route_item<8>(c, u.pm * 8 + 2 * u.pn + hh, qp, skl, eidx, gate, false, hh * 256 * 144, rc, R0, R1); } }
+                    while (rc.cr < rc.hi) { rconv_slot(rc, R0, c.lane); rconv_slot(rc, R1, c.lane); }
+                } else {
+                    TabRow R0, R1;
+                    for (int ui = 0; S.next(ui, u); ++ui) { ROUTE_STAGE();
+                        for (int hh = 0; hh < 2; ++hh) route_item<0>(c, u.pm * 8 + 2 * u.pn + hh, qp, skl, eidx, gate, false, hh * 256 * 144, rc, R0, R1); }
+                }
+#undef ROUTE_STAGE
+                } break;
             case 4: { const int lg = __builtin_ctz(c.G) - 3, nq = 1 << lg, q = c.vid >> lg, rq = c.vid & (nq - 1);
-                gu_wave(c, q, rq * NWAVES + c.wave, nq * NWAVES, ws + WS_X8, eidx, ws + WS_UB + (size_t)l * PEER_E * D, (bf16*)z, DEPTH, inp(c, 21), inp(c, 22), inp(c, 2), ws); } break;
-            case 5: phase_w(c, (const bf16*)z, eidx, gate, (const float*)(ws + WS_SCL) + (size_t)l * PEER_E, (const float*)(ws + WS_SCL) + (size_t)(DEPTH + l) * PEER_E, SSQB(l), (float*)(ws + WS_WB), rep ? DEPTH : l + 1, inp(c, 21), inp(c, 22), inp(c, 2), ws); break;
+                const int cl = (CONV_SITE == 2 && !rep) ? l + 1 : DEPTH;
+                if (cl < DEPTH) { typedef float f32x2v __attribute__((ext_vector_type(2)));
+                    *(LAS f32x2v*)(c.lds + c.tid * 8) = *(const f32x2v*)(inp(c, 2) + (size_t)cl * D + c.tid * 2); __syncthreads();
+                    gu_wave<true>(c, q, rq * NWAVES + c.wave, nq * NWAVES, ws + WS_X8, eidx, ws + WS_UB + (size_t)l * PEER_E * D, (bf16*)z, cl, inp(c, 21), inp(c, 22), (const LAS f32x4*)c.lds, ws); }
+                else gu_wave<false>(c, q, rq * NWAVES + c.wave, nq * NWAVES, ws + WS_X8, eidx, ws + WS_UB + (size_t)l * PEER_E * D, (bf16*)z, DEPTH, inp(c, 21), inp(c, 22), (const LAS f32x4*)c.lds, ws); } break;
+            case 5: phase_w(c, (const bf16*)z, eidx, gate, (const float*)(ws + WS_SCL) + (size_t)l * PEER_E, (const float*)(ws + WS_SCL) + (size_t)(DEPTH + l) * PEER_E, SSQB(l), (float*)(ws + WS_WB), (CONV_SITE == 0 && !rep) ? l + 1 : DEPTH, inp(c, 21), inp(c, 22), inp(c, 2), ws, W_PREFETCH && w_stash_ok(c)); break;
             case 6: { const int lg = __builtin_ctz(c.G) - 3, nq = 1 << lg, q = c.vid >> lg, rq = c.vid & (nq - 1);
-                gv_wave(c, q, rq * NWAVES + c.wave, nq * NWAVES, eidx, (const float*)(ws + WS_WB), ws + WS_VB + (size_t)l * PEER_E * D, rep ? PROBE_EMASK : -1, hb, (!rep && l == DEPTH - 1) ? xres : nullptr, rep ? nullptr : SSQA(l + 1)); } break;
+                gv_wave(c, q, rq * NWAVES + c.wave, nq * NWAVES, eidx, (const float*)(ws + WS_WB), ws + WS_VB + (size_t)l * PEER_E * D, rep ? PROBE_EMASK : -1, hb, nullptr, rep ? nullptr : SSQA(l + 1)); } break;
             }
         }
     }
```

Result: faster. 2.386 ms (-5.7%).
